# Performance work log

Hardware: AMD Instinct MI355X
Metric: run time of the kernel (lower is better)

## Reference

```python
"""One inference step (prompt group + sample group) of a hybrid autoregressive decoder.

Per layer (sandwich RMSNorm, parallel branches merged by learned sigmoid gates):
  u = RMSNorm(x)
  [ret q | ret k | ret v | ret gate | mla q-latent | mla kv-latent | mla rope key | mem q | 3 branch gates] = u @ w_in
  A = retention with per-head decay gamma_h = 1 - 2^(-5-h), chunkwise recurrent form, per-head RMS norm,
      swish output gate, then w_ret_o (to D_MODEL)
  B = multi-head latent attention: RMSNorm'd q / kv latents, per-head no-rope part from the latent,
      one shared rotary key, softmax over the causal past, then w_mla_o (to D_MODEL)
  C = cross-attention (4 heads) into 256 memory tokens, then w_x_o (to D_MODEL)
  h = x + RMSNorm((sig(gA)*A + sig(gB)*B + sig(gC)*C) @ w_out)
  y = h + RMSNorm(SwiGLU(RMSNorm(h)))

Inputs:
  x_prompt (BATCH, SEQ, D_MODEL), positions 0..SEQ-1
  x_sample (DEC_BATCH, DEC_SEQ, D_MODEL), positions PAST_LEN..PAST_LEN+DEC_SEQ-1
  mem_prompt (BATCH, N_MEM, D_MODEL)
  cache_ckv (DEPTH, N_POOL, PAGE_SIZE, MLA_KV_LORA)   paged normalised kv latents
  cache_kpe (DEPTH, N_POOL, PAGE_SIZE, MLA_D_ROPE)    paged rotary keys
  page_table (DEC_BATCH, PAST_LEN // PAGE_SIZE) int32
  state_ret (DEPTH, DEC_BATCH, RET_HEADS, RET_DK, RET_DV) retention state after position PAST_LEN-1
  cache_mem_k, cache_mem_v (DEPTH, DEC_BATCH, N_MEM, X_HEADS, X_HD)
  followed by the weights (leading DEPTH axis).

Returns the tuple:
  y_prompt          (BATCH, SEQ, D_MODEL)
  y_sample          (DEC_BATCH, DEC_SEQ, D_MODEL)
  new_ckv_prompt    (DEPTH, BATCH, SEQ, MLA_KV_LORA)
  new_kpe_prompt    (DEPTH, BATCH, SEQ, MLA_D_ROPE)
  new_ckv_sample    (DEPTH, DEC_BATCH, DEC_SEQ, MLA_KV_LORA)   rows for positions PAST_LEN..
  new_kpe_sample    (DEPTH, DEC_BATCH, DEC_SEQ, MLA_D_ROPE)
  new_ret_prompt    (DEPTH, BATCH, RET_HEADS, RET_DK, RET_DV)
  new_ret_sample    (DEPTH, DEC_BATCH, RET_HEADS, RET_DK, RET_DV)
  new_mem_k_prompt  (DEPTH, BATCH, N_MEM, X_HEADS, X_HD)
  new_mem_v_prompt  (DEPTH, BATCH, N_MEM, X_HEADS, X_HD)
"""
import functools
import jax, jax.numpy as jnp
from jax import lax

D_MODEL = 1024
BATCH = 8
SEQ = 2048
DEPTH = 1
DEC_BATCH = 128
DEC_SEQ = 4
PAST_LEN = 8192
PAGE_SIZE = 128

RET_HEADS = 4
RET_DK = 128
RET_DV = 256
RET_CHUNK = 128
MLA_HEADS = 8
MLA_Q_LORA = 384
MLA_KV_LORA = 256
MLA_D_NOPE = 128
MLA_D_ROPE = 64
MLA_D_V = 128
MLA_Q_BLOCK = 128
N_MEM = 256
X_HEADS = 4
X_HD = 64
N_BRANCH = 3
D_FF = -(-8 * D_MODEL // (3 * 256)) * 256
ROPE_BASE = 10000.0
RMS_EPS = 1e-6
IN_SIZES = (RET_HEADS * RET_DK, RET_HEADS * RET_DK, RET_HEADS * RET_DV, RET_HEADS * RET_DV,
            MLA_Q_LORA, MLA_KV_LORA, MLA_D_ROPE, X_HEADS * X_HD, N_BRANCH * D_MODEL)
D_IN = (2 * RET_HEADS * RET_DK + 2 * RET_HEADS * RET_DV + MLA_Q_LORA + MLA_KV_LORA
        + MLA_D_ROPE + X_HEADS * X_HD + N_BRANCH * D_MODEL)


def rms_norm(x, g):
    xf = x.astype(jnp.float32)
    y = xf * lax.rsqrt(jnp.mean(xf * xf, axis=-1, keepdims=True) + RMS_EPS)
    return (y * g.astype(jnp.float32)).astype(x.dtype)


def rope(x, pos):
    half = x.shape[-1] // 2
    inv = ROPE_BASE ** (-jnp.arange(half, dtype=jnp.float32) / half)
    ang = pos.astype(jnp.float32)[:, None] * inv[None, :]
    cos, sin = jnp.cos(ang)[:, None, :], jnp.sin(ang)[:, None, :]
    xf = x.astype(jnp.float32)
    x1, x2 = xf[..., :half], xf[..., half:]
    return jnp.concatenate([x1 * cos - x2 * sin, x1 * sin + x2 * cos], axis=-1).astype(x.dtype)


def split_cols(z):
    out, off = [], 0
    for n in IN_SIZES:
        out.append(z[..., off:off + n])
        off += n
    return out


def ret_log_gamma():
    return jnp.log1p(-jnp.exp2(-5.0 - jnp.arange(RET_HEADS, dtype=jnp.float32)))


def retention_chunk(q, k, v, s):
    L = q.shape[2]
    lg = ret_log_gamma()
    i = jnp.arange(L, dtype=jnp.float32)
    diff = i[:, None] - i[None, :]
    decay = jnp.where(diff[None] >= 0, jnp.exp(jnp.maximum(diff, 0.0)[None] * lg[:, None, None]), 0.0)
    q_dec = jnp.exp((i[None, :] + 1.0) * lg[:, None])
    k_dec = jnp.exp((L - 1.0 - i[None, :]) * lg[:, None])
    inner = jnp.einsum('bhid,bhjd->bhij', q, k) * decay
    o = (jnp.einsum('bhij,bhje->bhie', inner, v)
         + jnp.einsum('bhid,bhde->bhie', q * q_dec[None, :, :, None], s))
    s_new = (s * jnp.exp(L * lg)[None, :, None, None]
             + jnp.einsum('bhjd,bhje->bhde', k * k_dec[None, :, :, None], v))
    return o, s_new


def retention_prompt(q, k, v):
    b, S = q.shape[:2]
    nc = S // RET_CHUNK

    def to_chunks(t):
        return t.reshape(b, nc, RET_CHUNK, RET_HEADS, t.shape[-1]).transpose(1, 0, 3, 2, 4)

    def step(s, xs):
        qc, kc, vc = xs
        o, s = retention_chunk(qc, kc, vc, s)
        return s, o

    s0 = jnp.zeros((b, RET_HEADS, RET_DK, RET_DV), jnp.float32)
    s_fin, o = lax.scan(step, s0, (to_chunks(q), to_chunks(k), to_chunks(v)))
    o = o.transpose(1, 0, 3, 2, 4).reshape(b, S, RET_HEADS, RET_DV)
    return o, s_fin


def retention_sample(q, k, v, s0):
    tr = lambda t: t.transpose(0, 2, 1, 3)
    o, s = retention_chunk(tr(q), tr(k), tr(v), s0)
    return tr(o), s


def mla_prompt_attend(q_lat, q_pe, ckv, kpe):
    b, S = q_lat.shape[:2]
    nb = S // MLA_Q_BLOCK
    scale = (MLA_D_NOPE + MLA_D_ROPE) ** -0.5
    kpos = jnp.arange(S)

    def blk(xs):
        ql, qp, start = xs
        s = jnp.einsum('bqhl,bkl->bhqk', ql, ckv) + jnp.einsum('bqhr,bkr->bhqk', qp, kpe)
        qpos = start + jnp.arange(MLA_Q_BLOCK)
        mask = kpos[None, :] <= qpos[:, None]
        s = jnp.where(mask, s.astype(jnp.float32) * scale, -jnp.inf)
        p = jax.nn.softmax(s, axis=-1).astype(ckv.dtype)
        return jnp.einsum('bhqk,bkl->bqhl', p, ckv)

    def to_blocks(t):
        return t.reshape(b, nb, MLA_Q_BLOCK, *t.shape[2:]).swapaxes(0, 1)

    o = lax.map(blk, (to_blocks(q_lat), to_blocks(q_pe), jnp.arange(nb) * MLA_Q_BLOCK))
    return o.swapaxes(0, 1).reshape(b, S, MLA_HEADS, MLA_KV_LORA)


def mla_sample_attend(q_lat, q_pe, ckv_new, kpe_new, ckv_past, kpe_past):
    T = q_lat.shape[1]
    P = ckv_past.shape[1]
    scale = (MLA_D_NOPE + MLA_D_ROPE) ** -0.5
    s_past = (jnp.einsum('bqhl,bkl->bhqk', q_lat, ckv_past)
              + jnp.einsum('bqhr,bkr->bhqk', q_pe, kpe_past)).astype(jnp.float32) * scale
    s_new = (jnp.einsum('bqhl,bkl->bhqk', q_lat, ckv_new)
             + jnp.einsum('bqhr,bkr->bhqk', q_pe, kpe_new)).astype(jnp.float32) * scale
    causal = jnp.arange(T)[None, :] <= jnp.arange(T)[:, None]
    s_new = jnp.where(causal, s_new, -jnp.inf)
    p = jax.nn.softmax(jnp.concatenate([s_past, s_new], axis=-1), axis=-1)
    p_past = p[..., :P].astype(ckv_past.dtype)
    p_new = p[..., P:].astype(ckv_new.dtype)
    return (jnp.einsum('bhqk,bkl->bqhl', p_past, ckv_past)
            + jnp.einsum('bhqk,bkl->bqhl', p_new, ckv_new))


def mem_kv(mem, p):
    b, m, _ = mem.shape
    mn = rms_norm(mem, p['norm_mem'])
    k = (mn @ p['w_mem_k']).reshape(b, m, X_HEADS, X_HD)
    v = (mn @ p['w_mem_v']).reshape(b, m, X_HEADS, X_HD)
    return k, v


def mem_attend(q, mk, mv):
    s = jnp.einsum('bshd,bmhd->bhsm', q, mk).astype(jnp.float32) * (X_HD ** -0.5)
    p = jax.nn.softmax(s, axis=-1).astype(mv.dtype)
    return jnp.einsum('bhsm,bmhd->bshd', p, mv)


def decoder_layer(x, pos, mem_k, mem_v, p, ret_fn, mla_fn):
    b, s, _ = x.shape
    u = rms_norm(x, p['norm_mix_pre'])
    rq, rk, rv, rg, cq, ckv, kpe, xq, gates = split_cols(u @ p['w_in'])

    rq = rope(rq.reshape(b, s, RET_HEADS, RET_DK), pos).astype(jnp.float32)
    rk = rope(rk.reshape(b, s, RET_HEADS, RET_DK), pos).astype(jnp.float32) * (RET_DK ** -0.5)
    rv = rv.reshape(b, s, RET_HEADS, RET_DV).astype(jnp.float32)
    o_ret, ret_state = ret_fn(rq, rk, rv)
    o_ret = o_ret * lax.rsqrt(jnp.mean(o_ret * o_ret, axis=-1, keepdims=True) + RMS_EPS)
    o_ret = (jax.nn.silu(rg.astype(jnp.float32)) * o_ret.reshape(b, s, RET_HEADS * RET_DV)).astype(x.dtype)
    a_ret = o_ret @ p['w_ret_o']

    cq = rms_norm(cq, p['norm_q_lat'])
    q = (cq @ p['w_uq']).reshape(b, s, MLA_HEADS, MLA_D_NOPE + MLA_D_ROPE)
    q_nope, q_pe = q[..., :MLA_D_NOPE], rope(q[..., MLA_D_NOPE:], pos)
    q_lat = jnp.einsum('bshd,hld->bshl', q_nope, p['w_uk'])
    ckv = rms_norm(ckv, p['norm_kv_lat'])
    kpe = rope(kpe[:, :, None, :], pos)[:, :, 0, :]
    o_lat = mla_fn(q_lat, q_pe, ckv, kpe)
    o_mla = jnp.einsum('bshl,hld->bshd', o_lat, p['w_uv']).reshape(b, s, MLA_HEADS * MLA_D_V)
    a_mla = o_mla @ p['w_mla_o']

    o_x = mem_attend(xq.reshape(b, s, X_HEADS, X_HD), mem_k, mem_v).reshape(b, s, X_HEADS * X_HD)
    a_x = o_x @ p['w_x_o']

    g = jax.nn.sigmoid(gates.astype(jnp.float32)).reshape(b, s, N_BRANCH, D_MODEL)
    mixed = (g[:, :, 0] * a_ret + g[:, :, 1] * a_mla + g[:, :, 2] * a_x).astype(x.dtype)
    h = x + rms_norm(mixed @ p['w_out'], p['norm_mix_post'])
    f = rms_norm(h, p['norm_ffn_pre'])
    f = (jax.nn.silu(f @ p['w_ffn_gate']) * (f @ p['w_ffn_up'])) @ p['w_ffn_down']
    y = h + rms_norm(f, p['norm_ffn_post'])
    return y, ret_state, ckv, kpe


def setup_inputs(seed: int = 0) -> dict:
    key = jax.random.key(seed)
    ks = jax.random.split(key, 32)
    n_pages = PAST_LEN // PAGE_SIZE
    n_used = DEC_BATCH * n_pages
    n_pool = n_used + max(1, n_used // 4)

    def nrm(i, shape, scale=1.0):
        return jax.random.normal(ks[i], shape, jnp.float32) * scale

    def gain(i, n):
        return 1.0 + nrm(i, (DEPTH, n), 0.05)

    page_table = jax.random.permutation(ks[5], n_pool)[:n_used].reshape(DEC_BATCH, n_pages).astype(jnp.int32)
    return {
        'x_prompt': nrm(0, (BATCH, SEQ, D_MODEL)),
        'x_sample': nrm(1, (DEC_BATCH, DEC_SEQ, D_MODEL)),
        'mem_prompt': nrm(2, (BATCH, N_MEM, D_MODEL)),
        'cache_ckv': nrm(3, (DEPTH, n_pool, PAGE_SIZE, MLA_KV_LORA)),
        'cache_kpe': nrm(4, (DEPTH, n_pool, PAGE_SIZE, MLA_D_ROPE)),
        'page_table': page_table,
        'state_ret': nrm(6, (DEPTH, DEC_BATCH, RET_HEADS, RET_DK, RET_DV), 0.5),
        'cache_mem_k': nrm(7, (DEPTH, DEC_BATCH, N_MEM, X_HEADS, X_HD)),
        'cache_mem_v': nrm(8, (DEPTH, DEC_BATCH, N_MEM, X_HEADS, X_HD)),
        'norm_mix_pre': gain(9, D_MODEL),
        'norm_mix_post': gain(10, D_MODEL),
        'norm_ffn_pre': gain(11, D_MODEL),
        'norm_ffn_post': gain(12, D_MODEL),
        'norm_mem': gain(13, D_MODEL),
        'norm_q_lat': gain(14, MLA_Q_LORA),
        'norm_kv_lat': gain(15, MLA_KV_LORA),
        'w_in': nrm(16, (DEPTH, D_MODEL, D_IN), D_MODEL ** -0.5),
        'w_uq': nrm(17, (DEPTH, MLA_Q_LORA, MLA_HEADS * (MLA_D_NOPE + MLA_D_ROPE)), MLA_Q_LORA ** -0.5),
        'w_uk': nrm(18, (DEPTH, MLA_HEADS, MLA_KV_LORA, MLA_D_NOPE), MLA_KV_LORA ** -0.5),
        'w_uv': nrm(19, (DEPTH, MLA_HEADS, MLA_KV_LORA, MLA_D_V), MLA_KV_LORA ** -0.5),
        'w_mem_k': nrm(20, (DEPTH, D_MODEL, X_HEADS * X_HD), D_MODEL ** -0.5),
        'w_mem_v': nrm(21, (DEPTH, D_MODEL, X_HEADS * X_HD), D_MODEL ** -0.5),
        'w_ret_o': nrm(22, (DEPTH, RET_HEADS * RET_DV, D_MODEL), (RET_HEADS * RET_DV) ** -0.5),
        'w_mla_o': nrm(23, (DEPTH, MLA_HEADS * MLA_D_V, D_MODEL), (MLA_HEADS * MLA_D_V) ** -0.5),
        'w_x_o': nrm(24, (DEPTH, X_HEADS * X_HD, D_MODEL), (X_HEADS * X_HD) ** -0.5),
        'w_out': nrm(25, (DEPTH, D_MODEL, D_MODEL), D_MODEL ** -0.5),
        'w_ffn_gate': nrm(26, (DEPTH, D_MODEL, D_FF), D_MODEL ** -0.5),
        'w_ffn_up': nrm(27, (DEPTH, D_MODEL, D_FF), D_MODEL ** -0.5),
        'w_ffn_down': nrm(28, (DEPTH, D_FF, D_MODEL), D_FF ** -0.5),
    }


def reference(x_prompt, x_sample, mem_prompt, cache_ckv, cache_kpe, page_table, state_ret,
              cache_mem_k, cache_mem_v, norm_mix_pre, norm_mix_post, norm_ffn_pre, norm_ffn_post,
              norm_mem, norm_q_lat, norm_kv_lat, w_in, w_uq, w_uk, w_uv, w_mem_k, w_mem_v,
              w_ret_o, w_mla_o, w_x_o, w_out, w_ffn_gate, w_ffn_up, w_ffn_down):
    db = x_sample.shape[0]
    past_len = page_table.shape[1] * cache_ckv.shape[2]
    pos_p = jnp.arange(x_prompt.shape[1])
    pos_s = past_len + jnp.arange(x_sample.shape[1])

    y_prompt, y_sample = x_prompt, x_sample
    ckv_p_l, kpe_p_l, ckv_s_l, kpe_s_l = [], [], [], []
    ret_p_l, ret_s_l, mk_p_l, mv_p_l = [], [], [], []
    for l in range(DEPTH):
        p = dict(norm_mix_pre=norm_mix_pre[l], norm_mix_post=norm_mix_post[l],
                 norm_ffn_pre=norm_ffn_pre[l], norm_ffn_post=norm_ffn_post[l],
                 norm_mem=norm_mem[l], norm_q_lat=norm_q_lat[l], norm_kv_lat=norm_kv_lat[l],
                 w_in=w_in[l], w_uq=w_uq[l], w_uk=w_uk[l], w_uv=w_uv[l],
                 w_mem_k=w_mem_k[l], w_mem_v=w_mem_v[l], w_ret_o=w_ret_o[l],
                 w_mla_o=w_mla_o[l], w_x_o=w_x_o[l], w_out=w_out[l],
                 w_ffn_gate=w_ffn_gate[l], w_ffn_up=w_ffn_up[l], w_ffn_down=w_ffn_down[l])

        mk_p, mv_p = mem_kv(mem_prompt, p)
        y_prompt, ret_p, ckv_p, kpe_p = decoder_layer(
            y_prompt, pos_p, mk_p, mv_p, p, retention_prompt, mla_prompt_attend)

        ckv_past = cache_ckv[l][page_table].reshape(db, past_len, MLA_KV_LORA)
        kpe_past = cache_kpe[l][page_table].reshape(db, past_len, MLA_D_ROPE)
        ret_fn = functools.partial(retention_sample, s0=state_ret[l].astype(jnp.float32))
        mla_fn = functools.partial(mla_sample_attend, ckv_past=ckv_past, kpe_past=kpe_past)
        y_sample, ret_s, ckv_s, kpe_s = decoder_layer(
            y_sample, pos_s, cache_mem_k[l], cache_mem_v[l], p, ret_fn, mla_fn)

        ckv_p_l.append(ckv_p)
        kpe_p_l.append(kpe_p)
        ckv_s_l.append(ckv_s)
        kpe_s_l.append(kpe_s)
        ret_p_l.append(ret_p.astype(x_prompt.dtype))
        ret_s_l.append(ret_s.astype(state_ret.dtype))
        mk_p_l.append(mk_p)
        mv_p_l.append(mv_p)

    new_ckv_prompt = jnp.stack(ckv_p_l)
    new_kpe_prompt = jnp.stack(kpe_p_l)
    new_ckv_sample = jnp.stack(ckv_s_l)
    new_kpe_sample = jnp.stack(kpe_s_l)
    new_ret_prompt = jnp.stack(ret_p_l)
    new_ret_sample = jnp.stack(ret_s_l)
    new_mem_k_prompt = jnp.stack(mk_p_l)
    new_mem_v_prompt = jnp.stack(mv_p_l)
    return (y_prompt, y_sample, new_ckv_prompt, new_kpe_prompt, new_ckv_sample, new_kpe_sample,
            new_ret_prompt, new_ret_sample, new_mem_k_prompt, new_mem_v_prompt)
```

## Files before the change

### kernel.hip

```cpp
#include <hip/hip_runtime.h>
#include <cstdio>
#include <cstdint>

#ifndef PROBE_DUP
#define PROBE_DUP -1
#endif
#ifndef PROBE_SUB
#define PROBE_SUB 0xff
#endif
#ifndef MK_ONE_LAUNCH
#define MK_ONE_LAUNCH 1
#endif

#define LAS __attribute__((address_space(3)))
#define GAS __attribute__((address_space(1)))
#define DI __device__ __forceinline__
typedef float f32x4 __attribute__((ext_vector_type(4)));
typedef __bf16 bf16x2_t __attribute__((ext_vector_type(2)));
typedef float f32x2_t __attribute__((ext_vector_type(2)));
DI unsigned cvtpk(float lo, float hi) { f32x2_t v = {lo, hi}; bf16x2_t b = __builtin_convertvector(v, bf16x2_t); return __builtin_bit_cast(unsigned, b); }

namespace {
constexpr int DM = 1024, NB = 8, SEQ = 2048, NP = NB * SEQ, DB = 128, DS = 4, NS = DB * DS, NT = NP + NS;
constexpr int PAST = 8192, PAGE = 128, NPAGES = PAST / PAGE;
constexpr int RH = 4, RDK = 128, RDV = 256;
constexpr int MH = 8, QL = 384, KVL = 256, DNOPE = 128, DROPE = 64, DVH = 128, DQH = DNOPE + DROPE;
constexpr int NMEM = 256, XH = 4, XHD = 64;
constexpr int DFF = 2816, DIN = 7104, ZLD = 7168;
constexpr int C_RQ = 0, C_RK = 512, C_RV = 1024, C_RG = 2048, C_CQ = 3072, C_CKV = 3456, C_KPE = 3712, C_XQ = 3776, C_G = 4032;
constexpr float EPS = 1e-6f;
constexpr int NPOS = SEQ + DS;
constexpr int NTHREADS = 512, NWAVES = 8;
constexpr int LDS_BYTES = 147456;
constexpr int MISC_OFF = 147456 - 256;

constexpr size_t O_YP = 0, O_YS = O_YP + (size_t)NP * DM, O_CKVP = O_YS + (size_t)NS * DM, O_KPEP = O_CKVP + (size_t)NP * KVL,
                 O_CKVS = O_KPEP + (size_t)NP * DROPE, O_KPES = O_CKVS + (size_t)NS * KVL, O_RETP = O_KPES + (size_t)NS * DROPE,
                 O_RETS = O_RETP + (size_t)NB * RH * RDK * RDV, O_MKP = O_RETS + (size_t)DB * RH * RDK * RDV, O_MVP = O_MKP + (size_t)NB * NMEM * 256,
                 O_END = O_MVP + (size_t)NB * NMEM * 256;

constexpr size_t al256(size_t x) { return (x + 255) & ~(size_t)255; }
constexpr size_t WS_CTL = 0, CTL_BYTES = 1u << 20;
constexpr size_t WS_COSA = WS_CTL + CTL_BYTES;
constexpr size_t WS_SINA = WS_COSA + al256((size_t)NPOS * 64 * 4);
constexpr size_t WS_COSB = WS_SINA + al256((size_t)NPOS * 64 * 4);
constexpr size_t WS_SINB = WS_COSB + al256((size_t)NPOS * 32 * 4);
constexpr size_t WS_U = WS_SINB + al256((size_t)NPOS * 32 * 4);
constexpr size_t WS_MN = WS_U + (size_t)NT * DM * 4;
constexpr size_t WS_Z = WS_MN + (size_t)NB * NMEM * DM * 4;
constexpr size_t WS_RQ = WS_Z + (size_t)NT * ZLD * 4;
constexpr size_t WS_RK = WS_RQ + (size_t)NT * 512 * 4;
constexpr size_t WS_CQN = WS_RK + (size_t)NT * 512 * 4;
constexpr size_t WS_CKVN = WS_CQN + (size_t)NT * QL * 4;
constexpr size_t WS_KPER = WS_CKVN + (size_t)NT * KVL * 4;
constexpr size_t WS_Q = WS_KPER + (size_t)NT * DROPE * 4;
constexpr size_t WS_QLAT = WS_Q + (size_t)NT * 1536 * 4;
constexpr size_t WS_QPE = WS_QLAT + (size_t)NT * 2048 * 4;
constexpr size_t WS_ORET = WS_QPE + (size_t)NT * 512 * 4;
constexpr size_t WS_OLAT = WS_ORET + (size_t)NT * 1024 * 4;
constexpr size_t WS_OX = WS_OLAT + (size_t)NT * 2048 * 4;
constexpr size_t WS_OMLA = WS_OX + (size_t)NT * 256 * 4;
constexpr size_t WS_ORETN = WS_OMLA + (size_t)NT * 1024 * 4;
constexpr size_t WS_ARET = WS_ORETN + (size_t)NT * 1024 * 4;
constexpr size_t WS_AMLA = WS_ARET + (size_t)NT * 1024 * 4;
constexpr size_t WS_AX = WS_AMLA + (size_t)NT * 1024 * 4;
constexpr size_t WS_MIX = WS_AX + (size_t)NT * 1024 * 4;
constexpr size_t WS_HP = WS_MIX + (size_t)NT * 1024 * 4;
constexpr size_t WS_H = WS_HP + (size_t)NT * 1024 * 4;
constexpr size_t WS_F = WS_H + (size_t)NT * 1024 * 4;
constexpr size_t WS_GG = WS_F + (size_t)NT * 1024 * 4;
constexpr size_t WS_UP = WS_GG + (size_t)NT * DFF * 4;
constexpr size_t WS_ACT = WS_UP + (size_t)NT * DFF * 4;
constexpr size_t WS_FO = WS_ACT + (size_t)NT * DFF * 4;
constexpr size_t WS_F32_END = WS_FO + (size_t)NT * 1024 * 4;
constexpr size_t WS_WIN_T = al256(WS_F32_END);
constexpr size_t WS_WMKV_T = WS_WIN_T + (size_t)ZLD * 1024 * 2;
constexpr size_t WS_WUQ_T = WS_WMKV_T + (size_t)512 * 1024 * 2;
constexpr size_t WS_WRO_T = WS_WUQ_T + (size_t)1536 * 384 * 2;
constexpr size_t WS_WMO_T = WS_WRO_T + (size_t)1024 * 1024 * 2;
constexpr size_t WS_WXO_T = WS_WMO_T + (size_t)1024 * 1024 * 2;
constexpr size_t WS_WO_T = WS_WXO_T + (size_t)1024 * 256 * 2;
constexpr size_t WS_WGU_T = WS_WO_T + (size_t)1024 * 1024 * 2;
constexpr size_t WS_WD_T = WS_WGU_T + (size_t)5632 * 1024 * 2;
constexpr size_t WS_UB = WS_WD_T + (size_t)1024 * 2816 * 2;
constexpr size_t WS_MNB = WS_UB + (size_t)NT * 1024 * 2;
constexpr size_t WS_CQNB = WS_MNB + (size_t)2048 * 1024 * 2;
constexpr size_t WS_ORETNB = WS_CQNB + (size_t)NT * 384 * 2;
constexpr size_t WS_OMLAB = WS_ORETNB + (size_t)NT * 1024 * 2;
constexpr size_t WS_OXB = WS_OMLAB + (size_t)NT * 1024 * 2;
constexpr size_t WS_MIXB = WS_OXB + (size_t)NT * 256 * 2;
constexpr size_t WS_FB = WS_MIXB + (size_t)NT * 1024 * 2;
constexpr size_t WS_ACTB = WS_FB + (size_t)NT * 1024 * 2;
constexpr size_t WS_WUK_T = WS_ACTB + (size_t)NT * 2816 * 2;
constexpr size_t WS_WUV_T = WS_WUK_T + (size_t)1024 * 256 * 2;
constexpr size_t WS_CKVNB = WS_WUV_T + (size_t)1024 * 256 * 2;
constexpr size_t WS_KPERB = WS_CKVNB + (size_t)NT * 256 * 2;
constexpr size_t WS_XQB = WS_KPERB + (size_t)NT * 64 * 2;
constexpr size_t WS_MKB = WS_XQB + (size_t)NT * 256 * 2;
constexpr size_t WS_MVT = WS_MKB + (size_t)2048 * 256 * 2;
constexpr size_t WS_KN = WS_MVT + (size_t)2048 * 256 * 2;
constexpr size_t WS_VT = WS_KN + (size_t)NP * 1024 * 2;
constexpr size_t WS_QB = WS_VT + (size_t)NP * 1024 * 2;
constexpr size_t WS_RQT = WS_QB + (size_t)NT * 1536 * 2;
constexpr size_t WS_RKT = WS_RQT + (size_t)NP * 512 * 2;
constexpr size_t WS_RKTT = WS_RKT + (size_t)NP * 512 * 2;
constexpr size_t WS_RVT = WS_RKTT + (size_t)NP * 512 * 2;
constexpr size_t WS_UT = WS_RVT + (size_t)NT * 1024 * 2;
constexpr size_t WS_SPT = WS_UT + (size_t)512 * 32768 * 4;
constexpr size_t WS_QLATB = WS_SPT + (size_t)512 * 32768 * 2;
constexpr size_t WS_PO = WS_QLATB + (size_t)NS * 2048 * 2;
constexpr size_t WS_PML = WS_PO + (size_t)DB * 2 * 32 * 256 * 4;
constexpr size_t WS_PART = al256(WS_PML + (size_t)DB * 2 * 32 * 2 * 4);
constexpr size_t WS_QPEB_ = WS_PART + (size_t)11 * 512 * 1024 * 4;
constexpr size_t WS_QPEB = al256(WS_QPEB_ + 0 * WS_PML + (size_t)DB * 2 * 32 * 2 * 4);
constexpr size_t WS_SGB = WS_QPEB + (size_t)NT * 512 * 2;
constexpr size_t WS_SRGB = WS_SGB + (size_t)NT * 3072 * 2;
constexpr size_t WS_T0B = WS_SRGB + (size_t)NT * 1024 * 2;
constexpr size_t WS_T1B = WS_T0B + (size_t)NT * 1024 * 2;
constexpr size_t WS_WUKB = WS_T1B + (size_t)NT * 1024 * 2;
constexpr size_t WS_END = WS_WUKB + (size_t)8 * 256 * 128 * 2;

static_assert(WS_OMLAB == WS_ORETNB + (size_t)NT * 1024 * 2 && WS_OXB == WS_OMLAB + (size_t)NT * 1024 * 2 && WS_MIXB == WS_OXB + (size_t)NT * 256 * 2, "CATb = [o_ret_n | o_mla | o_x] rows of 2304");
static_assert(WS_WMO_T == WS_WRO_T + (size_t)1024 * 1024 * 2 && WS_WXO_T == WS_WMO_T + (size_t)1024 * 1024 * 2 && WS_WO_T == WS_WXO_T + (size_t)1024 * 256 * 2, "WcatT = [w_ret_o | w_mla_o | w_x_o]^T rows of 2304");
constexpr int CATLD = 2304;
constexpr int CW_BAR = 4096;

#define XB_TMO      128
#define XB_XCNT(j)  (256  + 64 * (j))
#define XB_XSUB(j)  (1280 + 64 * (j))
#define XB_XGEN(j)  (2304 + 64 * (j))
#define XB_TOP      3328
#define XB_TOPGEN   3392
#define XCD_BAR_WORDS 3456
#define XB_SPIN_CAP (1u << 25)

DI unsigned xb_ld(unsigned* p)              { return __hip_atomic_load(p, __ATOMIC_RELAXED, __HIP_MEMORY_SCOPE_AGENT); }
DI unsigned xb_add(unsigned* p, unsigned v) { return __hip_atomic_fetch_add(p, v, __ATOMIC_RELAXED, __HIP_MEMORY_SCOPE_AGENT); }
DI unsigned xb_xcc_id() { return (unsigned)__builtin_amdgcn_s_getreg((3 << 11) | 20) & 0xFu; }
#define XB_SPIN(cond, bar) do { unsigned _sp = 0; while (cond) { __builtin_amdgcn_s_sleep(1); \
    if ((++_sp & 255u) == 0u) { if (xb_ld(&(bar)[XB_TMO])) break; if (_sp > XB_SPIN_CAP) { atomicAdd(&(bar)[XB_TMO], 1u); break; } } } } while (0)

struct XcdBarrier { unsigned* bar; unsigned x; volatile LAS unsigned* st; };

DI XcdBarrier xcd_barrier_post(unsigned* bar, volatile LAS unsigned* st) {
    XcdBarrier b; b.bar = bar; b.x = xb_xcc_id(); b.st = st;
    if (threadIdx.x == 0) (void)xb_add(&bar[XB_XCNT(b.x)], 1u);
    return b;
}
DI void xcd_barrier_complete(unsigned* bar, unsigned x, unsigned& nloc, unsigned& nx) {
    const unsigned G = gridDim.x * gridDim.y * gridDim.z;
    unsigned sum, cnt, mine, sp = 0u;
    for (;;) {
        sum = 0u; cnt = 0u; mine = 0u;
#pragma unroll
        for (unsigned j = 0; j < 16; ++j) { const unsigned c = xb_ld(&bar[XB_XCNT(j)]); sum += c; cnt += (c > 0u) ? 1u : 0u; mine = (j == x) ? c : mine; }
        if (sum == G) break;
        __builtin_amdgcn_s_sleep(1);
        if ((++sp & 255u) == 0u) { if (xb_ld(&bar[XB_TMO])) break; if (sp > XB_SPIN_CAP) { atomicAdd(&bar[XB_TMO], 1u); break; } }
    }
    nloc = mine > 0u ? mine : 1u; nx = cnt > 0u ? cnt : 1u;
}
DI void xcd_barrier(const XcdBarrier& b) {
    asm volatile("s_waitcnt vmcnt(0)" ::: "memory");
    __syncthreads();
    if (threadIdx.x == 0) {
        unsigned* bar = b.bar;
        __builtin_amdgcn_s_waitcnt(0);
        unsigned nloc = b.st[0], nx = b.st[1];
        if (nloc == 0u) { xcd_barrier_complete(bar, b.x, nloc, nx); b.st[0] = nloc; b.st[1] = nx; }
        const unsigned old = xb_add(&bar[XB_XSUB(b.x)], 1u);
        const unsigned gen = old / nloc;
        if (old + 1u == (gen + 1u) * nloc) {
            __builtin_amdgcn_fence(__ATOMIC_RELEASE, "agent");
            asm volatile("s_waitcnt vmcnt(0)" ::: "memory");
            const unsigned og = xb_add(&bar[XB_TOP], 1u);
            const unsigned tg = og / nx;
            if (og + 1u == (tg + 1u) * nx) xb_add(&bar[XB_TOPGEN], 1u);
            else XB_SPIN(xb_ld(&bar[XB_TOPGEN]) == tg, bar);
            __builtin_amdgcn_fence(__ATOMIC_ACQUIRE, "agent");
            xb_add(&bar[XB_XGEN(b.x)], 1u);
            asm volatile("s_waitcnt vmcnt(0)" ::: "memory");
        } else {
            XB_SPIN(xb_ld(&bar[XB_XGEN(b.x)]) == gen, bar);
            __builtin_amdgcn_fence(__ATOMIC_ACQUIRE, "agent");
            asm volatile("s_waitcnt vmcnt(0)" ::: "memory");
        }
    }
    __syncthreads();
}

DI float wave_sum(float v) {
#pragma unroll
    for (int o = 1; o < 64; o <<= 1) v += __shfl_xor(v, o);
    return v;
}
DI float wave_max(float v) {
#pragma unroll
    for (int o = 1; o < 64; o <<= 1) v = fmaxf(v, __shfl_xor(v, o));
    return v;
}
DI float sigmoidf_(float x) { return 1.f / (1.f + expf(-x)); }
DI float siluf_(float x) { return x / (1.f + expf(-x)); }
DI f32x4 bf4_to_f32(unsigned lo, unsigned hi) { return (f32x4){__builtin_bit_cast(float, lo << 16), __builtin_bit_cast(float, lo & 0xffff0000u), __builtin_bit_cast(float, hi << 16), __builtin_bit_cast(float, hi & 0xffff0000u)}; }
DI int pos_index(int row) { return row < NP ? (row & (SEQ - 1)) : SEQ + ((row - NP) & (DS - 1)); }
DI float lg_gamma(int h) { return h == 0 ? -0.03174869831458027f : h == 1 ? -0.015748356968139112f : h == 2 ? -0.007843177461025892f : -0.003913899321136329f; }


namespace pg8 {
typedef unsigned short bf16_t;
typedef short bf16x8 __attribute__((ext_vector_type(8)));
typedef unsigned u32x4 __attribute__((ext_vector_type(4)));
typedef unsigned u32x2 __attribute__((ext_vector_type(2)));
constexpr int BM = 256, BK = 64, HALF = 128, HTB = HALF * BK * 2, STAGE_BYTES = 8 * HTB, NXCD = 8, WGM = 8;
__host__ __device__ __forceinline__ int lds_byte(int r, int c) { const int st = (r >> 4) * 2 + (c >> 5), rr = r & 15, cc = c & 31, ob = rr * 64 + cc * 2; return st * 1024 + (ob ^ (((ob >> 9) & 1) << 5)); }
__host__ __device__ __forceinline__ void stage_rc(int b, int& R, int& C) { const int st = b / 1024, sb = b % 1024, swz = sb ^ (((sb >> 9) & 1) << 5); R = (st >> 1) * 16 + swz / 64; C = (st & 1) * 32 + (swz % 64) / 2; }
__host__ __device__ __forceinline__ int perm32(int rho) { const int n = rho >> 4, i = rho & 15; return 8 * (i >> 2) + 4 * n + (i & 3); }
struct Unit { int pm, pn, ks; };
struct Gemm { const bf16_t* A; const bf16_t* Bt; int M, N, K, lda, ldb, ksl; };
struct StaticOrder {
    int nM, nN, nwg, G, c;
    __host__ __device__ void init(int M, int N, int G_, int c_) { nM = M / BM; nN = N / BM; nwg = nM * nN; G = G_; c = c_; }
    __host__ __device__ bool next(int i, Unit& u) const {
        const long L = (long)i * G + c; if (L >= nwg) return false;
        int wgid = (int)L; { const int q = nwg / NXCD, r = nwg % NXCD, xcd = wgid % NXCD, off = wgid / NXCD; wgid = (xcd < r ? xcd * (q + 1) : r * (q + 1) + (xcd - r) * q) + off; }
        const int nig = WGM * nN, gid = wgid / nig, fm = gid * WGM, gsz = (nM - fm) < WGM ? (nM - fm) : WGM;
        u.pm = fm + ((wgid % nig) % gsz); u.pn = (wgid % nig) / gsz; u.ks = 0; return true;
    }
    __device__ __forceinline__ void a_ready(const Unit&) const {}
    __device__ __forceinline__ void done(const Unit&) const {}
};
__device__ __forceinline__ unsigned cvt_pk_bf16(float lo, float hi) { return cvtpk(lo, hi); }
struct SplitOrder {
    int KS, c;
    __host__ __device__ bool next(int i, Unit& u) const { if (i != 0 || c >= 8 * KS) return false; const int tile = c / KS; u.ks = c % KS; u.pm = 64 + (tile >> 2); u.pn = tile & 3; return true; }
    __device__ __forceinline__ void a_ready(const Unit&) const {}
    __device__ __forceinline__ void done(const Unit&) const {}
};
struct EpiPart {
    static constexpr bool PERM = false, AFTER_DRAIN = false, HAS_MID = false;
    float* C;
    __device__ __forceinline__ void operator()(const f32x4 (&acc)[2][2][4][2], const Unit& u, int wr, int wc, int fr, int fq) const {
        const int row0 = (u.pm - 64) * BM + wr * 64 + fr, col0 = u.pn * BM + wc * 32 + 4 * fq; float* base = C + (size_t)u.ks * (512 * 1024);
#pragma unroll
        for (int ai = 0; ai < 2; ++ai)
#pragma unroll
            for (int m = 0; m < 4; ++m) { float* rowp = base + (size_t)(row0 + ai * HALF + m * 16) * 1024 + col0;
#pragma unroll
                for (int bj = 0; bj < 2; ++bj)
#pragma unroll
                    for (int n = 0; n < 2; ++n) *(f32x4*)(rowp + bj * HALF + n * 16) = acc[ai][bj][m][n]; }
    }
};
struct P1Order {
    StaticOrder so;
    __host__ __device__ void init(int G_, int c_) { so.init(64 * 256, 24 * 256, G_, c_); }
    __host__ __device__ bool next(int i, Unit& u) const {
        const long L = (long)i * so.G + so.c;
        if (L < 1536) { so.next(i, u); if (u.pn >= 4) u.pn += 4; return true; }
        u.ks = 0;
        if (L < 1536 + 56) { const int idx = (int)L - 1536; u.pm = 64 + idx / 28; u.pn = idx % 28; return true; }
        if (L < 1536 + 56 + 16) { const int idx = (int)L - 1592; u.pm = 66 + idx / 2; u.pn = 28 + idx % 2; return true; }
        return false;
    }
    __device__ __forceinline__ void a_ready(const Unit&) const {}
    __device__ __forceinline__ void done(const Unit&) const {}
};
struct EpiP1 {
    static constexpr bool PERM = true, AFTER_DRAIN = false, HAS_MID = false;
    bf16_t* Zp; int ldz; float* mk; float* mv; bf16_t* srg; bf16_t* sg; int c_rg, c_g;
    __device__ __forceinline__ void operator()(const f32x4 (&acc)[2][2][4][2], const Unit& u, int wr, int wc, int fr, int fq) const {
        if (u.pm >= 66) {
            float* base = (u.pn == 28) ? mk : mv; const int row0 = (u.pm - 66) * BM + wr * 64 + fr, col0 = wc * 32 + 8 * fq;
#pragma unroll
            for (int ai = 0; ai < 2; ++ai)
#pragma unroll
                for (int m = 0; m < 4; ++m) { float* rowp = base + (size_t)(row0 + ai * HALF + m * 16) * 256 + col0;
#pragma unroll
                    for (int bj = 0; bj < 2; ++bj) { *(f32x4*)(rowp + bj * HALF) = acc[ai][bj][m][0]; *(f32x4*)(rowp + bj * HALF + 4) = acc[ai][bj][m][1]; } }
            return;
        }
        const int row0 = u.pm * BM + wr * 64 + fr, col0 = u.pn * BM + wc * 32 + 8 * fq;
#pragma unroll
        for (int bj = 0; bj < 2; ++bj) { const int c = col0 + bj * HALF;
            if (c >= c_g + 3072) continue;
            const int kind = c >= c_g ? 2 : (c >= c_rg && c < c_rg + 1024) ? 1 : 0;
            bf16_t* dst = kind == 2 ? sg + (c - c_g) : kind == 1 ? srg + (c - c_rg) : Zp + c; const int ld = kind == 2 ? 3072 : kind == 1 ? 1024 : ldz;
#pragma unroll
            for (int ai = 0; ai < 2; ++ai)
#pragma unroll
                for (int m = 0; m < 4; ++m) { f32x4 v0 = acc[ai][bj][m][0], v1 = acc[ai][bj][m][1];
                    if (kind) {
#pragma unroll
                        for (int e = 0; e < 4; ++e) { const float s0 = 1.f / (1.f + __expf(-v0[e])), s1 = 1.f / (1.f + __expf(-v1[e])); v0[e] = kind == 2 ? s0 : v0[e] * s0; v1[e] = kind == 2 ? s1 : v1[e] * s1; } }
                    u32x4 w; w.x = cvt_pk_bf16(v0[0], v0[1]); w.y = cvt_pk_bf16(v0[2], v0[3]); w.z = cvt_pk_bf16(v1[0], v1[1]); w.w = cvt_pk_bf16(v1[2], v1[3]);
                    *(u32x4*)(dst + (size_t)(row0 + ai * HALF + m * 16) * ld) = w; } }
    }
};
struct EpiF32S {
    static constexpr bool PERM = false, AFTER_DRAIN = false, HAS_MID = false;
    float* C; int ldc; int split_tiles; size_t split_stride;
    __device__ __forceinline__ void operator()(const f32x4 (&acc)[2][2][4][2], const Unit& u, int wr, int wc, int fr, int fq) const {
        int pn = u.pn; float* base = C; if (split_tiles) { const int t = pn / split_tiles; base += (size_t)t * split_stride; pn -= t * split_tiles; }
        const int row0 = u.pm * BM + wr * 64 + fr, col0 = pn * BM + wc * 32 + 4 * fq;
#pragma unroll
        for (int ai = 0; ai < 2; ++ai)
#pragma unroll
            for (int m = 0; m < 4; ++m) { float* rowp = base + (size_t)(row0 + ai * HALF + m * 16) * ldc + col0;
#pragma unroll
                for (int bj = 0; bj < 2; ++bj)
#pragma unroll
                    for (int n = 0; n < 2; ++n) *(f32x4*)(rowp + bj * HALF + n * 16) = acc[ai][bj][m][n]; }
    }
};
struct EpiBf16S {
    static constexpr bool PERM = true, AFTER_DRAIN = false, HAS_MID = false;
    bf16_t* O; int ldc;
    __device__ __forceinline__ void operator()(const f32x4 (&acc)[2][2][4][2], const Unit& u, int wr, int wc, int fr, int fq) const {
        const int row0 = u.pm * BM + wr * 64 + fr, col0 = u.pn * BM + wc * 32 + 8 * fq;
#pragma unroll
        for (int ai = 0; ai < 2; ++ai)
#pragma unroll
            for (int m = 0; m < 4; ++m) { bf16_t* rowp = O + (size_t)(row0 + ai * HALF + m * 16) * ldc + col0;
#pragma unroll
                for (int bj = 0; bj < 2; ++bj) { const f32x4 v0 = acc[ai][bj][m][0], v1 = acc[ai][bj][m][1];
                    u32x4 w; w.x = cvt_pk_bf16(v0[0], v0[1]); w.y = cvt_pk_bf16(v0[2], v0[3]); w.z = cvt_pk_bf16(v1[0], v1[1]); w.w = cvt_pk_bf16(v1[2], v1[3]);
                    *(u32x4*)(rowp + bj * HALF) = w; } }
    }
};
struct EpiSwiGLU {
    static constexpr bool PERM = true, AFTER_DRAIN = false, HAS_MID = false;
    bf16_t* O; int ldc;
    __device__ __forceinline__ void operator()(const f32x4 (&acc)[2][2][4][2], const Unit& u, int wr, int wc, int fr, int fq) const {
        const int row0 = u.pm * BM + wr * 64 + fr, col0 = u.pn * (BM / 2) + wc * 16 + 4 * fq;
#pragma unroll
        for (int ai = 0; ai < 2; ++ai)
#pragma unroll
            for (int m = 0; m < 4; ++m) { bf16_t* rowp = O + (size_t)(row0 + ai * HALF + m * 16) * ldc + col0;
#pragma unroll
                for (int bj = 0; bj < 2; ++bj) { const f32x4 v0 = acc[ai][bj][m][0], v1 = acc[ai][bj][m][1];
                    const float a0 = v0[0] / (1.f + __expf(-v0[0])) * v0[1], a1 = v0[2] / (1.f + __expf(-v0[2])) * v0[3];
                    const float a2 = v1[0] / (1.f + __expf(-v1[0])) * v1[1], a3 = v1[2] / (1.f + __expf(-v1[2])) * v1[3];
                    u32x2 w; w.x = cvt_pk_bf16(a0, a1); w.y = cvt_pk_bf16(a2, a3);
                    *(u32x2*)(rowp + bj * (HALF / 2)) = w; } }
    }
};
template <int MODE  > struct EpiGate {
    static constexpr bool PERM = true, AFTER_DRAIN = false, HAS_MID = false;
    const bf16_t* sg; const bf16_t* tin; bf16_t* tout; int ldc;
    __device__ __forceinline__ void operator()(const f32x4 (&acc)[2][2][4][2], const Unit& u, int wr, int wc, int fr, int fq) const {
        const int row0 = u.pm * BM + wr * 64 + fr, col0 = u.pn * BM + wc * 32 + 8 * fq;
#pragma unroll
        for (int ai = 0; ai < 2; ++ai)
#pragma unroll
            for (int m = 0; m < 4; ++m) { const size_t r = (size_t)(row0 + ai * HALF + m * 16);
#pragma unroll
                for (int bj = 0; bj < 2; ++bj) { const int c = col0 + bj * HALF;
                    const u32x4 gq = *(const u32x4*)(sg + r * 3072 + c); u32x4 tq = {0u, 0u, 0u, 0u}; if (MODE >= 1) tq = *(const u32x4*)(tin + r * ldc + c);
                    const f32x4 v0 = acc[ai][bj][m][0], v1 = acc[ai][bj][m][1]; u32x4 w;
#define EG_ONE(dst, x0, x1, gw_, tw_) { float a_ = (x0) * __builtin_bit_cast(float, (gw_) << 16), b_ = (x1) * __builtin_bit_cast(float, (gw_) & 0xffff0000u); \
                        if (MODE >= 1) { a_ += __builtin_bit_cast(float, (tw_) << 16); b_ += __builtin_bit_cast(float, (tw_) & 0xffff0000u); } dst = cvt_pk_bf16(a_, b_); }
                    EG_ONE(w.x, v0[0], v0[1], gq.x, tq.x) EG_ONE(w.y, v0[2], v0[3], gq.y, tq.y) EG_ONE(w.z, v1[0], v1[1], gq.z, tq.z) EG_ONE(w.w, v1[2], v1[3], gq.w, tq.w)
#undef EG_ONE
                    *(u32x4*)(tout + r * ldc + c) = w; } }
    }
};
struct EpiGate3 {
    static constexpr bool PERM = true, AFTER_DRAIN = false, HAS_MID = true;
    const bf16_t* sg; bf16_t* out; int ldc; int t1, t2;
    __device__ __forceinline__ void mid(f32x4 (&acc)[2][2][4][2], const Unit& u, int wr, int wc, int fr, int fq, int seam) const {
        int row0 = u.pm * BM + wr * 64 + fr, col0 = u.pn * BM + wc * 32 + 8 * fq;
        asm volatile("" : "+v"(row0), "+v"(col0));
#pragma unroll
        for (int ai = 0; ai < 2; ++ai)
#pragma unroll
            for (int m = 0; m < 4; ++m) { const bf16_t* gp = sg + (size_t)(row0 + ai * HALF + m * 16) * 3072 + seam * 1024 + col0;
#pragma unroll
                for (int bj = 0; bj < 2; ++bj) { const u32x4 ga = *(const u32x4*)(gp + bj * HALF), gb = *(const u32x4*)(gp + 1024 + bj * HALF);
#define EG3_R(a_, b_, hi_) (fmaxf(__builtin_bit_cast(float, (hi_) ? ((a_) & 0xffff0000u) : ((a_) << 16)), 1e-30f) * __builtin_amdgcn_rcpf(fmaxf(__builtin_bit_cast(float, (hi_) ? ((b_) & 0xffff0000u) : ((b_) << 16)), 1e-30f)))
                    acc[ai][bj][m][0][0] *= EG3_R(ga.x, gb.x, 0); acc[ai][bj][m][0][1] *= EG3_R(ga.x, gb.x, 1); acc[ai][bj][m][0][2] *= EG3_R(ga.y, gb.y, 0); acc[ai][bj][m][0][3] *= EG3_R(ga.y, gb.y, 1);
                    acc[ai][bj][m][1][0] *= EG3_R(ga.z, gb.z, 0); acc[ai][bj][m][1][1] *= EG3_R(ga.z, gb.z, 1); acc[ai][bj][m][1][2] *= EG3_R(ga.w, gb.w, 0); acc[ai][bj][m][1][3] *= EG3_R(ga.w, gb.w, 1);
#undef EG3_R
                } }
    }
    __device__ __forceinline__ void operator()(const f32x4 (&acc)[2][2][4][2], const Unit& u, int wr, int wc, int fr, int fq) const {
        const int row0 = u.pm * BM + wr * 64 + fr, col0 = u.pn * BM + wc * 32 + 8 * fq;
#pragma unroll
        for (int ai = 0; ai < 2; ++ai)
#pragma unroll
            for (int m = 0; m < 4; ++m) { const size_t r = (size_t)(row0 + ai * HALF + m * 16);
#pragma unroll
                for (int bj = 0; bj < 2; ++bj) { const int c = col0 + bj * HALF;
                    const u32x4 gq = *(const u32x4*)(sg + r * 3072 + 2048 + c); const f32x4 v0 = acc[ai][bj][m][0], v1 = acc[ai][bj][m][1]; u32x4 w;
#define EG3_G(g_, hi_) fmaxf(__builtin_bit_cast(float, (hi_) ? ((g_) & 0xffff0000u) : ((g_) << 16)), 1e-30f)
                    w.x = cvt_pk_bf16(v0[0] * EG3_G(gq.x, 0), v0[1] * EG3_G(gq.x, 1)); w.y = cvt_pk_bf16(v0[2] * EG3_G(gq.y, 0), v0[3] * EG3_G(gq.y, 1));
                    w.z = cvt_pk_bf16(v1[0] * EG3_G(gq.z, 0), v1[1] * EG3_G(gq.z, 1)); w.w = cvt_pk_bf16(v1[2] * EG3_G(gq.w, 0), v1[3] * EG3_G(gq.w, 1));
#undef EG3_G
                    *(u32x4*)(out + r * ldc + c) = w; } }
    }
};
template <class Epi, class Sched, bool ALIGN_EPI = false, bool SP2 = false>
__device__ __forceinline__ void gemm_phase(LAS unsigned char* lds, const Gemm g, const Sched& S, const Epi& E) {
    int tid_ = threadIdx.x; asm volatile("" : "+v"(tid_));
    const int tid = tid_, wid = __builtin_amdgcn_readfirstlane(tid >> 6), lane = tid & 63, wr = wid >> 2, wc = wid & 3, fr = lane & 15, fq = lane >> 4;
    const int K = g.K, nt = K / BK;
    unsigned voffA[2], voffB[2];
#pragma unroll
    for (int i = 0; i < 2; ++i) { int R, C; stage_rc(tid * 16 + i * 8192, R, C); const int Rb = Epi::PERM ? ((R & ~31) + perm32(R & 31)) : R;
        voffA[i] = (unsigned)(R * g.lda + C) * 2u; voffB[i] = (unsigned)(Rb * g.ldb + C) * 2u; }
    const size_t kstep = (size_t)(BK * 2);
    const size_t hstepA = (size_t)HALF * g.lda * 2, hstepB = (size_t)HALF * g.ldb * 2;
    const size_t tstepA = 2 * hstepA, tstepB = 2 * hstepB;
    const unsigned ldsw = (unsigned)wid * 1024u;
    const int aoff = lds_byte(wr * 64 + fr, fq * 8), boff = lds_byte(wc * 32 + fr, fq * 8);
#define PG8_SA(b, h) (((b) * 2 + (h)) * HTB)
#define PG8_SB(b, h) ((4 + (b) * 2 + (h)) * HTB)
#define PG8_STAGE(bufoff, gbase, voff) do { _Pragma("unroll") for (int _i = 0; _i < 2; ++_i) \
        __builtin_amdgcn_global_load_lds((const unsigned*)((const char*)(gbase) + (voff)[_i]), (LAS unsigned*)(lds + (bufoff) + ldsw + _i * 8192), 16, 0, 0); } while (0)
#define PG8_LDA(dst, b, h) do { _Pragma("unroll") for (int m = 0; m < 4; ++m) _Pragma("unroll") for (int k = 0; k < 2; ++k) dst[m][k] = *(const LAS bf16x8*)(lds + PG8_SA(b, h) + aoff + m * 2048 + k * 1024); } while (0)
#define PG8_LDB(dst, b, h) do { _Pragma("unroll") for (int n = 0; n < 2; ++n) _Pragma("unroll") for (int k = 0; k < 2; ++k) dst[n][k] = *(const LAS bf16x8*)(lds + PG8_SB(b, h) + boff + n * 2048 + k * 1024); } while (0)
#define PG8_MMA(ai, bj, At, Bt) do { __builtin_amdgcn_s_setprio(1); _Pragma("unroll") for (int m = 0; m < 4; ++m) _Pragma("unroll") for (int n = 0; n < 2; ++n) _Pragma("unroll") for (int k = 0; k < 2; ++k) \
        acc[ai][bj][m][n] = __builtin_amdgcn_mfma_f32_16x16x32_bf16(Bt[n][k], At[m][k], acc[ai][bj][m][n], 0, 0, 0); __builtin_amdgcn_s_setprio(0); } while (0)
#define PG8_WAIT_V(n) asm volatile("s_waitcnt vmcnt(" #n ")" ::: "memory")
#define PG8_WAIT_L(n) asm volatile("s_waitcnt lgkmcnt(" #n ")" ::: "memory")
#define PG8_BAR __builtin_amdgcn_s_barrier()
#define PG8_SCHED __builtin_amdgcn_sched_barrier(0)
    Unit cur, nxt; int ui = 0;
    if (!S.next(0, cur)) return;
    f32x4 acc[2][2][4][2];
#pragma unroll
    for (int a = 0; a < 2; ++a)
#pragma unroll
        for (int b = 0; b < 2; ++b)
#pragma unroll
            for (int m = 0; m < 4; ++m)
#pragma unroll
                for (int n = 0; n < 2; ++n) acc[a][b][m][n] = (f32x4){0.f, 0.f, 0.f, 0.f};
    bf16x8 At[4][2], B0[2][2], B1[2][2];
    const size_t kslb = (size_t)g.ksl * 2;
    const char* cA = (const char*)g.A + (size_t)cur.pm * tstepA + cur.ks * kslb; const char* cB = (const char*)g.Bt + (size_t)cur.pn * tstepB + cur.ks * kslb;
    S.a_ready(cur);
    if constexpr (SP2) {
        PG8_STAGE(PG8_SB(0, 0), cB, voffB); PG8_STAGE(PG8_SB(0, 1), cB + hstepB, voffB); PG8_STAGE(PG8_SA(0, 0), cA, voffA); PG8_STAGE(PG8_SA(0, 1), cA + hstepA, voffA);
        if (wr == 1) PG8_BAR;
        PG8_WAIT_V(2); PG8_BAR;
        PG8_STAGE(PG8_SB(1, 0), cB + kstep, voffB); PG8_STAGE(PG8_SA(1, 0), cA + kstep, voffA); PG8_STAGE(PG8_SB(1, 1), cB + hstepB + kstep, voffB);
        PG8_WAIT_V(6); PG8_BAR;
    } else {
        PG8_STAGE(PG8_SB(0, 0), cB, voffB); PG8_STAGE(PG8_SA(0, 0), cA, voffA); PG8_STAGE(PG8_SB(0, 1), cB + hstepB, voffB); PG8_STAGE(PG8_SA(0, 1), cA + hstepA, voffA);
        if (wr == 1) PG8_BAR;
        PG8_WAIT_V(4); PG8_BAR;
        PG8_STAGE(PG8_SB(1, 0), cB + kstep, voffB); PG8_STAGE(PG8_SA(1, 0), cA + kstep, voffA); PG8_STAGE(PG8_SB(1, 1), cB + hstepB + kstep, voffB);
        PG8_WAIT_V(6); PG8_BAR;
    }
    for (;;) {
        const bool has_next = S.next(ui + 1, nxt);
        const char* nA = has_next ? (const char*)g.A + (size_t)nxt.pm * tstepA + nxt.ks * kslb : cA; const char* nB = has_next ? (const char*)g.Bt + (size_t)nxt.pn * tstepB + nxt.ks * kslb : cB;
#pragma unroll 1
        for (int t = 0; t < nt; t += 2) {
            const bool last = (t == nt - 2);
            const char* a1 = cA + (size_t)(t + 1) * kstep;
            const char* a2 = last ? nA : cA + (size_t)(t + 2) * kstep; const char* b2 = last ? nB : cB + (size_t)(t + 2) * kstep;
            const char* a3 = a2 + kstep; const char* b3 = b2 + kstep;
            if (last && has_next) S.a_ready(nxt);
            if constexpr (Epi::HAS_MID) { if (t == E.t1 || t == E.t2) E.mid(acc, cur, wr, wc, fr, fq, t == E.t1 ? 0 : 1); }
            if constexpr (SP2) {
            PG8_LDB(B0, 0, 0); PG8_LDB(B1, 0, 1); PG8_SCHED; PG8_LDA(At, 0, 0); PG8_STAGE(PG8_SA(1, 1), a1 + hstepA, voffA);
            PG8_WAIT_V(8); PG8_WAIT_L(0); PG8_BAR; PG8_MMA(0, 0, At, B0); PG8_MMA(0, 1, At, B1); PG8_BAR; PG8_SCHED;
            PG8_LDA(At, 0, 1); PG8_STAGE(PG8_SB(0, 0), b2, voffB); PG8_STAGE(PG8_SB(0, 1), b2 + hstepB, voffB); PG8_STAGE(PG8_SA(0, 0), a2, voffA);
            PG8_WAIT_V(8); PG8_WAIT_L(0); PG8_BAR; PG8_MMA(1, 0, At, B0); PG8_MMA(1, 1, At, B1); PG8_BAR; PG8_SCHED;
            PG8_LDB(B0, 1, 0); PG8_LDB(B1, 1, 1); PG8_SCHED; PG8_LDA(At, 1, 0); PG8_STAGE(PG8_SA(0, 1), a2 + hstepA, voffA);
            PG8_WAIT_V(8); PG8_WAIT_L(0); PG8_BAR; PG8_MMA(0, 0, At, B0); PG8_MMA(0, 1, At, B1); PG8_BAR; PG8_SCHED;
            PG8_LDA(At, 1, 1); PG8_STAGE(PG8_SB(1, 0), b3, voffB); PG8_STAGE(PG8_SB(1, 1), b3 + hstepB, voffB); PG8_STAGE(PG8_SA(1, 0), a3, voffA);
            PG8_WAIT_V(8); PG8_WAIT_L(0); PG8_BAR; PG8_MMA(1, 0, At, B0); PG8_MMA(1, 1, At, B1); PG8_BAR; PG8_SCHED;
            } else {
            PG8_LDB(B0, 0, 0); PG8_SCHED; PG8_LDA(At, 0, 0); PG8_STAGE(PG8_SA(1, 1), a1 + hstepA, voffA);
            PG8_WAIT_L(8); PG8_BAR; PG8_WAIT_L(0); PG8_MMA(0, 0, At, B0); PG8_BAR; PG8_SCHED;
            PG8_LDB(B1, 0, 1); PG8_STAGE(PG8_SB(0, 0), b2, voffB);
            PG8_BAR; PG8_WAIT_L(0); PG8_MMA(0, 1, At, B1); PG8_BAR;
            PG8_LDA(At, 0, 1); PG8_STAGE(PG8_SA(0, 0), a2, voffA);
            PG8_BAR; PG8_WAIT_L(0); PG8_MMA(1, 0, At, B0); PG8_BAR; PG8_SCHED;
            PG8_STAGE(PG8_SB(0, 1), b2 + hstepB, voffB);
            PG8_WAIT_V(6); PG8_BAR; PG8_MMA(1, 1, At, B1); PG8_BAR;
            PG8_LDB(B0, 1, 0); PG8_SCHED; PG8_LDA(At, 1, 0); PG8_STAGE(PG8_SA(0, 1), a2 + hstepA, voffA);
            PG8_WAIT_L(8); PG8_BAR; PG8_WAIT_L(0); PG8_MMA(0, 0, At, B0); PG8_BAR; PG8_SCHED;
            PG8_LDB(B1, 1, 1); PG8_STAGE(PG8_SB(1, 0), b3, voffB);
            PG8_BAR; PG8_WAIT_L(0); PG8_MMA(0, 1, At, B1); PG8_BAR;
            PG8_LDA(At, 1, 1); PG8_STAGE(PG8_SA(1, 0), a3, voffA);
            PG8_BAR; PG8_WAIT_L(0); PG8_MMA(1, 0, At, B0); PG8_BAR; PG8_SCHED;
            PG8_STAGE(PG8_SB(1, 1), b3 + hstepB, voffB);
            PG8_WAIT_V(6); PG8_BAR; PG8_MMA(1, 1, At, B1); PG8_BAR;
            }
        }
        if constexpr (ALIGN_EPI) { if (wr == 0) PG8_BAR; }
        if constexpr (!Epi::AFTER_DRAIN) { E(acc, cur, wr, wc, fr, fq); S.done(cur); }
        if (!has_next) break;
#pragma unroll
        for (int a = 0; a < 2; ++a)
#pragma unroll
            for (int b = 0; b < 2; ++b)
#pragma unroll
                for (int m = 0; m < 4; ++m)
#pragma unroll
                    for (int n = 0; n < 2; ++n) acc[a][b][m][n] = (f32x4){0.f, 0.f, 0.f, 0.f};
        cur = nxt; cA = nA; cB = nB; ++ui;
        if constexpr (ALIGN_EPI) { if (wr == 1) PG8_BAR; }
    }
    PG8_WAIT_V(0);
    if constexpr (!ALIGN_EPI) { if (wr == 0) PG8_BAR; }
    PG8_BAR;
    if constexpr (Epi::AFTER_DRAIN) { E.fused(acc, cur, wr, wc, fr, fq, lds, wid, lane); S.done(cur); }
#undef PG8_SA
#undef PG8_SB
#undef PG8_STAGE
#undef PG8_LDA
#undef PG8_LDB
#undef PG8_MMA
#undef PG8_WAIT_V
#undef PG8_WAIT_L
#undef PG8_BAR
#undef PG8_SCHED
}
}
typedef unsigned short bf16_t;
DI unsigned pk2(float lo, float hi) { return pg8::cvt_pk_bf16(lo, hi); }
DI bf16_t f2bf(float f) { return (bf16_t)(pg8::cvt_pk_bf16(f, 0.f) & 0xffffu); }
DI void transpose_item(const float* W, int N, bf16_t* WT, int ldt, int row_off, int rmul, LAS float* scr, int item, int lane) {
    const int nblk = N / 32, kb = item / nblk, nb = item % nblk, k0 = 64 * kb, n0 = 32 * nb;
#pragma unroll 8
    for (int i = 0; i < 32; ++i) { const int kk = 2 * i + (lane >> 5); scr[kk * 33 + (lane & 31)] = W[(size_t)(k0 + kk) * N + n0 + (lane & 31)]; }
    asm volatile("s_waitcnt lgkmcnt(0)" ::: "memory");
    const int c = lane & 7;
#pragma unroll
    for (int j = 0; j < 4; ++j) { const int n = (lane >> 3) + 8 * j; const LAS float* sp = scr + (8 * c) * 33 + n;
        pg8::u32x4 o; o.x = pk2(sp[0 * 33], sp[1 * 33]); o.y = pk2(sp[2 * 33], sp[3 * 33]); o.z = pk2(sp[4 * 33], sp[5 * 33]); o.w = pk2(sp[6 * 33], sp[7 * 33]);
        *(pg8::u32x4*)(WT + (size_t)(row_off + rmul * (n0 + n)) * ldt + k0 + 8 * c) = o; }
    asm volatile("s_waitcnt lgkmcnt(0)" ::: "memory");
}
DI void transpose_w(const float* W, int K, int N, bf16_t* WT, int ldt, int row_off, LAS float* scr, int gw, int NGW, int lane, int& rot, int rmul = 1) {
    const int nitems = (K / 64) * (N / 32);
    int first = gw - (rot % NGW); if (first < 0) first += NGW;
    for (int it = first; it < nitems; it += NGW) transpose_item(W, N, WT, ldt, row_off, rmul, scr, it, lane);
    rot += nitems;
}

struct Args {
    const float* in[29]; float* out; unsigned char* ws; int ph_lo, ph_hi, sub, pad;
};

DI unsigned short f2bf_raw(float f) { unsigned u = __builtin_bit_cast(unsigned, f); return (unsigned short)((u + 0x7fffu + ((u >> 16) & 1u)) >> 16); }
DI void sgemm_naive(LAS float* lds, const float* __restrict__ A, int lda, const float* __restrict__ B, long sbk, long sbn,
                    float* __restrict__ C, int ldc, int M, int N, int K, int bid, int G, unsigned short* Cb = nullptr) {
    LAS float* As = lds;
    LAS float* Bs = lds + 16 * 132;
    const int tid = threadIdx.x, tx = tid & 15, ty = tid >> 4;
    const int ntn = N / 64, ntiles = (M / 128) * ntn;
    for (int t = bid; t < ntiles; t += G) {
        const int m0 = (t / ntn) * 128, n0 = (t % ntn) * 64;
        float acc[4][4];
#pragma unroll
        for (int i = 0; i < 4; ++i)
#pragma unroll
            for (int j = 0; j < 4; ++j) acc[i][j] = 0.f;
        for (int k0 = 0; k0 < K; k0 += 16) {
            {
                const int r = tid >> 2, kq = (tid & 3) * 4;
                const float4 v = *(const float4*)(A + (size_t)(m0 + r) * lda + k0 + kq);
                As[(kq + 0) * 132 + r] = v.x; As[(kq + 1) * 132 + r] = v.y; As[(kq + 2) * 132 + r] = v.z; As[(kq + 3) * 132 + r] = v.w;
            }
#pragma unroll
            for (int i = 0; i < 2; ++i) {
                const int idx = tid + i * 512, kk = idx >> 6, nn = idx & 63;
                Bs[kk * 64 + nn] = B[(size_t)(k0 + kk) * sbk + (size_t)(n0 + nn) * sbn];
            }
            __syncthreads();
#pragma unroll
            for (int kk = 0; kk < 16; ++kk) {
                const f32x4 a = *(const LAS f32x4*)(As + kk * 132 + ty * 4);
                const f32x4 b = *(const LAS f32x4*)(Bs + kk * 64 + tx * 4);
                const float av[4] = {a.x, a.y, a.z, a.w}, bv[4] = {b.x, b.y, b.z, b.w};
#pragma unroll
                for (int i = 0; i < 4; ++i)
#pragma unroll
                    for (int j = 0; j < 4; ++j) acc[i][j] += av[i] * bv[j];
            }
            __syncthreads();
        }
#pragma unroll
        for (int i = 0; i < 4; ++i) {
            float4 o; o.x = acc[i][0]; o.y = acc[i][1]; o.z = acc[i][2]; o.w = acc[i][3];
            if (Cb) { unsigned short* cb = Cb + (size_t)(m0 + ty * 4 + i) * ldc + n0 + tx * 4; cb[0] = f2bf_raw(o.x); cb[1] = f2bf_raw(o.y); cb[2] = f2bf_raw(o.z); cb[3] = f2bf_raw(o.w); }
            else *(float4*)(C + (size_t)(m0 + ty * 4 + i) * ldc + n0 + tx * 4) = o;
        }
    }
}

template <int DQK, int DV, bool V_IN_K, int MODE, class KV, class QF>
DI void attn_naive(LAS float* lds, const KV& kv, int nk_loop, const QF& qf, bool active, int limit, float scale, float lg, int tq, float* optr) {
    constexpr int KS = DQK + 1;
    constexpr int VS = V_IN_K ? KS : DV;
    LAS float* Ks = lds;
    LAS float* Vs = V_IN_K ? Ks : (lds + 64 * KS);
    LAS float* qs = lds + 64 * KS + (V_IN_K ? 0 : 64 * DV);
    LAS float* ps = qs + 8 * DQK;
    static_assert((64 * KS + (V_IN_K ? 0 : 64 * DV) + 8 * DQK + 8 * 64) * 4 <= MISC_OFF, "attn_naive LDS");
    const int tid = threadIdx.x, lane = tid & 63, w = tid >> 6;
    __syncthreads();
    for (int d = lane; d < DQK; d += 64) qs[w * DQK + d] = active ? qf(d) : 0.f;
    float m = -INFINITY, l = 0.f;
    float acc[DV / 64];
#pragma unroll
    for (int c = 0; c < DV / 64; ++c) acc[c] = 0.f;
    for (int base = 0; base < nk_loop; base += 64) {
        __syncthreads();
        for (int idx = tid; idx < 64 * DQK; idx += NTHREADS) { const int j = idx / DQK, d = idx - j * DQK, key = base + j; Ks[j * KS + d] = key < nk_loop ? kv.k(key, d) : 0.f; }
        if (!V_IN_K) for (int idx = tid; idx < 64 * DV; idx += NTHREADS) { const int j = idx / DV, e = idx - j * DV, key = base + j; Vs[j * DV + e] = key < nk_loop ? kv.v(key, e) : 0.f; }
        __syncthreads();
        const int key = base + lane; const bool valid = active && key <= limit && key < nk_loop;
        float s = 0.f;
        for (int d = 0; d < DQK; ++d) s += qs[w * DQK + d] * Ks[lane * KS + d];
        float p;
        if (MODE == 0) {
            s *= scale;
            const float cm = wave_max(valid ? s : -INFINITY);
            const float mn = fmaxf(m, cm);
            const float alpha = (mn == -INFINITY) ? 1.f : expf(m - mn);
            p = valid ? expf(s - mn) : 0.f;
            l = l * alpha + wave_sum(p);
#pragma unroll
            for (int c = 0; c < DV / 64; ++c) acc[c] *= alpha;
            m = mn;
        } else {
            p = valid ? s * expf((float)(tq - key) * lg) : 0.f;
        }
        ps[w * 64 + lane] = p;
        __syncthreads();
        for (int j = 0; j < 64; ++j) { const float pj = ps[w * 64 + j];
#pragma unroll
            for (int c = 0; c < DV / 64; ++c) acc[c] += pj * Vs[j * VS + lane + 64 * c]; }
    }
    if (active) {
#pragma unroll
        for (int c = 0; c < DV / 64; ++c) optr[lane + 64 * c] = (MODE == 0) ? acc[c] / l : acc[c];
    }
}

struct KvMlaPrompt { const float* ckvn; const float* kper; int b;
    DI float k(int key, int d) const { const size_t row = (size_t)b * SEQ + key; return d < KVL ? ckvn[row * KVL + d] : kper[row * DROPE + (d - KVL)]; }
    DI float v(int, int) const { return 0.f; } };
struct KvMlaSample { const float* ckvn; const float* kper; const float* cckv; const float* ckpe; const int* pt; int b;
    DI float k(int key, int d) const {
        if (key < PAST) { const size_t r = (size_t)pt[b * NPAGES + (key >> 7)] * PAGE + (key & (PAGE - 1)); return d < KVL ? cckv[r * KVL + d] : ckpe[r * DROPE + (d - KVL)]; }
        const size_t row = (size_t)NP + b * DS + (key - PAST); return d < KVL ? ckvn[row * KVL + d] : kper[row * DROPE + (d - KVL)]; }
    DI float v(int, int) const { return 0.f; } };
struct KvRet { const float* rk; const float* z; int b, h;
    DI float k(int key, int d) const { return rk[((size_t)b * SEQ + key) * 512 + h * RDK + d]; }
    DI float v(int key, int e) const { return z[((size_t)b * SEQ + key) * ZLD + C_RV + h * RDV + e]; } };
struct KvMem { const float* mk; const float* mv; int b, h;
    DI float k(int key, int d) const { return mk[(((size_t)b * NMEM + key) * XH + h) * XHD + d]; }
    DI float v(int key, int e) const { return mv[(((size_t)b * NMEM + key) * XH + h) * XHD + e]; } };


typedef float f32x16 __attribute__((ext_vector_type(16)));
typedef short bf16x8 __attribute__((ext_vector_type(8)));
typedef short s16x4 __attribute__((ext_vector_type(4)));
typedef unsigned u32x4_t __attribute__((ext_vector_type(4)));
typedef unsigned u32x2_t __attribute__((ext_vector_type(2)));
DI int crow(int i, int h) { return (i & 3) + 8 * (i >> 2) + 4 * h; }
#define MFMA32(a, b, c) __builtin_amdgcn_mfma_f32_32x32x16_bf16((a), (b), (c), 0, 0, 0)
template <int DQK, int DV, bool CAUSAL, class Src>
DI void flash_unit(LAS unsigned char* lds, const Src& src, int qpos0, int ntiles, bf16_t* O, int ldo, float c2) {
    constexpr int KP = DQK + 8, VP = 68, KS = DQK / 16, NBLK = DV / 32;
    constexpr int KBYTES = 64 * KP * 2, VBYTES = DV * VP * 2, BUF = KBYTES + VBYTES;
    constexpr int D8 = DQK / 8, NPK = (64 * D8) / NTHREADS, NPV = (DV * 8) / NTHREADS;
    static_assert((64 * D8) % NTHREADS == 0 && (DV * 8) % NTHREADS == 0 && 2 * BUF <= 131072, "flash_unit geometry");
    const int tid = threadIdx.x, lane = tid & 63, w = __builtin_amdgcn_readfirstlane(tid >> 6), l31 = lane & 31, h = lane >> 5;
    bf16x8 qf[KS];
#pragma unroll
    for (int s_ = 0; s_ < KS; ++s_) qf[s_] = src.qfrag(32 * w + l31, s_, h);
    f32x16 o[NBLK];
#pragma unroll
    for (int b = 0; b < NBLK; ++b)
#pragma unroll
        for (int i = 0; i < 16; ++i) o[b][i] = 0.f;
    float m = -INFINITY, lsum = 0.f;
    u32x4_t kreg[NPK], vreg[NPV];
#define FL_LOAD(t_) do { _Pragma("unroll") for (int i_ = 0; i_ < NPK; ++i_) { const int p_ = tid + i_ * NTHREADS; kreg[i_] = src.kpiece(64 * (t_) + p_ / D8, p_ % D8); } \
                         _Pragma("unroll") for (int i_ = 0; i_ < NPV; ++i_) { const int p_ = tid + i_ * NTHREADS; vreg[i_] = src.vpiece(p_ >> 3, 64 * (t_) + 8 * (p_ & 7)); } } while (0)
#define FL_STORE(buf_) do { _Pragma("unroll") for (int i_ = 0; i_ < NPK; ++i_) { const int p_ = tid + i_ * NTHREADS; *(LAS u32x4_t*)(lds + (buf_) * BUF + ((p_ / D8) * KP + (p_ % D8) * 8) * 2) = kreg[i_]; } \
                          _Pragma("unroll") for (int i_ = 0; i_ < NPV; ++i_) { const int p_ = tid + i_ * NTHREADS; LAS unsigned char* a_ = lds + (buf_) * BUF + KBYTES + ((p_ >> 3) * VP + (p_ & 7) * 8) * 2; \
                              *(LAS u32x2_t*)a_ = (u32x2_t){vreg[i_].x, vreg[i_].y}; *(LAS u32x2_t*)(a_ + 8) = (u32x2_t){vreg[i_].z, vreg[i_].w}; } } while (0)
    __syncthreads();
    FL_LOAD(0); FL_STORE(0);
    __syncthreads();
    const int qmine = qpos0 + 32 * w + l31, qlast = qpos0 + 32 * w + 31;
    for (int t = 0; t < ntiles; ++t) {
        const int buf = t & 1;
        if (t + 1 < ntiles) FL_LOAD(t + 1);
        if (!CAUSAL || 64 * t <= qlast) {
            const LAS unsigned char* kb_ = lds + buf * BUF; const LAS unsigned char* vb_ = kb_ + KBYTES;
            f32x16 st[2];
#pragma unroll
            for (int kb = 0; kb < 2; ++kb) {
#pragma unroll
                for (int i = 0; i < 16; ++i) st[kb][i] = 0.f;
#pragma unroll
                for (int g_ = 0; g_ < KS / 4; ++g_) { bf16x8 kf[4];
#pragma unroll
                    for (int j = 0; j < 4; ++j) kf[j] = *(const LAS bf16x8*)(kb_ + ((32 * kb + l31) * KP + 16 * (4 * g_ + j) + 8 * h) * 2);
#pragma unroll
                    for (int j = 0; j < 4; ++j) st[kb] = MFMA32(kf[j], qf[4 * g_ + j], st[kb]);
                    __builtin_amdgcn_sched_barrier(0); }
            }
            if (CAUSAL && 64 * t + 63 > qpos0 + 32 * w) {
#pragma unroll
                for (int kb = 0; kb < 2; ++kb)
#pragma unroll
                    for (int i = 0; i < 16; ++i) { const int key = 64 * t + 32 * kb + crow(i, h); st[kb][i] = key <= qmine ? st[kb][i] : -INFINITY; }
            }
            float mx = -INFINITY;
#pragma unroll
            for (int kb = 0; kb < 2; ++kb)
#pragma unroll
                for (int i = 0; i < 16; ++i) mx = fmaxf(mx, st[kb][i]);
            mx = fmaxf(mx, __shfl_xor(mx, 32));
            const float mn = fmaxf(m, mx);
            { const float alpha = __builtin_amdgcn_exp2f((m - mn) * c2);
                lsum *= alpha;
#pragma unroll
                for (int b = 0; b < NBLK; ++b)
#pragma unroll
                    for (int i = 0; i < 16; ++i) o[b][i] *= alpha;
                m = mn;
            }
            const float nmc = -mn * c2;
            float ps = 0.f;
#pragma unroll
            for (int kb = 0; kb < 2; ++kb)
#pragma unroll
                for (int i = 0; i < 16; ++i) { const float p = __builtin_amdgcn_exp2f(__builtin_fmaf(st[kb][i], c2, nmc)); st[kb][i] = p; ps += p; }
            lsum += ps;
            bf16x8 pf[4];
#pragma unroll
            for (int ks = 0; ks < 4; ++ks) { const int kb = ks >> 1, s2 = ks & 1; u32x4_t pk;
                pk.x = cvtpk(st[kb][8 * s2 + 0], st[kb][8 * s2 + 1]); pk.y = cvtpk(st[kb][8 * s2 + 2], st[kb][8 * s2 + 3]);
                pk.z = cvtpk(st[kb][8 * s2 + 4], st[kb][8 * s2 + 5]); pk.w = cvtpk(st[kb][8 * s2 + 6], st[kb][8 * s2 + 7]); pf[ks] = __builtin_bit_cast(bf16x8, pk); }
            __builtin_amdgcn_sched_barrier(0);
#pragma unroll
            for (int b = 0; b < NBLK; ++b) { bf16x8 vf[4];
#pragma unroll
                for (int ks = 0; ks < 4; ++ks) { const LAS unsigned char* a_ = vb_ + ((32 * b + l31) * VP + 16 * ks + 4 * h) * 2;
                    const s16x4 lo = *(const LAS s16x4*)a_, hi = *(const LAS s16x4*)(a_ + 16);
                    vf[ks] = __builtin_shufflevector(lo, hi, 0, 1, 2, 3, 4, 5, 6, 7); }
#pragma unroll
                for (int ks = 0; ks < 4; ++ks) o[b] = MFMA32(vf[ks], pf[ks], o[b]);
                __builtin_amdgcn_sched_barrier(0); }
        }
        if (t + 1 < ntiles) FL_STORE(buf ^ 1);
        __syncthreads();
    }
#undef FL_LOAD
#undef FL_STORE
    lsum += __shfl_xor(lsum, 32);
    const float inv = 1.f / lsum;
    bf16_t* orow = O + (size_t)(32 * w + l31) * ldo;
#pragma unroll
    for (int b = 0; b < NBLK; ++b)
#pragma unroll
        for (int g = 0; g < 4; ++g) { u32x2_t pk; pk.x = cvtpk(o[b][4 * g + 0] * inv, o[b][4 * g + 1] * inv); pk.y = cvtpk(o[b][4 * g + 2] * inv, o[b][4 * g + 3] * inv);
            *(u32x2_t*)(orow + 32 * b + 8 * g + 4 * h) = pk; }
}
struct SrcMlaP { const bf16_t* kn; const bf16_t* kpe; const bf16_t* vt; const bf16_t* qraw; const bf16_t* qpe; int b, hh; size_t row0;
    DI bf16x8 qfrag(int r, int s_, int h8) const { return s_ < 8 ? *(const bf16x8*)(qraw + (row0 + r) * 1536 + hh * DQH + 16 * s_ + 8 * h8) : *(const bf16x8*)(qpe + (row0 + r) * 512 + hh * DROPE + 16 * (s_ - 8) + 8 * h8); }
    DI u32x4_t kpiece(int key, int d8) const { const size_t row = (size_t)b * SEQ + key;
        return d8 < 16 ? *(const u32x4_t*)(kn + row * 1024 + hh * DNOPE + d8 * 8) : *(const u32x4_t*)(kpe + row * DROPE + (d8 - 16) * 8); }
    DI u32x4_t vpiece(int dv, int key0) const { return *(const u32x4_t*)(vt + (size_t)(hh * DVH + dv) * NP + (size_t)b * SEQ + key0); } };
struct SrcMemP { const bf16_t* mk; const bf16_t* mvt; const bf16_t* xq; int b, hh; size_t row0;
    DI bf16x8 qfrag(int r, int s_, int h8) const { return *(const bf16x8*)(xq + (row0 + r) * ZLD + hh * XHD + 16 * s_ + 8 * h8); }
    DI u32x4_t kpiece(int key, int d8) const { return *(const u32x4_t*)(mk + ((size_t)b * NMEM + key) * 256 + hh * XHD + d8 * 8); }
    DI u32x4_t vpiece(int dv, int key0) const { return *(const u32x4_t*)(mvt + (size_t)(hh * XHD + dv) * (NB * NMEM) + (size_t)b * NMEM + key0); } };


typedef short v4i16_t __attribute__((ext_vector_type(4)));
DI s16x4 vtr(const LAS unsigned char* p) { return __builtin_bit_cast(s16x4, __builtin_amdgcn_ds_read_tr16_b64_v4i16((LAS v4i16_t*)p)); }
constexpr int MS_NSPLIT = 2, MS_KEYS = PAST / MS_NSPLIT, MS_TILES = MS_KEYS / 64;
DI void mla_sample_unit(LAS unsigned char* lds, const float* __restrict__ cckv, const float* __restrict__ ckpe, const int* __restrict__ pt,
                        const bf16_t* __restrict__ QLATb, const bf16_t* __restrict__ QPEb, float* __restrict__ PO, float* __restrict__ PML, int b, int split, float c2) {
    constexpr int KP = 328, KBYTES = 64 * KP * 2, SP = 68;
    LAS float* Sc = (LAS float*)(lds + 2 * KBYTES);
    const int tid = threadIdx.x, lane = tid & 63, w = __builtin_amdgcn_readfirstlane(tid >> 6), l31 = lane & 31, hh = lane >> 5, l15 = lane & 15, g4 = lane >> 4;
    const int kg = w >> 1, qg = w & 1;
    bf16x8 qf[10];
    { const int qi = 16 * qg + l15, t = qi >> 3, head = qi & 7;
      const bf16_t* ql = QLATb + (size_t)(b * DS + t) * 2048 + head * KVL + 8 * g4;
      const bf16_t* qp = QPEb + (size_t)(NP + b * DS + t) * 512 + head * DROPE + 8 * g4;
#pragma unroll
      for (int s_ = 0; s_ < 8; ++s_) qf[s_] = *(const bf16x8*)(ql + 32 * s_);
#pragma unroll
      for (int s_ = 0; s_ < 2; ++s_) qf[8 + s_] = *(const bf16x8*)(qp + 32 * s_); }
    f32x16 o;
#pragma unroll
    for (int i = 0; i < 16; ++i) o[i] = 0.f;
    float m = -INFINITY, lsum = 0.f;
    f32x4 crA[8], prA[2], crB[8], prB[2];
    const unsigned voffc = (unsigned)(((tid >> 6) * KVL + 4 * (tid & 63)) * 4), voffp = (unsigned)(((tid >> 4) * DROPE + 4 * (tid & 15)) * 4);
#define MS_LOAD(t_, CR_, PR_) do { const int key0_ = split * MS_KEYS + 64 * (t_); const int pg_ = __builtin_amdgcn_readfirstlane(pt[b * NPAGES + (key0_ >> 7)]); \
        const size_t rowb_ = (size_t)pg_ * PAGE + (key0_ & (PAGE - 1)); const char* cb_ = (const char*)(cckv + rowb_ * KVL); const char* pb_ = (const char*)(ckpe + rowb_ * DROPE); \
        _Pragma("unroll") for (int i_ = 0; i_ < 8; ++i_) CR_[i_] = __builtin_nontemporal_load((const f32x4*)(cb_ + (size_t)i_ * (8 * KVL * 4) + voffc)); \
        _Pragma("unroll") for (int i_ = 0; i_ < 2; ++i_) PR_[i_] = __builtin_nontemporal_load((const f32x4*)(pb_ + (size_t)i_ * (32 * DROPE * 4) + voffp)); } while (0)
#define MS_STORE(buf_, CR_, PR_) do { \
        _Pragma("unroll") for (int i_ = 0; i_ < 8; ++i_) { const int pc_ = tid + i_ * NTHREADS; *(LAS u32x2_t*)(lds + (buf_) * KBYTES + ((pc_ >> 6) * KP + 4 * (pc_ & 63)) * 2) = (u32x2_t){cvtpk(CR_[i_][0], CR_[i_][1]), cvtpk(CR_[i_][2], CR_[i_][3])}; } \
        _Pragma("unroll") for (int i_ = 0; i_ < 2; ++i_) { const int pc_ = tid + i_ * NTHREADS; *(LAS u32x2_t*)(lds + (buf_) * KBYTES + ((pc_ >> 4) * KP + KVL + 4 * (pc_ & 15)) * 2) = (u32x2_t){cvtpk(PR_[i_][0], PR_[i_][1]), cvtpk(PR_[i_][2], PR_[i_][3])}; } } while (0)
    __syncthreads();
    MS_LOAD(0, crA, prA); MS_LOAD(1, crB, prB); MS_STORE(0, crA, prA); MS_LOAD(2, crA, prA);
    __syncthreads();
    const int q4 = (lane & 15) >> 2, p4 = lane & 3, blk = (lane >> 4) & 1;
    auto tile = [&](const int buf) __attribute__((always_inline)) {
        const LAS unsigned char* kb_ = lds + buf * KBYTES;
        {   f32x4 s4 = {0.f, 0.f, 0.f, 0.f};
            const LAS unsigned char* kr_ = kb_ + ((16 * kg + l15) * KP + 8 * g4) * 2;
#pragma unroll
            for (int g_ = 0; g_ < 2; ++g_) { bf16x8 kf[5];
#pragma unroll
                for (int j = 0; j < 5; ++j) kf[j] = *(const LAS bf16x8*)(kr_ + 64 * (5 * g_ + j));
#pragma unroll
                for (int j = 0; j < 5; ++j) s4 = __builtin_amdgcn_mfma_f32_16x16x32_bf16(kf[j], qf[5 * g_ + j], s4, 0, 0, 0); }
            *(LAS f32x4*)(Sc + (16 * qg + l15) * SP + 16 * kg + 4 * g4) = s4; }
        __syncthreads();
        f32x4 sv[8];
#pragma unroll
        for (int i = 0; i < 8; ++i) sv[i] = *(const LAS f32x4*)(Sc + l31 * SP + 8 * i + 4 * hh);
        float mx = -INFINITY;
#pragma unroll
        for (int i = 0; i < 8; ++i) mx = fmaxf(mx, fmaxf(fmaxf(sv[i][0], sv[i][1]), fmaxf(sv[i][2], sv[i][3])));
        mx = fmaxf(mx, __shfl_xor(mx, 32));
        const float mn = fmaxf(m, mx);
        if (__builtin_amdgcn_ballot_w64(mn > m) != 0ull) {
            const float alpha = __builtin_amdgcn_exp2f((m - mn) * c2);
            lsum *= alpha;
#pragma unroll
            for (int i = 0; i < 16; ++i) o[i] *= alpha;
            m = mn;
        }
        const float nmc = -mn * c2;
        float ps = 0.f;
#pragma unroll
        for (int i = 0; i < 8; ++i)
#pragma unroll
            for (int e = 0; e < 4; ++e) { const float p = __builtin_amdgcn_exp2f(__builtin_fmaf(sv[i][e], c2, nmc)); sv[i][e] = p; ps += p; }
        lsum += ps;
#pragma unroll
        for (int ks = 0; ks < 4; ++ks) { const LAS unsigned char* a_ = kb_ + ((16 * ks + 4 * hh + q4) * KP + 32 * w + 16 * blk + 4 * p4) * 2;
            const s16x4 lo = vtr(a_), hi = vtr(a_ + 8 * KP * 2);
            const bf16x8 vf = __builtin_shufflevector(lo, hi, 0, 1, 2, 3, 4, 5, 6, 7); u32x4_t pk;
            pk.x = cvtpk(sv[2 * ks][0], sv[2 * ks][1]); pk.y = cvtpk(sv[2 * ks][2], sv[2 * ks][3]);
            pk.z = cvtpk(sv[2 * ks + 1][0], sv[2 * ks + 1][1]); pk.w = cvtpk(sv[2 * ks + 1][2], sv[2 * ks + 1][3]);
            o = MFMA32(vf, __builtin_bit_cast(bf16x8, pk), o); }
    };
    static_assert(MS_TILES % 2 == 0 && MS_TILES >= 4 && 2 * KBYTES + 32 * SP * 4 <= MISC_OFF, "mla_sample_unit pipeline");
#pragma unroll 1
    for (int t = 0; t < MS_TILES; t += 2) {
        tile(0);
        MS_STORE(1, crB, prB);
        if (t + 3 < MS_TILES) MS_LOAD(t + 3, crB, prB);
        __syncthreads();
        tile(1);
        if (t + 2 < MS_TILES) { MS_STORE(0, crA, prA); }
        if (t + 4 < MS_TILES) MS_LOAD(t + 4, crA, prA);
        __syncthreads();
    }
#undef MS_LOAD
#undef MS_STORE
    lsum += __shfl_xor(lsum, 32);
    const int item = b * MS_NSPLIT + split;
    if (w == 0 && lane < 32) { PML[(item * 32 + lane) * 2] = m * c2; PML[(item * 32 + lane) * 2 + 1] = lsum; }
#pragma unroll
    for (int i = 0; i < 16; ++i) PO[((size_t)item * 32 + l31) * KVL + 32 * w + crow(i, hh)] = o[i];
}


DI void ret_fused_phase(LAS unsigned char* lds, const bf16_t* __restrict__ RQt, const bf16_t* __restrict__ RKt, const bf16_t* __restrict__ RVT, bf16_t* __restrict__ ORETb, float* __restrict__ state_out, int bid, int G) {
    constexpr int PITCH = 136, KT_B = 128 * PITCH * 2, VT_B = 32 * PITCH * 2, NCH = SEQ / 128;
    int tid_ = threadIdx.x; asm volatile("" : "+v"(tid_));
    const int tid = tid_, lane = tid & 63, w = __builtin_amdgcn_readfirstlane(tid >> 6), l31 = lane & 31, hh = lane >> 5;
    const int ib = w < 4 ? 3 - (w >> 1) : (w >> 1) - 2, kh = w & 1;
    const int q4 = (lane & 15) >> 2, p4 = lane & 3, blk = (lane >> 4) & 1;
    LAS unsigned char* Kt = lds; LAS unsigned char* Vt = lds + KT_B; LAS unsigned char* SPl = Vt + VT_B; LAS float* RED = (LAS float*)(SPl + VT_B);
    static_assert(KT_B + 2 * VT_B + 4 * 16 * 64 * 4 <= MISC_OFF, "ret_fused_phase LDS");
    for (int it = bid; it < NB * RH * 8; it += G) {
        const int ds = it & 7, h = (it >> 3) & 3, b = it >> 5; const float g128 = __expf(128.f * lg_gamma(h));
        f32x16 S;
#pragma unroll
        for (int i = 0; i < 16; ++i) S[i] = 0.f;
        u32x4_t kreg[4], vreg;
#define RF_LOAD(c_) do { const size_t tok0_ = (size_t)b * SEQ + (c_) * 128; \
            _Pragma("unroll") for (int i_ = 0; i_ < 4; ++i_) { const int p_ = tid + i_ * NTHREADS; kreg[i_] = *(const u32x4_t*)(RKt + (tok0_ + (p_ >> 4)) * 512 + h * RDK + 8 * (p_ & 15)); } \
            vreg = *(const u32x4_t*)(RVT + (size_t)(h * RDV + 32 * ds + (tid >> 4)) * NT + tok0_ + 8 * (tid & 15)); } while (0)
#define RF_LOADQ(c_, Q_) do { const bf16_t* qp_ = RQt + ((size_t)b * SEQ + (c_) * 128 + 32 * ib + l31) * 512 + h * RDK + 64 * kh + 8 * hh; _Pragma("unroll") for (int s_ = 0; s_ < 4; ++s_) Q_[s_] = *(const bf16x8*)(qp_ + 16 * s_); } while (0)
        bf16x8 qf[4], qfn[4];
        RF_LOAD(0); RF_LOADQ(0, qfn);
        __syncthreads();
        for (int i = tid; i < VT_B / 16; i += NTHREADS) *(LAS u32x4_t*)(SPl + i * 16) = (u32x4_t){0u, 0u, 0u, 0u};
        u32x2_t opk[4] = {{0u, 0u}, {0u, 0u}, {0u, 0u}, {0u, 0u}};
#define RF_FLUSH(c_) do { if (kh == 0) { bf16_t* orow_ = ORETb + ((size_t)b * SEQ + (c_) * 128 + 32 * ib + l31) * 1024 + h * RDV + 32 * ds + 4 * hh; \
            _Pragma("unroll") for (int g_ = 0; g_ < 4; ++g_) *(u32x2_t*)(orow_ + 8 * g_) = opk[g_]; } } while (0)
#pragma unroll 1
        for (int c = 0; c < NCH; ++c) {
            const size_t tok0 = (size_t)b * SEQ + c * 128; (void)tok0;
#pragma unroll
            for (int i = 0; i < 4; ++i) { const int p = tid + i * NTHREADS; *(LAS u32x4_t*)(Kt + ((p >> 4) * PITCH + 8 * (p & 15)) * 2) = kreg[i]; }
            *(LAS u32x4_t*)(Vt + ((tid >> 4) * PITCH + 8 * (tid & 15)) * 2) = vreg;
#pragma unroll
            for (int s_ = 0; s_ < 4; ++s_) qf[s_] = qfn[s_];
            __syncthreads();
            if (c > 0) RF_FLUSH(c - 1);
            if (c + 1 < NCH) { RF_LOAD(c + 1); RF_LOADQ(c + 1, qfn); }
            f32x16 o, o1;
#pragma unroll
            for (int i = 0; i < 16; ++i) { o[i] = 0.f; o1[i] = 0.f; }
#pragma unroll 1
            for (int jb = 0; jb <= ib; ++jb) {
                f32x16 x, x1;
#pragma unroll
                for (int i = 0; i < 16; ++i) { x[i] = 0.f; x1[i] = 0.f; }
#pragma unroll
                for (int s_ = 0; s_ < 2; ++s_) { const LAS unsigned char* kp_ = Kt + ((32 * jb + l31) * PITCH + 64 * kh + 16 * s_ + 8 * hh) * 2;
                    x = MFMA32(*(const LAS bf16x8*)kp_, qf[s_], x); x1 = MFMA32(*(const LAS bf16x8*)(kp_ + 64), qf[s_ + 2], x1); }
#pragma unroll
                for (int i = 0; i < 16; ++i) x[i] += x1[i];
                if (jb == ib) {
#pragma unroll
                    for (int i = 0; i < 16; ++i) x[i] = (crow(i, hh) <= l31) ? x[i] : 0.f;
                }
#pragma unroll
                for (int s2 = 0; s2 < 2; ++s2) {
                    u32x4_t pk; pk.x = cvtpk(x[8 * s2 + 0], x[8 * s2 + 1]); pk.y = cvtpk(x[8 * s2 + 2], x[8 * s2 + 3]); pk.z = cvtpk(x[8 * s2 + 4], x[8 * s2 + 5]); pk.w = cvtpk(x[8 * s2 + 6], x[8 * s2 + 7]);
                    const LAS unsigned char* vp = Vt + (l31 * PITCH + 32 * jb + 16 * s2 + 4 * hh) * 2;
                    const s16x4 lo = *(const LAS s16x4*)vp, hi = *(const LAS s16x4*)(vp + 16);
                    if (s2 == 0) o = MFMA32(__builtin_shufflevector(lo, hi, 0, 1, 2, 3, 4, 5, 6, 7), __builtin_bit_cast(bf16x8, pk), o);
                    else o1 = MFMA32(__builtin_shufflevector(lo, hi, 0, 1, 2, 3, 4, 5, 6, 7), __builtin_bit_cast(bf16x8, pk), o1); }
            }
#pragma unroll
            for (int s_ = 0; s_ < 2; ++s_) { const LAS unsigned char* sp_ = SPl + (l31 * PITCH + 64 * kh + 16 * s_ + 8 * hh) * 2;
                o = MFMA32(*(const LAS bf16x8*)sp_, qf[s_], o); o1 = MFMA32(*(const LAS bf16x8*)(sp_ + 64), qf[s_ + 2], o1); }
#pragma unroll
            for (int i = 0; i < 16; ++i) o[i] += o1[i];
            if (kh == 1) {
#pragma unroll
                for (int i = 0; i < 16; ++i) RED[(ib * 16 + i) * 64 + lane] = o[i];
            }
            if (w < 4) {
                f32x16 u, u1;
#pragma unroll
                for (int i = 0; i < 16; ++i) { u[i] = 0.f; u1[i] = 0.f; }
#pragma unroll
                for (int s_ = 0; s_ < 8; ++s_) { const LAS unsigned char* a_ = Kt + ((16 * s_ + 4 * hh + q4) * PITCH + 32 * w + 16 * blk + 4 * p4) * 2;
                    const s16x4 alo = vtr(a_), ahi = vtr(a_ + 8 * PITCH * 2);
                    const LAS unsigned char* vp = Vt + (l31 * PITCH + 16 * s_ + 4 * hh) * 2;
                    const s16x4 blo = *(const LAS s16x4*)vp, bhi = *(const LAS s16x4*)(vp + 16);
                    if (s_ & 1) u1 = MFMA32(__builtin_shufflevector(alo, ahi, 0, 1, 2, 3, 4, 5, 6, 7), __builtin_shufflevector(blo, bhi, 0, 1, 2, 3, 4, 5, 6, 7), u1);
                    else u = MFMA32(__builtin_shufflevector(alo, ahi, 0, 1, 2, 3, 4, 5, 6, 7), __builtin_shufflevector(blo, bhi, 0, 1, 2, 3, 4, 5, 6, 7), u); }
#pragma unroll
                for (int i = 0; i < 16; ++i) S[i] = S[i] * g128 + (u[i] + u1[i]);
            }
            __syncthreads();
            if (kh == 0) {
#pragma unroll
                for (int g = 0; g < 4; ++g) { const float o0 = o[4 * g + 0] + RED[(ib * 16 + 4 * g + 0) * 64 + lane], o1 = o[4 * g + 1] + RED[(ib * 16 + 4 * g + 1) * 64 + lane],
                                                       o2 = o[4 * g + 2] + RED[(ib * 16 + 4 * g + 2) * 64 + lane], o3 = o[4 * g + 3] + RED[(ib * 16 + 4 * g + 3) * 64 + lane];
                    opk[g] = (u32x2_t){cvtpk(o0, o1), cvtpk(o2, o3)}; }
            }
            if (w < 4) {
#pragma unroll
                for (int g = 0; g < 4; ++g) *(LAS u32x2_t*)(SPl + (l31 * PITCH + 32 * w + 8 * g + 4 * hh) * 2) = (u32x2_t){cvtpk(S[4 * g + 0] * g128, S[4 * g + 1] * g128), cvtpk(S[4 * g + 2] * g128, S[4 * g + 3] * g128)};
            }
        }
        RF_FLUSH(NCH - 1);
#undef RF_LOAD
#undef RF_LOADQ
#undef RF_FLUSH
        if (w < 4) {
            float* so = state_out + ((size_t)(b * RH + h) * RDK + 32 * w) * RDV + 32 * ds + l31;
#pragma unroll
            for (int i = 0; i < 16; ++i) so[(size_t)crow(i, hh) * RDV] = S[i];
        }
    }
}

struct QPtr { const float* p; DI float operator()(int d) const { return p[d]; } };
struct QMla { const float* ql; const float* qp; DI float operator()(int d) const { return d < KVL ? ql[d] : qp[d - KVL]; } };
DI void rms_row(const float* x, const float* g, float* o, int n, int lane) {
    float s = 0.f;
    for (int i = lane; i < n; i += 64) { const float v = x[i]; s += v * v; }
    const float r = rsqrtf(wave_sum(s) / (float)n + EPS);
    for (int i = lane; i < n; i += 64) o[i] = x[i] * r * g[i];
}

DI void rms_row_bf16(const float* x, const float* g, bf16_t* o, int n, int lane) {
    float s = 0.f;
    for (int i = lane; i < n; i += 64) { const float v = x[i]; s += v * v; }
    const float r = rsqrtf(wave_sum(s) / (float)n + EPS);
    for (int i = lane; i < n; i += 64) o[i] = f2bf(x[i] * r * g[i]);
}
#define GEMM_PHASE(EPI, ...) pg8::gemm_phase<EPI, pg8::StaticOrder, true, true>(__VA_ARGS__)
#define GEMM_SPLIT(...) pg8::gemm_phase<pg8::EpiPart, pg8::SplitOrder, true, true>(__VA_ARGS__)
__global__ void __launch_bounds__(NTHREADS, 2) fwd_kernel(Args args) {
    extern __shared__ __attribute__((aligned(16))) unsigned char lds_raw[];
    LAS unsigned char* ldsb = (LAS unsigned char*)lds_raw;
    LAS float* lds = (LAS float*)ldsb;
    volatile LAS unsigned* MISC = (volatile LAS unsigned*)(ldsb + MISC_OFF);
    const int tid = threadIdx.x, lane = tid & 63, wave = tid >> 6;
    const int G = gridDim.x, bid = blockIdx.x;
    const int gw = bid * NWAVES + wave, NGW = G * NWAVES;
    unsigned char* ws = args.ws;
    float* out = args.out;
    const int lo = args.ph_lo, hi = args.ph_hi;

    if (tid < 64) MISC[tid] = 0u;
    __syncthreads();
    XcdBarrier bar; bar.bar = (unsigned*)(ws + WS_CTL) + CW_BAR; bar.x = 0; bar.st = MISC;
    if (hi - lo > 1) bar = xcd_barrier_post((unsigned*)(ws + WS_CTL) + CW_BAR, MISC);
#define IN(k) (lo <= (k) && (k) < hi)
#define PHASE_IDS int tid_l_ = threadIdx.x; asm volatile("" : "+v"(tid_l_)); const int tid = tid_l_, lane = tid & 63, wave = tid >> 6, gw = bid * NWAVES + wave; (void)tid; (void)lane; (void)wave; (void)gw;
#define SEAM(k) do { if (IN(k) && IN((k) + 1)) xcd_barrier(bar); } while (0)

#define x_prompt ((const float*)(args.in[0]))
#define x_sample ((const float*)(args.in[1]))
#define mem_prompt ((const float*)(args.in[2]))
#define cache_ckv ((const float*)(args.in[3]))
#define cache_kpe ((const float*)(args.in[4]))
#define page_table ((const int*)args.in[5])
#define state_ret ((const float*)(args.in[6]))
#define cache_mem_k ((const float*)(args.in[7]))
#define cache_mem_v ((const float*)(args.in[8]))
#define g_mix_pre ((const float*)(args.in[9]))
#define g_mix_post ((const float*)(args.in[10]))
#define g_ffn_pre ((const float*)(args.in[11]))
#define g_ffn_post ((const float*)(args.in[12]))
#define g_mem ((const float*)(args.in[13]))
#define g_qlat ((const float*)(args.in[14]))
#define g_kvlat ((const float*)(args.in[15]))
#define w_in ((const float*)(args.in[16]))
#define w_uq ((const float*)(args.in[17]))
#define w_uk ((const float*)(args.in[18]))
#define w_uv ((const float*)(args.in[19]))
#define w_mem_k ((const float*)(args.in[20]))
#define w_mem_v ((const float*)(args.in[21]))
#define w_ret_o ((const float*)(args.in[22]))
#define w_mla_o ((const float*)(args.in[23]))
#define w_x_o ((const float*)(args.in[24]))
#define w_out ((const float*)(args.in[25]))
#define w_gate ((const float*)(args.in[26]))
#define w_up ((const float*)(args.in[27]))
#define w_down ((const float*)(args.in[28]))
#define COSA ((float*)(ws + WS_COSA))
#define SINA ((float*)(ws + WS_SINA))
#define COSB ((float*)(ws + WS_COSB))
#define SINB ((float*)(ws + WS_SINB))
#define U ((float*)(ws + WS_U))
#define MN ((float*)(ws + WS_MN))
#define Zb ((bf16_t*)(ws + WS_Z))
#define RQ ((float*)(ws + WS_RQ))
#define RK ((float*)(ws + WS_RK))
#define CQN ((float*)(ws + WS_CQN))
#define CKVN ((float*)(ws + WS_CKVN))
#define KPER ((float*)(ws + WS_KPER))
#define Q ((float*)(ws + WS_Q))
#define QLAT ((float*)(ws + WS_QLAT))
#define QPE ((float*)(ws + WS_QPE))
#define ORETb ((bf16_t*)(ws + WS_ORET))
#define OLAT ((float*)(ws + WS_OLAT))
#define OX ((float*)(ws + WS_OX))
#define OMLA ((float*)(ws + WS_OMLA))
#define ORETN ((float*)(ws + WS_ORETN))
#define ARET ((float*)(ws + WS_ARET))
#define AMLA ((float*)(ws + WS_AMLA))
#define AX ((float*)(ws + WS_AX))
#define MIX ((float*)(ws + WS_MIX))
#define HPb ((bf16_t*)(ws + WS_HP))
#define Hb ((bf16_t*)(ws + WS_H))
#define F ((float*)(ws + WS_F))
#define GU ((float*)(ws + WS_GG))
#define FOb ((bf16_t*)(ws + WS_FO))
#define WinT ((bf16_t*)(ws + WS_WIN_T))
#define WmkvT ((bf16_t*)(ws + WS_WMKV_T))
#define WuqT ((bf16_t*)(ws + WS_WUQ_T))
#define WcatT ((bf16_t*)(ws + WS_WRO_T))
#define CATb ((bf16_t*)(ws + WS_ORETNB))
#define WroT ((bf16_t*)(ws + WS_WRO_T))
#define WmoT ((bf16_t*)(ws + WS_WMO_T))
#define WxoT ((bf16_t*)(ws + WS_WXO_T))
#define WoT ((bf16_t*)(ws + WS_WO_T))
#define WguT ((bf16_t*)(ws + WS_WGU_T))
#define WdT ((bf16_t*)(ws + WS_WD_T))
#define Ub ((bf16_t*)(ws + WS_UB))
#define MNb ((bf16_t*)(ws + WS_MNB))
#define CQNb ((bf16_t*)(ws + WS_CQNB))
#define ORETNb ((bf16_t*)(ws + WS_ORETNB))
#define OMLAb ((bf16_t*)(ws + WS_OMLAB))
#define OXb ((bf16_t*)(ws + WS_OXB))
#define MIXb ((bf16_t*)(ws + WS_MIXB))
#define Fb ((bf16_t*)(ws + WS_FB))
#define ACTb ((bf16_t*)(ws + WS_ACTB))
#define WukT ((bf16_t*)(ws + WS_WUK_T))
#define WuvT ((bf16_t*)(ws + WS_WUV_T))
#define CKVNb ((bf16_t*)(ws + WS_CKVNB))
#define KPERb ((bf16_t*)(ws + WS_KPERB))
#define XQb ((bf16_t*)(ws + WS_XQB))
#define MKb ((bf16_t*)(ws + WS_MKB))
#define MVT ((bf16_t*)(ws + WS_MVT))
#define KN ((bf16_t*)(ws + WS_KN))
#define VT ((bf16_t*)(ws + WS_VT))
#define Qb ((bf16_t*)(ws + WS_QB))
#define RQt ((bf16_t*)(ws + WS_RQT))
#define RKt ((bf16_t*)(ws + WS_RKT))
#define RKtT ((bf16_t*)(ws + WS_RKTT))
#define RVT ((bf16_t*)(ws + WS_RVT))
#define UT ((float*)(ws + WS_UT))
#define SPT ((bf16_t*)(ws + WS_SPT))
#define QPEb ((bf16_t*)(ws + WS_QPEB))
#define WukB ((bf16_t*)(ws + WS_WUKB))
#define PART ((float*)(ws + WS_PART))
#define SGb ((bf16_t*)(ws + WS_SGB))
#define SRGb ((bf16_t*)(ws + WS_SRGB))
#define T0b ((bf16_t*)(ws + WS_T0B))
#define T1b ((bf16_t*)(ws + WS_T1B))
#define QLATb ((bf16_t*)(ws + WS_QLATB))
#define PO ((float*)(ws + WS_PO))
#define PML ((float*)(ws + WS_PML))
    if (IN(0)) { PHASE_IDS
        for (int i = bid * NTHREADS + tid; i < NPOS * 64 + NPOS * 32; i += G * NTHREADS) {
            const bool a = i < NPOS * 64; const int j = a ? i : i - NPOS * 64; const int half = a ? 64 : 32;
            const int p = j / half, f = j % half; const int pos = p < SEQ ? p : PAST + (p - SEQ);
            const float inv = powf(10000.0f, -(float)f / (float)half);
            const float ang = (float)pos * inv;
            double rev = (double)ang * 0.15915494309189535; rev -= floor(rev);
            const float r = (float)rev;
            const float sn = __builtin_amdgcn_sinf(r), cs = __builtin_amdgcn_cosf(r);
            if (a) { COSA[j] = cs; SINA[j] = sn; } else { COSB[j] = cs; SINB[j] = sn; }
        }
#pragma unroll 1
        for (int pass = 0; pass < 2; ++pass) {
            const int nrows = pass ? NB * NMEM : NT; const float* gsrc = pass ? g_mem : g_mix_pre; bf16_t* dst = pass ? MNb : Ub;
            f32x4 a[4];
#define P0_SRC(r_) (pass ? mem_prompt + (size_t)(r_) * DM : (r_) < NP ? x_prompt + (size_t)(r_) * DM : x_sample + (size_t)((r_) - NP) * DM)
#define P0_LOAD(r_, A_) do { const float* s_ = P0_SRC(r_); _Pragma("unroll") for (int j_ = 0; j_ < 4; ++j_) A_[j_] = *(const f32x4*)(s_ + 4 * lane + 256 * j_); } while (0)
            int row = gw;
            if (row < nrows) P0_LOAD(row, a);
#pragma unroll 1
            for (; row < nrows; row += NGW) {
                f32x4 an[4]; const int nr = row + NGW;
                if (nr < nrows) P0_LOAD(nr, an);
                float ss = 0.f;
#pragma unroll
                for (int j = 0; j < 4; ++j) ss += a[j][0] * a[j][0] + a[j][1] * a[j][1] + a[j][2] * a[j][2] + a[j][3] * a[j][3];
                const float r = rsqrtf(wave_sum(ss) * (1.f / DM) + EPS);
#pragma unroll
                for (int j = 0; j < 4; ++j) { const f32x4 v = a[j] * r * *(const f32x4*)(gsrc + 4 * lane + 256 * j); *(u32x2_t*)(dst + (size_t)row * DM + 4 * lane + 256 * j) = (u32x2_t){cvtpk(v[0], v[1]), cvtpk(v[2], v[3])}; }
#pragma unroll
                for (int j = 0; j < 4; ++j) a[j] = an[j];
            }
#undef P0_LOAD
#undef P0_SRC
        }
        {
            LAS float* scr = lds + wave * (64 * 33);
            int rot = 0;
            transpose_w(w_in, 1024, DIN, WinT, 1024, 0, scr, gw, NGW, lane, rot);
            for (int i = bid * NTHREADS + tid; i < (ZLD - DIN) * 1024 / 2; i += G * NTHREADS) ((unsigned*)(WinT + (size_t)DIN * 1024))[i] = 0u;
            for (int i = bid * NTHREADS + tid; i < MH * KVL * DNOPE / 4; i += G * NTHREADS) { const f32x4 v = *(const f32x4*)(w_uk + 4 * (size_t)i); *(u32x2_t*)(WukB + 4 * (size_t)i) = (u32x2_t){cvtpk(v[0], v[1]), cvtpk(v[2], v[3])}; }
            transpose_w(w_mem_k, 1024, 256, WmkvT, 1024, 0, scr, gw, NGW, lane, rot);
            transpose_w(w_mem_v, 1024, 256, WmkvT, 1024, 256, scr, gw, NGW, lane, rot);
            transpose_w(w_uq, QL, 1536, WuqT, QL, 0, scr, gw, NGW, lane, rot);
            transpose_w(w_ret_o, 1024, 1024, WcatT, CATLD, 0, scr, gw, NGW, lane, rot);
            transpose_w(w_mla_o, 1024, 1024, WcatT + 1024, CATLD, 0, scr, gw, NGW, lane, rot);
            transpose_w(w_x_o, 256, 1024, WcatT + 2048, CATLD, 0, scr, gw, NGW, lane, rot);
            transpose_w(w_out, 1024, 1024, WoT, 1024, 0, scr, gw, NGW, lane, rot);
            transpose_w(w_gate, 1024, DFF, WguT, 1024, 0, scr, gw, NGW, lane, rot, 2);
            transpose_w(w_up, 1024, DFF, WguT, 1024, 1, scr, gw, NGW, lane, rot, 2);
            transpose_w(w_down, DFF, 1024, WdT, DFF, 0, scr, gw, NGW, lane, rot);
            for (int hh = 0; hh < MH; ++hh) { transpose_w(w_uk + (size_t)hh * KVL * DNOPE, KVL, DNOPE, WukT, KVL, hh * DNOPE, scr, gw, NGW, lane, rot);
                                              transpose_w(w_uv + (size_t)hh * KVL * DVH, KVL, DVH, WuvT, KVL, hh * DVH, scr, gw, NGW, lane, rot); }
        }
    }
    SEAM(0);
    if (IN(1)) {
        static_assert(WS_MNB == WS_UB + (size_t)NT * 1024 * 2 && WS_WMKV_T == WS_WIN_T + (size_t)ZLD * 1024 * 2, "P1 stacks Ub|MNb and WinT|WmkvT");
        { pg8::Gemm g{Ub, WinT, NT + NB * NMEM, ZLD + 512, 1024, 1024, 1024}; pg8::P1Order S; S.init(G, bid); pg8::EpiP1 E{Zb, ZLD, out + O_MKP, out + O_MVP, SRGb, SGb, C_RG, C_G};
          pg8::gemm_phase<pg8::EpiP1, pg8::P1Order, true, true>(ldsb, g, S, E); }
        __syncthreads();
        { pg8::Gemm g{WinT + (size_t)C_RV * 1024, Ub, 1024, NP, 1024, 1024, 1024}; pg8::StaticOrder S; S.init(1024, NP, G, bid); pg8::EpiBf16S E{RVT, NT};
          GEMM_PHASE(pg8::EpiBf16S, ldsb, g, S, E); }
    }
    SEAM(1);
    if (IN(2)) { PHASE_IDS
        const int ntile = NP / 64, nwork = ntile + (NS + 63) / 64;
        for (int wk = bid; wk < nwork; wk += G) {
            const bool prompt = wk < ntile; const int row_base = prompt ? wk * 64 : NP + (wk - ntile) * 64;
            __syncthreads();
            {
                const int hq = lane >> 4, f4 = (lane & 15) * 4;
                u32x2_t q1, q2, k1, k2, cv, p1, p2; u32x4_t cq8; f32x4 ca, sa, cb, sb; int p;
#define P2_LOAD(r_, Q1_, Q2_, K1_, K2_, CQ_, CV_, P1_, P2_, CA_, SA_, CB_, SB_, P_) do { const bf16_t* z_ = Zb + (size_t)(row_base + (r_)) * ZLD; P_ = pos_index(row_base + (r_)); \
                Q1_ = *(const u32x2_t*)(z_ + C_RQ + hq * RDK + f4); Q2_ = *(const u32x2_t*)(z_ + C_RQ + hq * RDK + 64 + f4); K1_ = *(const u32x2_t*)(z_ + C_RK + hq * RDK + f4); K2_ = *(const u32x2_t*)(z_ + C_RK + hq * RDK + 64 + f4); \
                CQ_ = (u32x4_t){0u, 0u, 0u, 0u}; if (lane < 48) CQ_ = *(const u32x4_t*)(z_ + C_CQ + 8 * lane); CV_ = *(const u32x2_t*)(z_ + C_CKV + 4 * lane); \
                P1_ = (u32x2_t){0u, 0u}; P2_ = P1_; CB_ = (f32x4){0.f, 0.f, 0.f, 0.f}; SB_ = CB_; \
                if (lane < 8) { P1_ = *(const u32x2_t*)(z_ + C_KPE + 4 * lane); P2_ = *(const u32x2_t*)(z_ + C_KPE + 32 + 4 * lane); CB_ = *(const f32x4*)(COSB + P_ * 32 + 4 * lane); SB_ = *(const f32x4*)(SINB + P_ * 32 + 4 * lane); } \
                CA_ = *(const f32x4*)(COSA + P_ * 64 + f4); SA_ = *(const f32x4*)(SINA + P_ * 64 + f4); } while (0)
#define BLO(x_) __builtin_bit_cast(float, (x_) << 16)
#define BHI(x_) __builtin_bit_cast(float, (x_) & 0xffff0000u)
                int r = wave;
                P2_LOAD(r, q1, q2, k1, k2, cq8, cv, p1, p2, ca, sa, cb, sb, p);
                for (; r < 64; r += NWAVES) {
                    u32x2_t q1n, q2n, k1n, k2n, cvn, p1n, p2n; u32x4_t cq8n; f32x4 can, san, cbn, sbn; int pn;
                    if (r + NWAVES < 64) P2_LOAD(r + NWAVES, q1n, q2n, k1n, k2n, cq8n, cvn, p1n, p2n, can, san, cbn, sbn, pn);
                    const int row = row_base + r; const int il = p & 127;
                    {
                        const float x1q[4] = {BLO(q1.x), BHI(q1.x), BLO(q1.y), BHI(q1.y)}, x2q[4] = {BLO(q2.x), BHI(q2.x), BLO(q2.y), BHI(q2.y)};
                        const float x1k[4] = {BLO(k1.x), BHI(k1.x), BLO(k1.y), BHI(k1.y)}, x2k[4] = {BLO(k2.x), BHI(k2.x), BLO(k2.y), BHI(k2.y)};
                        const float sc = 0.08838834764831845f;
                        float oq1[4], oq2[4], ok1[4], ok2[4];
#pragma unroll
                        for (int e = 0; e < 4; ++e) { oq1[e] = x1q[e] * ca[e] - x2q[e] * sa[e]; oq2[e] = x1q[e] * sa[e] + x2q[e] * ca[e];
                            ok1[e] = (x1k[e] * ca[e] - x2k[e] * sa[e]) * sc; ok2[e] = (x1k[e] * sa[e] + x2k[e] * ca[e]) * sc; }
                        if (prompt) {
                            const float fq = __expf((float)(il - 127) * lg_gamma(hq)), fk = 1.f / fq;
                            *(u32x2_t*)(RQt + (size_t)row * 512 + hq * RDK + f4) = (u32x2_t){cvtpk(oq1[0] * fq, oq1[1] * fq), cvtpk(oq1[2] * fq, oq1[3] * fq)};
                            *(u32x2_t*)(RQt + (size_t)row * 512 + hq * RDK + 64 + f4) = (u32x2_t){cvtpk(oq2[0] * fq, oq2[1] * fq), cvtpk(oq2[2] * fq, oq2[3] * fq)};
                            const u32x2_t kb1 = {cvtpk(ok1[0] * fk, ok1[1] * fk), cvtpk(ok1[2] * fk, ok1[3] * fk)}, kb2 = {cvtpk(ok2[0] * fk, ok2[1] * fk), cvtpk(ok2[2] * fk, ok2[3] * fk)};
                            *(u32x2_t*)(RKt + (size_t)row * 512 + hq * RDK + f4) = kb1; *(u32x2_t*)(RKt + (size_t)row * 512 + hq * RDK + 64 + f4) = kb2;
                        } else {
                            *(f32x4*)(RQ + (size_t)row * 512 + hq * RDK + f4) = (f32x4){oq1[0], oq1[1], oq1[2], oq1[3]}; *(f32x4*)(RQ + (size_t)row * 512 + hq * RDK + 64 + f4) = (f32x4){oq2[0], oq2[1], oq2[2], oq2[3]};
                            *(f32x4*)(RK + (size_t)row * 512 + hq * RDK + f4) = (f32x4){ok1[0], ok1[1], ok1[2], ok1[3]}; *(f32x4*)(RK + (size_t)row * 512 + hq * RDK + 64 + f4) = (f32x4){ok2[0], ok2[1], ok2[2], ok2[3]};
                        }
                    }
                    {
                        const float c_[8] = {BLO(cq8.x), BHI(cq8.x), BLO(cq8.y), BHI(cq8.y), BLO(cq8.z), BHI(cq8.z), BLO(cq8.w), BHI(cq8.w)};
                        float ss = 0.f;
#pragma unroll
                        for (int e = 0; e < 8; ++e) ss += c_[e] * c_[e];
                        const float rr = rsqrtf(wave_sum(ss) * (1.f / QL) + EPS);
                        if (lane < 48) { const f32x4 g0 = *(const f32x4*)(g_qlat + 8 * lane), g1 = *(const f32x4*)(g_qlat + 8 * lane + 4);
                            *(u32x4_t*)(CQNb + (size_t)row * QL + 8 * lane) = (u32x4_t){cvtpk(c_[0] * rr * g0[0], c_[1] * rr * g0[1]), cvtpk(c_[2] * rr * g0[2], c_[3] * rr * g0[3]),
                                                                                     cvtpk(c_[4] * rr * g1[0], c_[5] * rr * g1[1]), cvtpk(c_[6] * rr * g1[2], c_[7] * rr * g1[3])}; }
                    }
                    {
                        const float v_[4] = {BLO(cv.x), BHI(cv.x), BLO(cv.y), BHI(cv.y)};
                        const float rr = rsqrtf(wave_sum(v_[0] * v_[0] + v_[1] * v_[1] + v_[2] * v_[2] + v_[3] * v_[3]) * (1.f / KVL) + EPS);
                        const f32x4 g0 = *(const f32x4*)(g_kvlat + 4 * lane); const f32x4 o_ = {v_[0] * rr * g0[0], v_[1] * rr * g0[1], v_[2] * rr * g0[2], v_[3] * rr * g0[3]};
                        float* ockv = row < NP ? out + O_CKVP + (size_t)row * KVL : out + O_CKVS + (size_t)(row - NP) * KVL;
                        *(f32x4*)(ockv + 4 * lane) = o_; *(f32x4*)(CKVN + (size_t)row * KVL + 4 * lane) = o_;
                        *(u32x2_t*)(CKVNb + (size_t)row * KVL + 4 * lane) = (u32x2_t){cvtpk(o_[0], o_[1]), cvtpk(o_[2], o_[3])};
                    }
                    if (lane < 8) {
                        const float x1[4] = {BLO(p1.x), BHI(p1.x), BLO(p1.y), BHI(p1.y)}, x2[4] = {BLO(p2.x), BHI(p2.x), BLO(p2.y), BHI(p2.y)};
                        f32x4 o1, o2;
#pragma unroll
                        for (int e = 0; e < 4; ++e) { o1[e] = x1[e] * cb[e] - x2[e] * sb[e]; o2[e] = x1[e] * sb[e] + x2[e] * cb[e]; }
                        *(f32x4*)(KPER + (size_t)row * DROPE + 4 * lane) = o1; *(f32x4*)(KPER + (size_t)row * DROPE + 32 + 4 * lane) = o2;
                        float* okpe = row < NP ? out + O_KPEP + (size_t)row * DROPE : out + O_KPES + (size_t)(row - NP) * DROPE;
                        *(f32x4*)(okpe + 4 * lane) = o1; *(f32x4*)(okpe + 32 + 4 * lane) = o2;
                        *(u32x2_t*)(KPERb + (size_t)row * DROPE + 4 * lane) = (u32x2_t){cvtpk(o1[0], o1[1]), cvtpk(o1[2], o1[3])}; *(u32x2_t*)(KPERb + (size_t)row * DROPE + 32 + 4 * lane) = (u32x2_t){cvtpk(o2[0], o2[1]), cvtpk(o2[2], o2[3])};
                    }
                    q1 = q1n; q2 = q2n; k1 = k1n; k2 = k2n; cq8 = cq8n; cv = cvn; p1 = p1n; p2 = p2n; ca = can; sa = san; cb = cbn; sb = sbn; p = pn;
                }
#undef P2_LOAD
            }
        }
    }
    if (IN(2)) { PHASE_IDS
        for (int i = bid * NTHREADS + tid; i < NB * NMEM * 256; i += G * NTHREADS) { MKb[i] = f2bf(out[O_MKP + i]);
            const int f = i / (NB * NMEM), r = i - f * (NB * NMEM); MVT[i] = f2bf(out[O_MVP + (size_t)r * 256 + f]); }
    }
    SEAM(2);
    if (IN(3)) { pg8::Gemm g{CQNb, WuqT, NT, 1536, QL, QL, QL}; pg8::StaticOrder S; S.init(NT, 1536, G, bid); pg8::EpiBf16S E{Qb, 1536};
        GEMM_PHASE(pg8::EpiBf16S, ldsb, g, S, E);
        __syncthreads();
        { pg8::Gemm g2{CKVNb, WukT, NP, 1024, KVL, KVL, KVL}; pg8::StaticOrder S2; S2.init(NP, 1024, G, bid); pg8::EpiBf16S E2{KN, 1024}; GEMM_PHASE(pg8::EpiBf16S, ldsb, g2, S2, E2); }
        __syncthreads();
        { pg8::Gemm g3{WuvT, CKVNb, 1024, NP, KVL, KVL, KVL}; pg8::StaticOrder S3; S3.init(1024, NP, G, bid); pg8::EpiBf16S E3{VT, NP}; GEMM_PHASE(pg8::EpiBf16S, ldsb, g3, S3, E3); }
        }
    SEAM(3);
    if (IN(4)) { PHASE_IDS
        {
            const int hd = lane >> 3, f4 = (lane & 7) * 4;
            u32x2_t x1, x2; f32x4 cb, sb;
#define P4_LOAD(r_, X1_, X2_, C_, S_) do { const bf16_t* q_ = Qb + (size_t)(r_) * 1536 + hd * DQH + DNOPE + f4; X1_ = *(const u32x2_t*)q_; X2_ = *(const u32x2_t*)(q_ + 32); \
            const int p_ = pos_index(r_); C_ = *(const f32x4*)(COSB + p_ * 32 + f4); S_ = *(const f32x4*)(SINB + p_ * 32 + f4); } while (0)
            int row = gw;
            if (row < NT) P4_LOAD(row, x1, x2, cb, sb);
            for (; row < NT; row += NGW) {
                u32x2_t x1n, x2n; f32x4 cbn, sbn; const int nr = row + NGW;
                if (nr < NT) P4_LOAD(nr, x1n, x2n, cbn, sbn);
                const float a0 = __builtin_bit_cast(float, x1.x << 16), a1 = __builtin_bit_cast(float, x1.x & 0xffff0000u), a2 = __builtin_bit_cast(float, x1.y << 16), a3 = __builtin_bit_cast(float, x1.y & 0xffff0000u);
                const float b0 = __builtin_bit_cast(float, x2.x << 16), b1 = __builtin_bit_cast(float, x2.x & 0xffff0000u), b2 = __builtin_bit_cast(float, x2.y << 16), b3 = __builtin_bit_cast(float, x2.y & 0xffff0000u);
                bf16_t* o_ = QPEb + (size_t)row * 512 + hd * DROPE + f4;
                *(u32x2_t*)o_ = (u32x2_t){cvtpk(a0 * cb[0] - b0 * sb[0], a1 * cb[1] - b1 * sb[1]), cvtpk(a2 * cb[2] - b2 * sb[2], a3 * cb[3] - b3 * sb[3])};
                *(u32x2_t*)(o_ + 32) = (u32x2_t){cvtpk(a0 * sb[0] + b0 * cb[0], a1 * sb[1] + b1 * cb[1]), cvtpk(a2 * sb[2] + b2 * cb[2], a3 * sb[3] + b3 * cb[3])};
                x1 = x1n; x2 = x2n; cb = cbn; sb = sbn;
            }
#undef P4_LOAD
        }
        for (int wt = gw; wt < MH * 16 * 2; wt += NGW) {
            const int lh = wt & 1, rb = (wt >> 1) & 15, head = wt >> 5; const int l31 = lane & 31, h8 = lane >> 5;
            f32x16 acc[4];
#pragma unroll
            for (int k_ = 0; k_ < 4; ++k_)
#pragma unroll
                for (int i = 0; i < 16; ++i) acc[k_][i] = 0.f;
            const bf16_t* ap = Qb + ((size_t)NP + 32 * rb + l31) * 1536 + head * DQH + 8 * h8;
            const bf16_t* bp = WukB + ((size_t)head * KVL + 128 * lh + l31) * DNOPE + 8 * h8;
#pragma unroll
            for (int s_ = 0; s_ < 8; ++s_) { const bf16x8 a = *(const bf16x8*)(ap + 16 * s_);
#pragma unroll
                for (int k_ = 0; k_ < 4; ++k_) { const bf16x8 b_ = *(const bf16x8*)(bp + (size_t)(32 * k_) * DNOPE + 16 * s_); acc[k_] = MFMA32(a, b_, acc[k_]); } }
#pragma unroll
            for (int k_ = 0; k_ < 4; ++k_)
#pragma unroll
                for (int i = 0; i < 16; ++i) QLATb[(size_t)(32 * rb + crow(i, h8)) * 2048 + head * KVL + 128 * lh + 32 * k_ + l31] = f2bf(acc[k_][i]);
        }
    }
    SEAM(4);
    if (IN(5)) { PHASE_IDS
        auto compute_units = [&]() __attribute__((always_inline)) {
        if (args.sub & 2) for (int it = bid; it < NB * MH * 4; it += G) {
            const int pr = __builtin_amdgcn_readfirstlane(it & 3), hh = __builtin_amdgcn_readfirstlane((it >> 2) & 7), b = __builtin_amdgcn_readfirstlane(it >> 5);
#pragma unroll 1
            for (int half = 0; half < 2; ++half) { const int qb = __builtin_amdgcn_readfirstlane(half ? pr : 7 - pr); const size_t row0 = (size_t)b * SEQ + qb * 256;
                SrcMlaP src{KN, KPERb, VT, Qb, QPEb, b, hh, row0};
                flash_unit<192, 128, true>(ldsb, src, qb * 256, 4 * (qb + 1), CATb + row0 * CATLD + 1024 + hh * DVH, CATLD, 0.07216878364870322f * 1.4426950408889634f); }
        }
        if (args.sub & 4) ret_fused_phase(ldsb, RQt, RKt, RVT, ORETb, out + O_RETP, bid, G);
        if (args.sub & 16) for (int it = bid; it < NB * XH * 8; it += G) {
            const int qb = __builtin_amdgcn_readfirstlane(it & 7), hh = __builtin_amdgcn_readfirstlane((it >> 3) & 3), b = __builtin_amdgcn_readfirstlane(it >> 5); const size_t row0 = (size_t)b * SEQ + qb * 256;
            SrcMemP src{MKb, MVT, Zb + C_XQ, b, hh, row0};
            flash_unit<64, 64, false>(ldsb, src, 0, 4, CATb + row0 * CATLD + 2048 + hh * XHD, CATLD, 0.125f * 1.4426950408889634f);
        }
        };
        const bool compute_first = ((bid >> 3) & 1) != 0;
        if (compute_first) compute_units();
        if (args.sub & 1) for (int it = bid; it < DB * MS_NSPLIT; it += G) { const int split = __builtin_amdgcn_readfirstlane(it % MS_NSPLIT), b = __builtin_amdgcn_readfirstlane(it / MS_NSPLIT);
            mla_sample_unit(ldsb, cache_ckv, cache_kpe, page_table, QLATb, QPEb, PO, PML, b, split, 0.07216878364870322f * 1.4426950408889634f); }
        if (args.sub & 8) for (int it = bid; it < DB * RH; it += G) {
            const int h = it & 3, b = it >> 2; const float lg = lg_gamma(h);
            const float* s0 = state_ret + (size_t)it * RDK * RDV;
            float* so = out + O_RETS + (size_t)it * RDK * RDV;
            LAS float* inner = lds;
            LAS float* qk = lds + 16;
            LAS float* vls = lds + 1040;
            LAS float* red = lds + 2064;
            f32x4 sv[16], vv[4];
#pragma unroll
            for (int r = 0; r < 16; ++r) sv[r] = __builtin_nontemporal_load((const f32x4*)(s0 + (size_t)(wave + 8 * r) * RDV + 4 * lane));
#pragma unroll
            for (int j = 0; j < DS; ++j) { const u32x2_t t_ = *(const u32x2_t*)(Zb + ((size_t)NP + b * DS + j) * ZLD + C_RV + h * RDV + 4 * lane); vv[j] = (f32x4){BLO(t_.x), BHI(t_.x), BLO(t_.y), BHI(t_.y)}; }
            __syncthreads();
            for (int i = tid; i < 1024; i += NTHREADS) { const int which = i >> 9, ti = (i >> 7) & 3, d = i & 127; const size_t row = (size_t)NP + b * DS + ti;
                qk[i] = which ? RK[row * 512 + h * RDK + d] : RQ[row * 512 + h * RDK + d]; }
            if (wave == 0) {
#pragma unroll
                for (int j = 0; j < DS; ++j) *(LAS f32x4*)(vls + j * 256 + 4 * lane) = vv[j]; }
            __syncthreads();
            for (int pr = wave; pr < 16; pr += NWAVES) { const int i = pr >> 2, j = pr & 3;
                float s_ = qk[i * 128 + lane] * qk[512 + j * 128 + lane] + qk[i * 128 + 64 + lane] * qk[512 + j * 128 + 64 + lane];
                s_ = wave_sum(s_);
                if (lane == 0) inner[pr] = (j <= i) ? s_ * __expf((float)(i - j) * lg) : 0.f; }
            const float g4 = __expf(4.f * lg), gk0 = __expf(3.f * lg), gk1 = __expf(2.f * lg), gk2 = __expf(lg);
            f32x4 po[4];
#pragma unroll
            for (int i = 0; i < 4; ++i) po[i] = (f32x4){0.f, 0.f, 0.f, 0.f};
#pragma unroll
            for (int r = 0; r < 16; ++r) { const int d = wave + 8 * r; const f32x4 sx = sv[r];
                f32x4 a = sx * g4 + (gk0 * qk[512 + d]) * vv[0] + (gk1 * qk[512 + 128 + d]) * vv[1] + (gk2 * qk[512 + 256 + d]) * vv[2] + qk[512 + 384 + d] * vv[3];
                __builtin_nontemporal_store(a, (f32x4*)(so + (size_t)d * RDV + 4 * lane));
#pragma unroll
                for (int i = 0; i < 4; ++i) po[i] += qk[i * 128 + d] * sx; }
#pragma unroll
            for (int i = 0; i < 4; ++i) *(LAS f32x4*)(red + (wave * 4 + i) * 256 + 4 * lane) = po[i];
            __syncthreads();
            {
                const int i = tid >> 7, e2 = (tid & 127) * 2;
                float o0 = 0.f, o1 = 0.f;
#pragma unroll
                for (int w_ = 0; w_ < NWAVES; ++w_) { o0 += red[(w_ * 4 + i) * 256 + e2]; o1 += red[(w_ * 4 + i) * 256 + e2 + 1]; }
                const float gi = __expf((float)(i + 1) * lg); o0 *= gi; o1 *= gi;
#pragma unroll
                for (int j = 0; j < DS; ++j) { const float w_ = inner[i * 4 + j]; o0 += w_ * vls[j * 256 + e2]; o1 += w_ * vls[j * 256 + e2 + 1]; }
                *(unsigned*)(ORETb + ((size_t)NP + b * DS + i) * 1024 + h * RDV + e2) = cvtpk(o0, o1);
            }
        }
        if (args.sub & 32) for (int it = bid; it < DB * 2; it += G) {
            const int hp = it & 1, b = it >> 1, kh = lane >> 5, hl = (lane >> 4) & 1;
            LAS float* sc = lds;
            LAS float* red = lds + 2048;
            const float* kb_ = cache_mem_k + (size_t)b * NMEM * 256 + hp * 128 + 4 * (lane & 31); const float* vb_ = cache_mem_v + (size_t)b * NMEM * 256 + hp * 128 + 4 * (lane & 31);
            f32x4 qr[4];
#pragma unroll
            for (int q = 0; q < DS; ++q) { const u32x2_t t_ = *(const u32x2_t*)(Zb + ((size_t)NP + b * DS + q) * ZLD + C_XQ + hp * 128 + 4 * (lane & 31)); qr[q] = (f32x4){BLO(t_.x), BHI(t_.x), BLO(t_.y), BHI(t_.y)}; }
            __syncthreads();
            f32x4 kv[16];
#pragma unroll
            for (int kk = 0; kk < 16; ++kk) kv[kk] = __builtin_nontemporal_load((const f32x4*)(kb_ + (size_t)(32 * wave + 2 * kk + kh) * 256));
#pragma unroll
            for (int kk = 0; kk < 16; ++kk) { const int key = 32 * wave + 2 * kk + kh;
                float pq[4];
#pragma unroll
                for (int q = 0; q < 4; ++q) { float a = kv[kk][0] * qr[q][0] + kv[kk][1] * qr[q][1] + kv[kk][2] * qr[q][2] + kv[kk][3] * qr[q][3];
                    a += __shfl_xor(a, 1); a += __shfl_xor(a, 2); a += __shfl_xor(a, 4); a += __shfl_xor(a, 8); pq[q] = a; }
                if ((lane & 15) == 0) {
#pragma unroll
                    for (int q = 0; q < 4; ++q) sc[(q * 2 + hl) * 256 + key] = pq[q] * (0.125f * 1.4426950408889634f); } }
#pragma unroll
            for (int kk = 0; kk < 16; ++kk) kv[kk] = __builtin_nontemporal_load((const f32x4*)(vb_ + (size_t)(32 * wave + 2 * kk + kh) * 256));
            __syncthreads();
            {
                f32x4 v = *(LAS f32x4*)(sc + wave * 256 + 4 * lane);
                const float mx = wave_max(fmaxf(fmaxf(v[0], v[1]), fmaxf(v[2], v[3])));
#pragma unroll
                for (int e = 0; e < 4; ++e) v[e] = __builtin_amdgcn_exp2f(v[e] - mx);
                const float inv = 1.f / wave_sum(v[0] + v[1] + v[2] + v[3]);
                *(LAS f32x4*)(sc + wave * 256 + 4 * lane) = v * inv; }
            __syncthreads();
            f32x4 acc[4];
#pragma unroll
            for (int q = 0; q < 4; ++q) acc[q] = (f32x4){0.f, 0.f, 0.f, 0.f};
#pragma unroll
            for (int kk = 0; kk < 16; ++kk) { const int key = 32 * wave + 2 * kk + kh;
#pragma unroll
                for (int q = 0; q < 4; ++q) acc[q] += sc[(q * 2 + hl) * 256 + key] * kv[kk]; }
#pragma unroll
            for (int q = 0; q < 4; ++q) *(LAS f32x4*)(red + ((wave * 2 + kh) * 4 + q) * 128 + 4 * (lane & 31)) = acc[q];
            __syncthreads();
            { const int q = tid >> 7, e = tid & 127; float o0 = 0.f;
#pragma unroll
              for (int w_ = 0; w_ < 2 * NWAVES; ++w_) o0 += red[(w_ * 4 + q) * 128 + e];
              const float o1 = __shfl_xor(o0, 1);
              if ((tid & 1) == 0) *(unsigned*)(CATb + ((size_t)NP + b * DS + q) * CATLD + 2048 + hp * 128 + e) = cvtpk(o0, o1); }
        }
        if (!compute_first) compute_units();
    }
    SEAM(5);
    if (IN(6)) { PHASE_IDS
        for (int task = bid; task < (NS / 32) * MH; task += G) {
            const int head = task & 7, rb = task >> 3, b = 8 * rb + wave; const float c2 = 0.07216878364870322f * 1.4426950408889634f;
            constexpr int OLP = 264;
            LAS bf16_t* ol = (LAS bf16_t*)ldsb;
            __syncthreads();
            float kn[DS][5];
#pragma unroll
            for (int j = 0; j < DS; ++j) { const size_t krow = (size_t)NP + b * DS + j;
#pragma unroll
                for (int c = 0; c < 5; ++c) { const int d = lane + 64 * c; kn[j][c] = d < KVL ? CKVN[krow * KVL + d] : KPER[krow * DROPE + (d - KVL)]; } }
#pragma unroll
            for (int t = 0; t < DS; ++t) {
                const int qi = t * 8 + head; const size_t qrow = (size_t)b * DS + t;
                float qv[5];
#pragma unroll
                for (int c = 0; c < 5; ++c) { const int d = lane + 64 * c; const bf16_t raw = d < KVL ? QLATb[qrow * 2048 + head * KVL + d] : QPEb[(NP + qrow) * 512 + head * DROPE + (d - KVL)];
                    qv[c] = __builtin_bit_cast(float, (unsigned)raw << 16); }
                float sc[DS]; float M = -INFINITY;
#pragma unroll
                for (int j = 0; j < DS; ++j) { float a_ = 0.f;
#pragma unroll
                    for (int c = 0; c < 5; ++c) a_ += qv[c] * kn[j][c];
                    a_ = wave_sum(a_) * c2; sc[j] = (j <= t) ? a_ : -INFINITY; M = fmaxf(M, sc[j]); }
                float ms[MS_NSPLIT], ls[MS_NSPLIT];
#pragma unroll
                for (int sp = 0; sp < MS_NSPLIT; ++sp) { const int item = b * MS_NSPLIT + sp; ms[sp] = PML[(item * 32 + qi) * 2]; ls[sp] = PML[(item * 32 + qi) * 2 + 1]; M = fmaxf(M, ms[sp]); }
                float L = 0.f; float acc[4] = {0.f, 0.f, 0.f, 0.f};
#pragma unroll
                for (int sp = 0; sp < MS_NSPLIT; ++sp) { const int item = b * MS_NSPLIT + sp; const float wgt = __builtin_amdgcn_exp2f(ms[sp] - M); L += ls[sp] * wgt;
#pragma unroll
                    for (int c = 0; c < 4; ++c) acc[c] += wgt * PO[((size_t)item * 32 + qi) * KVL + lane + 64 * c]; }
#pragma unroll
                for (int j = 0; j < DS; ++j) { const float wgt = __builtin_amdgcn_exp2f(sc[j] - M); L += wgt;
#pragma unroll
                    for (int c = 0; c < 4; ++c) acc[c] += wgt * kn[j][c]; }
                const float inv = 1.f / L;
#pragma unroll
                for (int c = 0; c < 4; ++c) ol[(4 * wave + t) * OLP + lane + 64 * c] = f2bf(acc[c] * inv);
            }
            __syncthreads();
            if (wave < 4) {
                const int l31 = lane & 31, h8 = lane >> 5;
                f32x16 acc;
#pragma unroll
                for (int i = 0; i < 16; ++i) acc[i] = 0.f;
                const bf16_t* bp = WuvT + (size_t)(head * DVH + 32 * wave + l31) * KVL + 8 * h8;
#pragma unroll
                for (int s_ = 0; s_ < 16; ++s_) { const bf16x8 a_ = *(const LAS bf16x8*)(ol + l31 * OLP + 16 * s_ + 8 * h8); const bf16x8 b_ = *(const bf16x8*)(bp + 16 * s_); acc = MFMA32(a_, b_, acc); }
#pragma unroll
                for (int i = 0; i < 16; ++i) CATb[((size_t)NP + 32 * rb + crow(i, h8)) * CATLD + 1024 + head * DVH + 32 * wave + l31] = f2bf(acc[i]);
            }
        }
        {
            f32x4 a[4]; u32x2_t gz[4];
#define P6_LOAD(r_, A_, B_) do { _Pragma("unroll") for (int j_ = 0; j_ < 4; ++j_) { { const u32x2_t o_ = *(const u32x2_t*)(ORETb + (size_t)(r_) * 1024 + 4 * lane + 256 * j_); A_[j_] = bf4_to_f32(o_.x, o_.y); } \
                                                                              B_[j_] = *(const u32x2_t*)(SRGb + (size_t)(r_) * 1024 + 4 * lane + 256 * j_); } } while (0)
            int row = gw;
            if (row < NT) P6_LOAD(row, a, gz);
            for (; row < NT; row += NGW) {
                f32x4 an[4]; u32x2_t gn[4]; const int nr = row + NGW;
                if (nr < NT) P6_LOAD(nr, an, gn);
#pragma unroll
                for (int j = 0; j < 4; ++j) {
                    const float ss = wave_sum(a[j][0] * a[j][0] + a[j][1] * a[j][1] + a[j][2] * a[j][2] + a[j][3] * a[j][3]);
                    const float r = rsqrtf(ss * (1.f / RDV) + EPS);
                    float o_[4];
#pragma unroll
                    for (int e = 0; e < 4; ++e) { const unsigned gw_ = e < 2 ? gz[j].x : gz[j].y; o_[e] = __builtin_bit_cast(float, (e & 1) ? (gw_ & 0xffff0000u) : (gw_ << 16)) * a[j][e] * r; }
                    *(u32x2_t*)(CATb + (size_t)row * CATLD + 4 * lane + 256 * j) = (u32x2_t){cvtpk(o_[0], o_[1]), cvtpk(o_[2], o_[3])};
                }
#pragma unroll
                for (int j = 0; j < 4; ++j) { a[j] = an[j]; gz[j] = gn[j]; }
            }
#undef P6_LOAD
        }
    }
    SEAM(6);
    if (IN(7)) {
        { pg8::StaticOrder S; S.init(NP, 1024, G, bid); pg8::Gemm g{CATb, WcatT, NP, 1024, CATLD, CATLD, CATLD}; pg8::EpiGate3 E{SGb, MIXb, 1024, 16, 32};
          pg8::gemm_phase<pg8::EpiGate3, pg8::StaticOrder, true, true>(ldsb, g, S, E); }
        __syncthreads();
        { pg8::Gemm g{CATb, WcatT, NT, 1024, 256, CATLD, CATLD, 256}; pg8::SplitOrder SS{9, bid}; pg8::EpiPart E{PART}; GEMM_SPLIT(ldsb, g, SS, E); }
    }
    SEAM(7);
    if (IN(8)) { PHASE_IDS
        for (int i = bid * NTHREADS + tid; i < NS * 256; i += G * NTHREADS) { const int r = i >> 8, c4 = (i & 255) * 4; const size_t o_ = (size_t)r * 1024 + c4;
            f32x4 mix = {0.f, 0.f, 0.f, 0.f};
#pragma unroll
            for (int br = 0; br < 3; ++br) { f32x4 a = *(const f32x4*)(PART + (size_t)(br == 2 ? 8 : 4 * br) * (512 * 1024) + o_);
                if (br < 2) {
#pragma unroll
                    for (int k_ = 1; k_ < 4; ++k_) a += *(const f32x4*)(PART + (size_t)(4 * br + k_) * (512 * 1024) + o_); }
                const u32x2_t gq = *(const u32x2_t*)(SGb + (size_t)(NP + r) * 3072 + br * 1024 + c4);
                mix[0] += a[0] * __builtin_bit_cast(float, gq.x << 16); mix[1] += a[1] * __builtin_bit_cast(float, gq.x & 0xffff0000u);
                mix[2] += a[2] * __builtin_bit_cast(float, gq.y << 16); mix[3] += a[3] * __builtin_bit_cast(float, gq.y & 0xffff0000u); }
            *(u32x2_t*)(MIXb + (size_t)(NP + r) * 1024 + c4) = (u32x2_t){cvtpk(mix[0], mix[1]), cvtpk(mix[2], mix[3])}; }
    }
    SEAM(8);
    if (IN(9)) { pg8::Gemm g{MIXb, WoT, NP, 1024, 1024, 1024, 1024}; pg8::StaticOrder S; S.init(NP, 1024, G, bid); pg8::EpiBf16S E{HPb, 1024};
        GEMM_PHASE(pg8::EpiBf16S, ldsb, g, S, E);
        __syncthreads();
        { pg8::Gemm g2{MIXb, WoT, NT, 1024, 256, 1024, 1024, 256}; pg8::SplitOrder SS{4, bid}; pg8::EpiPart E2{PART}; GEMM_SPLIT(ldsb, g2, SS, E2); } }
    SEAM(9);
    if (IN(10)) { PHASE_IDS
        f32x4 gp[4], gf[4], a[4], b[4];
#pragma unroll
        for (int j = 0; j < 4; ++j) { gp[j] = *(const f32x4*)(g_mix_post + 4 * lane + 256 * j); gf[j] = *(const f32x4*)(g_ffn_pre + 4 * lane + 256 * j); }
#define P10_LOAD(r_, A_, B_) do { const float* xr_ = (r_) < NP ? x_prompt + (size_t)(r_) * DM : x_sample + (size_t)((r_) - NP) * DM; \
        _Pragma("unroll") for (int j_ = 0; j_ < 4; ++j_) { B_[j_] = *(const f32x4*)(xr_ + 4 * lane + 256 * j_); \
            if ((r_) < NP) { const u32x2_t h_ = *(const u32x2_t*)(HPb + (size_t)(r_) * DM + 4 * lane + 256 * j_); A_[j_] = bf4_to_f32(h_.x, h_.y); } \
            else { const float* p_ = PART + (size_t)((r_) - NP) * DM + 4 * lane + 256 * j_; A_[j_] = (*(const f32x4*)p_ + *(const f32x4*)(p_ + 512 * 1024)) + (*(const f32x4*)(p_ + 2 * 512 * 1024) + *(const f32x4*)(p_ + 3 * 512 * 1024)); } } } while (0)
        int row = gw;
        if (row < NT) P10_LOAD(row, a, b);
        for (; row < NT; row += NGW) {
            f32x4 an[4], bn[4]; const int nr = row + NGW;
            if (nr < NT) P10_LOAD(nr, an, bn);
            float ss = 0.f;
#pragma unroll
            for (int j = 0; j < 4; ++j) ss += a[j][0] * a[j][0] + a[j][1] * a[j][1] + a[j][2] * a[j][2] + a[j][3] * a[j][3];
            float r = rsqrtf(wave_sum(ss) * (1.f / DM) + EPS); ss = 0.f;
#pragma unroll
            for (int j = 0; j < 4; ++j) { a[j] = b[j] + a[j] * r * gp[j]; *(u32x2_t*)(Hb + (size_t)row * DM + 4 * lane + 256 * j) = (u32x2_t){cvtpk(a[j][0], a[j][1]), cvtpk(a[j][2], a[j][3])};
                ss += a[j][0] * a[j][0] + a[j][1] * a[j][1] + a[j][2] * a[j][2] + a[j][3] * a[j][3]; }
            r = rsqrtf(wave_sum(ss) * (1.f / DM) + EPS);
#pragma unroll
            for (int j = 0; j < 4; ++j) { const f32x4 f_ = a[j] * r * gf[j]; *(u32x2_t*)(Fb + (size_t)row * DM + 4 * lane + 256 * j) = (u32x2_t){cvtpk(f_[0], f_[1]), cvtpk(f_[2], f_[3])}; }
#pragma unroll
            for (int j = 0; j < 4; ++j) { a[j] = an[j]; b[j] = bn[j]; }
        }
#undef P10_LOAD
    }
    SEAM(10);
    if (IN(11)) {
        pg8::Gemm g{Fb, WguT, NT, 2 * DFF, 1024, 1024, 1024}; pg8::StaticOrder S; S.init(NT, 2 * DFF, G, bid); pg8::EpiSwiGLU E{ACTb, DFF};
        GEMM_PHASE(pg8::EpiSwiGLU, ldsb, g, S, E);
    }
    SEAM(11);
    if (IN(13)) { pg8::Gemm g{ACTb, WdT, NP, 1024, DFF, DFF, DFF}; pg8::StaticOrder S; S.init(NP, 1024, G, bid); pg8::EpiBf16S E{FOb, 1024};
        GEMM_PHASE(pg8::EpiBf16S, ldsb, g, S, E);
        __syncthreads();
        { pg8::Gemm g2{ACTb, WdT, NT, 1024, 256, DFF, DFF, 256}; pg8::SplitOrder SS{11, bid}; pg8::EpiPart E2{PART}; GEMM_SPLIT(ldsb, g2, SS, E2); } }
    SEAM(13);
    if (IN(14)) { PHASE_IDS
        f32x4 gp[4], a[4], b[4];
#pragma unroll
        for (int j = 0; j < 4; ++j) gp[j] = *(const f32x4*)(g_ffn_post + 4 * lane + 256 * j);
#define P14_LOAD(r_, A_, B_) do { _Pragma("unroll") for (int j_ = 0; j_ < 4; ++j_) { { const u32x2_t h_ = *(const u32x2_t*)(Hb + (size_t)(r_) * DM + 4 * lane + 256 * j_); B_[j_] = bf4_to_f32(h_.x, h_.y); } \
            if ((r_) < NP) { const u32x2_t f_ = *(const u32x2_t*)(FOb + (size_t)(r_) * DM + 4 * lane + 256 * j_); A_[j_] = bf4_to_f32(f_.x, f_.y); } \
            else { const float* p_ = PART + (size_t)((r_) - NP) * DM + 4 * lane + 256 * j_; f32x4 a_ = *(const f32x4*)p_; \
                _Pragma("unroll") for (int k_ = 1; k_ < 11; ++k_) a_ += *(const f32x4*)(p_ + (size_t)k_ * 512 * 1024); A_[j_] = a_; } } } while (0)
        int row = gw;
        if (row < NT) P14_LOAD(row, a, b);
        for (; row < NT; row += NGW) {
            f32x4 an[4], bn[4]; const int nr = row + NGW;
            if (nr < NT) P14_LOAD(nr, an, bn);
            float ss = 0.f;
#pragma unroll
            for (int j = 0; j < 4; ++j) ss += a[j][0] * a[j][0] + a[j][1] * a[j][1] + a[j][2] * a[j][2] + a[j][3] * a[j][3];
            const float r = rsqrtf(wave_sum(ss) * (1.f / DM) + EPS);
            float* y = row < NP ? out + O_YP + (size_t)row * DM : out + O_YS + (size_t)(row - NP) * DM;
#pragma unroll
            for (int j = 0; j < 4; ++j) *(f32x4*)(y + 4 * lane + 256 * j) = b[j] + a[j] * r * gp[j];
#pragma unroll
            for (int j = 0; j < 4; ++j) { a[j] = an[j]; b[j] = bn[j]; }
        }
#undef P14_LOAD
    }
#undef IN
#undef SEAM
#undef PHASE_IDS
}
#undef x_prompt
#undef x_sample
#undef mem_prompt
#undef cache_ckv
#undef cache_kpe
#undef page_table
#undef state_ret
#undef cache_mem_k
#undef cache_mem_v
#undef g_mix_pre
#undef g_mix_post
#undef g_ffn_pre
#undef g_ffn_post
#undef g_mem
#undef g_qlat
#undef g_kvlat
#undef w_in
#undef w_uq
#undef w_uk
#undef w_uv
#undef w_mem_k
#undef w_mem_v
#undef w_ret_o
#undef w_mla_o
#undef w_x_o
#undef w_out
#undef w_gate
#undef w_up
#undef w_down
#undef COSA
#undef SINA
#undef COSB
#undef SINB
#undef U
#undef MN
#undef Zb
#undef RQ
#undef RK
#undef CQN
#undef CKVN
#undef KPER
#undef Q
#undef QLAT
#undef QPE
#undef ORETb
#undef OLAT
#undef OX
#undef OMLA
#undef ORETN
#undef ARET
#undef AMLA
#undef AX
#undef MIX
#undef HPb
#undef Hb
#undef F
#undef GU
#undef FOb
#undef WinT
#undef WmkvT
#undef WuqT
#undef WcatT
#undef CATb
#undef WroT
#undef WmoT
#undef WxoT
#undef WoT
#undef WguT
#undef WdT
#undef Ub
#undef MNb
#undef CQNb
#undef ORETNb
#undef OMLAb
#undef OXb
#undef MIXb
#undef Fb
#undef ACTb
#undef WukT
#undef WuvT
#undef CKVNb
#undef KPERb
#undef XQb
#undef MKb
#undef MVT
#undef KN
#undef VT
#undef Qb
#undef RQt
#undef RKt
#undef RKtT
#undef RVT
#undef UT
#undef SPT
#undef QPEb
#undef WukB
#undef PART
#undef SGb
#undef SRGb
#undef T0b
#undef T1b
#undef QLATb
#undef PO
#undef PML
constexpr int N_PHASES = 15;
}

extern "C" void kernel_launch(void* const* d_in, const int* in_sizes, int n_in, void* d_out, int out_size, void* d_ws, size_t ws_size, hipStream_t stream) {
    static int grid = 0;
    if (grid == 0) {
        if (n_in != 29 || (size_t)out_size != O_END || ws_size < WS_END) { fprintf(stderr, "kernel_launch: unexpected shapes: n_in %d out %d ws %zu (need %zu)\n", n_in, out_size, ws_size, (size_t)WS_END); grid = -1; return; }
        int dev = 0, cus = 0, per_cu = 0;
        if (hipGetDevice(&dev) != hipSuccess || hipDeviceGetAttribute(&cus, hipDeviceAttributeMultiprocessorCount, dev) != hipSuccess) { grid = -1; return; }
        if (hipFuncSetAttribute((const void*)fwd_kernel, hipFuncAttributeMaxDynamicSharedMemorySize, LDS_BYTES) != hipSuccess) { fprintf(stderr, "kernel_launch: hipFuncSetAttribute failed\n"); grid = -1; return; }
        if (hipOccupancyMaxActiveBlocksPerMultiprocessor(&per_cu, (const void*)fwd_kernel, NTHREADS, LDS_BYTES) != hipSuccess || per_cu < 1) { fprintf(stderr, "kernel_launch: occupancy query says %d\n", per_cu); per_cu = 1; }
        (void)hipGetLastError();
        grid = cus;
    }
    if (grid < 0) return;
    (void)hipMemsetAsync((char*)d_ws + WS_CTL, 0, CTL_BYTES, stream);
    Args a{};
    for (int i = 0; i < 29; ++i) a.in[i] = (const float*)d_in[i];
    a.out = (float*)d_out; a.ws = (unsigned char*)d_ws;
#if MK_ONE_LAUNCH
    a.ph_lo = 0; a.ph_hi = N_PHASES; a.sub = 0xff;
    hipLaunchKernelGGL(fwd_kernel, dim3(grid), dim3(NTHREADS), LDS_BYTES, stream, a);
#if PROBE_DUP >= 0
    a.ph_lo = PROBE_DUP; a.ph_hi = PROBE_DUP + 1; a.sub = PROBE_SUB;
    hipLaunchKernelGGL(fwd_kernel, dim3(grid), dim3(NTHREADS), LDS_BYTES, stream, a);
#endif
#else
    a.sub = 0xff; for (int p = 0; p < N_PHASES; ++p) { a.ph_lo = p; a.ph_hi = p + 1; hipLaunchKernelGGL(fwd_kernel, dim3(grid), dim3(NTHREADS), LDS_BYTES, stream, a); }
#endif
}
```

Measured before the change: 1.443 ms.

## Rework retention chunk pipeline, batch row-wise norm loads, move weight transposes after GEMM

The retention phase now double-buffers K/V/Q register prefetch two chunks ahead and splits the intra-chunk reduction across both k-halves, with a remapped work order. The row-wise RMSNorm phases (0, 6, 10, 14) batch loads for four rows before computing, to raise memory-level parallelism. Late-use weight transposes move out of phase 0 onto blocks idle after the input GEMM. Sigmoid divisions become hardware reciprocals. Together these aim to hide load latency and shorten the front phase, at the cost of more registers and slightly less precise sigmoid.

```diff
diff --git a/kernel.hip b/kernel.hip
--- a/kernel.hip
+++ b/kernel.hip
@@ -4,6 +4,9 @@
 
 #ifndef PROBE_DUP
 #define PROBE_DUP -1
+#endif
+#ifndef PROBE_REP
+#define PROBE_REP 4
 #endif
 #ifndef PROBE_SUB
 #define PROBE_SUB 0xff
@@ -291,7 +294,7 @@
                 for (int m = 0; m < 4; ++m) { f32x4 v0 = acc[ai][bj][m][0], v1 = acc[ai][bj][m][1];
                     if (kind) {
 #pragma unroll
-                        for (int e = 0; e < 4; ++e) { const float s0 = 1.f / (1.f + __expf(-v0[e])), s1 = 1.f / (1.f + __expf(-v1[e])); v0[e] = kind == 2 ? s0 : v0[e] * s0; v1[e] = kind == 2 ? s1 : v1[e] * s1; } }
+                        for (int e = 0; e < 4; ++e) { const float s0 = __builtin_amdgcn_rcpf(1.f + __expf(-v0[e])), s1 = __builtin_amdgcn_rcpf(1.f + __expf(-v1[e]));        v0[e] = kind == 2 ? s0 : v0[e] * s0; v1[e] = kind == 2 ? s1 : v1[e] * s1; } }
                     u32x4 w; w.x = cvt_pk_bf16(v0[0], v0[1]); w.y = cvt_pk_bf16(v0[2], v0[3]); w.z = cvt_pk_bf16(v1[0], v1[1]); w.w = cvt_pk_bf16(v1[2], v1[3]);
                     *(u32x4*)(dst + (size_t)(row0 + ai * HALF + m * 16) * ld) = w; } }
     }
@@ -338,8 +341,8 @@
             for (int m = 0; m < 4; ++m) { bf16_t* rowp = O + (size_t)(row0 + ai * HALF + m * 16) * ldc + col0;
 #pragma unroll
                 for (int bj = 0; bj < 2; ++bj) { const f32x4 v0 = acc[ai][bj][m][0], v1 = acc[ai][bj][m][1];
-                    const float a0 = v0[0] / (1.f + __expf(-v0[0])) * v0[1], a1 = v0[2] / (1.f + __expf(-v0[2])) * v0[3];
-                    const float a2 = v1[0] / (1.f + __expf(-v1[0])) * v1[1], a3 = v1[2] / (1.f + __expf(-v1[2])) * v1[3];
+                    const float a0 = v0[0] * __builtin_amdgcn_rcpf(1.f + __expf(-v0[0])) * v0[1], a1 = v0[2] * __builtin_amdgcn_rcpf(1.f + __expf(-v0[2])) * v0[3];
+                    const float a2 = v1[0] * __builtin_amdgcn_rcpf(1.f + __expf(-v1[0])) * v1[1], a3 = v1[2] * __builtin_amdgcn_rcpf(1.f + __expf(-v1[2])) * v1[3];
                     u32x2 w; w.x = cvt_pk_bf16(a0, a1); w.y = cvt_pk_bf16(a2, a3);
                     *(u32x2*)(rowp + bj * (HALF / 2)) = w; } }
     }
@@ -886,47 +889,44 @@
     const int q4 = (lane & 15) >> 2, p4 = lane & 3, blk = (lane >> 4) & 1;
     LAS unsigned char* Kt = lds; LAS unsigned char* Vt = lds + KT_B; LAS unsigned char* SPl = Vt + VT_B; LAS float* RED = (LAS float*)(SPl + VT_B);
     static_assert(KT_B + 2 * VT_B + 4 * 16 * 64 * 4 <= MISC_OFF, "ret_fused_phase LDS");
-    for (int it = bid; it < NB * RH * 8; it += G) {
+    for (int v = bid; v < NB * RH * 8; v += G) {
+        const int it = ((v & 7) * 4 + (v >> 6)) * 8 + ((v >> 3) & 7);
         const int ds = it & 7, h = (it >> 3) & 3, b = it >> 5; const float g128 = __expf(128.f * lg_gamma(h));
         f32x16 S;
 #pragma unroll
         for (int i = 0; i < 16; ++i) S[i] = 0.f;
-        u32x4_t kreg[4], vreg;
-#define RF_LOAD(c_) do { const size_t tok0_ = (size_t)b * SEQ + (c_) * 128; \
-            _Pragma("unroll") for (int i_ = 0; i_ < 4; ++i_) { const int p_ = tid + i_ * NTHREADS; kreg[i_] = *(const u32x4_t*)(RKt + (tok0_ + (p_ >> 4)) * 512 + h * RDK + 8 * (p_ & 15)); } \
-            vreg = *(const u32x4_t*)(RVT + (size_t)(h * RDV + 32 * ds + (tid >> 4)) * NT + tok0_ + 8 * (tid & 15)); } while (0)
-#define RF_LOADQ(c_, Q_) do { const bf16_t* qp_ = RQt + ((size_t)b * SEQ + (c_) * 128 + 32 * ib + l31) * 512 + h * RDK + 64 * kh + 8 * hh; _Pragma("unroll") for (int s_ = 0; s_ < 4; ++s_) Q_[s_] = *(const bf16x8*)(qp_ + 16 * s_); } while (0)
-        bf16x8 qf[4], qfn[4];
-        RF_LOAD(0); RF_LOADQ(0, qfn);
+        u32x4_t kregA[4], vregA, kregB[4], vregB;
+        const unsigned voffk = (unsigned)(((tid >> 4) * 512 + 8 * (tid & 15)) * 2), voffv = (unsigned)(((tid >> 4) * NT + 8 * (tid & 15)) * 2), voffq = (unsigned)((l31 * 512 + 8 * hh) * 2), voffo = (unsigned)((l31 * 1024 + 4 * hh) * 2);
+#define RF_LOAD(c_, kreg, vreg) do { const size_t tok0_ = (size_t)b * SEQ + (c_) * 128; const char* kb_ = (const char*)(RKt + tok0_ * 512 + h * RDK); \
+            _Pragma("unroll") for (int i_ = 0; i_ < 4; ++i_) kreg[i_] = *(const u32x4_t*)(kb_ + (size_t)i_ * (32 * 512 * 2) + voffk); \
+            vreg = *(const u32x4_t*)((const char*)(RVT + (size_t)(h * RDV + 32 * ds) * NT + tok0_) + voffv); } while (0)
+#define RF_LOADQ(c_, Q_) do { const char* qb_ = (const char*)(RQt + ((size_t)b * SEQ + (c_) * 128 + 32 * ib) * 512 + h * RDK + 64 * kh); _Pragma("unroll") for (int s_ = 0; s_ < 4; ++s_) Q_[s_] = *(const bf16x8*)(qb_ + 32 * s_ + voffq); } while (0)
+        bf16x8 qf[4], qfnA[4], qfnB[4];
+        RF_LOAD(0, kregA, vregA); RF_LOADQ(0, qfnA); RF_LOAD(1, kregB, vregB); RF_LOADQ(1, qfnB);
         __syncthreads();
         for (int i = tid; i < VT_B / 16; i += NTHREADS) *(LAS u32x4_t*)(SPl + i * 16) = (u32x4_t){0u, 0u, 0u, 0u};
-        u32x2_t opk[4] = {{0u, 0u}, {0u, 0u}, {0u, 0u}, {0u, 0u}};
-#define RF_FLUSH(c_) do { if (kh == 0) { bf16_t* orow_ = ORETb + ((size_t)b * SEQ + (c_) * 128 + 32 * ib + l31) * 1024 + h * RDV + 32 * ds + 4 * hh; \
-            _Pragma("unroll") for (int g_ = 0; g_ < 4; ++g_) *(u32x2_t*)(orow_ + 8 * g_) = opk[g_]; } } while (0)
-#pragma unroll 1
-        for (int c = 0; c < NCH; ++c) {
-            const size_t tok0 = (size_t)b * SEQ + c * 128; (void)tok0;
+        u32x2_t opk[2] = {{0u, 0u}, {0u, 0u}};
+#define RF_FLUSH(c_) do { char* ob_ = (char*)(ORETb + ((size_t)b * SEQ + (c_) * 128 + 32 * ib) * 1024 + h * RDV + 32 * ds + 16 * kh); \
+            *(u32x2_t*)(ob_ + voffo) = opk[0]; *(u32x2_t*)(ob_ + 16 + voffo) = opk[1]; } while (0)
+        auto chunk = [&](const int c, u32x4_t (&kreg)[4], u32x4_t& vreg, bf16x8 (&qfn)[4]) __attribute__((always_inline)) {
 #pragma unroll
             for (int i = 0; i < 4; ++i) { const int p = tid + i * NTHREADS; *(LAS u32x4_t*)(Kt + ((p >> 4) * PITCH + 8 * (p & 15)) * 2) = kreg[i]; }
             *(LAS u32x4_t*)(Vt + ((tid >> 4) * PITCH + 8 * (tid & 15)) * 2) = vreg;
 #pragma unroll
             for (int s_ = 0; s_ < 4; ++s_) qf[s_] = qfn[s_];
             __syncthreads();
-            if (c > 0) RF_FLUSH(c - 1);
-            if (c + 1 < NCH) { RF_LOAD(c + 1); RF_LOADQ(c + 1, qfn); }
-            f32x16 o, o1;
-#pragma unroll
-            for (int i = 0; i < 16; ++i) { o[i] = 0.f; o1[i] = 0.f; }
+            RF_FLUSH(c > 0 ? c - 1 : 0);
+            { const int cn = c + 2 < NCH ? c + 2 : NCH - 1; RF_LOAD(cn, kreg, vreg); RF_LOADQ(cn, qfn); }
+            f32x16 o;
+#pragma unroll
+            for (int i = 0; i < 16; ++i) o[i] = 0.f;
 #pragma unroll 1
             for (int jb = 0; jb <= ib; ++jb) {
-                f32x16 x, x1;
-#pragma unroll
-                for (int i = 0; i < 16; ++i) { x[i] = 0.f; x1[i] = 0.f; }
-#pragma unroll
-                for (int s_ = 0; s_ < 2; ++s_) { const LAS unsigned char* kp_ = Kt + ((32 * jb + l31) * PITCH + 64 * kh + 16 * s_ + 8 * hh) * 2;
-                    x = MFMA32(*(const LAS bf16x8*)kp_, qf[s_], x); x1 = MFMA32(*(const LAS bf16x8*)(kp_ + 64), qf[s_ + 2], x1); }
-#pragma unroll
-                for (int i = 0; i < 16; ++i) x[i] += x1[i];
+                f32x16 x;
+#pragma unroll
+                for (int i = 0; i < 16; ++i) x[i] = 0.f;
+#pragma unroll
+                for (int s_ = 0; s_ < 4; ++s_) { const bf16x8 kf = *(const LAS bf16x8*)(Kt + ((32 * jb + l31) * PITCH + 64 * kh + 16 * s_ + 8 * hh) * 2); x = MFMA32(kf, qf[s_], x); }
                 if (jb == ib) {
 #pragma unroll
                     for (int i = 0; i < 16; ++i) x[i] = (crow(i, hh) <= l31) ? x[i] : 0.f;
@@ -936,44 +936,38 @@
                     u32x4_t pk; pk.x = cvtpk(x[8 * s2 + 0], x[8 * s2 + 1]); pk.y = cvtpk(x[8 * s2 + 2], x[8 * s2 + 3]); pk.z = cvtpk(x[8 * s2 + 4], x[8 * s2 + 5]); pk.w = cvtpk(x[8 * s2 + 6], x[8 * s2 + 7]);
                     const LAS unsigned char* vp = Vt + (l31 * PITCH + 32 * jb + 16 * s2 + 4 * hh) * 2;
                     const s16x4 lo = *(const LAS s16x4*)vp, hi = *(const LAS s16x4*)(vp + 16);
-                    if (s2 == 0) o = MFMA32(__builtin_shufflevector(lo, hi, 0, 1, 2, 3, 4, 5, 6, 7), __builtin_bit_cast(bf16x8, pk), o);
-                    else o1 = MFMA32(__builtin_shufflevector(lo, hi, 0, 1, 2, 3, 4, 5, 6, 7), __builtin_bit_cast(bf16x8, pk), o1); }
+                    o = MFMA32(__builtin_shufflevector(lo, hi, 0, 1, 2, 3, 4, 5, 6, 7), __builtin_bit_cast(bf16x8, pk), o); }
             }
 #pragma unroll
-            for (int s_ = 0; s_ < 2; ++s_) { const LAS unsigned char* sp_ = SPl + (l31 * PITCH + 64 * kh + 16 * s_ + 8 * hh) * 2;
-                o = MFMA32(*(const LAS bf16x8*)sp_, qf[s_], o); o1 = MFMA32(*(const LAS bf16x8*)(sp_ + 64), qf[s_ + 2], o1); }
-#pragma unroll
-            for (int i = 0; i < 16; ++i) o[i] += o1[i];
-            if (kh == 1) {
-#pragma unroll
-                for (int i = 0; i < 16; ++i) RED[(ib * 16 + i) * 64 + lane] = o[i];
-            }
+            for (int s_ = 0; s_ < 4; ++s_) { const bf16x8 sf = *(const LAS bf16x8*)(SPl + (l31 * PITCH + 64 * kh + 16 * s_ + 8 * hh) * 2); o = MFMA32(sf, qf[s_], o); }
+#pragma unroll
+            for (int i = 0; i < 8; ++i) RED[((ib * 2 + kh) * 8 + i) * 64 + lane] = kh ? o[i] : o[8 + i];
             if (w < 4) {
-                f32x16 u, u1;
-#pragma unroll
-                for (int i = 0; i < 16; ++i) { u[i] = 0.f; u1[i] = 0.f; }
+                f32x16 u;
+#pragma unroll
+                for (int i = 0; i < 16; ++i) u[i] = 0.f;
 #pragma unroll
                 for (int s_ = 0; s_ < 8; ++s_) { const LAS unsigned char* a_ = Kt + ((16 * s_ + 4 * hh + q4) * PITCH + 32 * w + 16 * blk + 4 * p4) * 2;
                     const s16x4 alo = vtr(a_), ahi = vtr(a_ + 8 * PITCH * 2);
                     const LAS unsigned char* vp = Vt + (l31 * PITCH + 16 * s_ + 4 * hh) * 2;
                     const s16x4 blo = *(const LAS s16x4*)vp, bhi = *(const LAS s16x4*)(vp + 16);
-                    if (s_ & 1) u1 = MFMA32(__builtin_shufflevector(alo, ahi, 0, 1, 2, 3, 4, 5, 6, 7), __builtin_shufflevector(blo, bhi, 0, 1, 2, 3, 4, 5, 6, 7), u1);
-                    else u = MFMA32(__builtin_shufflevector(alo, ahi, 0, 1, 2, 3, 4, 5, 6, 7), __builtin_shufflevector(blo, bhi, 0, 1, 2, 3, 4, 5, 6, 7), u); }
-#pragma unroll
-                for (int i = 0; i < 16; ++i) S[i] = S[i] * g128 + (u[i] + u1[i]);
+                    u = MFMA32(__builtin_shufflevector(alo, ahi, 0, 1, 2, 3, 4, 5, 6, 7), __builtin_shufflevector(blo, bhi, 0, 1, 2, 3, 4, 5, 6, 7), u); }
+#pragma unroll
+                for (int i = 0; i < 16; ++i) S[i] = S[i] * g128 + u[i];
             }
             __syncthreads();
-            if (kh == 0) {
-#pragma unroll
-                for (int g = 0; g < 4; ++g) { const float o0 = o[4 * g + 0] + RED[(ib * 16 + 4 * g + 0) * 64 + lane], o1 = o[4 * g + 1] + RED[(ib * 16 + 4 * g + 1) * 64 + lane],
-                                                       o2 = o[4 * g + 2] + RED[(ib * 16 + 4 * g + 2) * 64 + lane], o3 = o[4 * g + 3] + RED[(ib * 16 + 4 * g + 3) * 64 + lane];
-                    opk[g] = (u32x2_t){cvtpk(o0, o1), cvtpk(o2, o3)}; }
-            }
+#pragma unroll
+            for (int g = 0; g < 2; ++g) { const LAS float* rp = RED + ((ib * 2 + (kh ^ 1)) * 8 + 4 * g) * 64 + lane;
+                const float o0 = (kh ? o[8 + 4 * g + 0] : o[4 * g + 0]) + rp[0], o1 = (kh ? o[8 + 4 * g + 1] : o[4 * g + 1]) + rp[64], o2 = (kh ? o[8 + 4 * g + 2] : o[4 * g + 2]) + rp[128], o3 = (kh ? o[8 + 4 * g + 3] : o[4 * g + 3]) + rp[192];
+                opk[g] = (u32x2_t){cvtpk(o0, o1), cvtpk(o2, o3)}; }
             if (w < 4) {
 #pragma unroll
                 for (int g = 0; g < 4; ++g) *(LAS u32x2_t*)(SPl + (l31 * PITCH + 32 * w + 8 * g + 4 * hh) * 2) = (u32x2_t){cvtpk(S[4 * g + 0] * g128, S[4 * g + 1] * g128), cvtpk(S[4 * g + 2] * g128, S[4 * g + 3] * g128)};
             }
-        }
+                };
+        static_assert(NCH % 2 == 0, "chunk pairs");
+#pragma unroll 1
+        for (int c = 0; c < NCH; c += 2) { chunk(c, kregA, vregA, qfnA); chunk(c + 1, kregB, vregB, qfnB); }
         RF_FLUSH(NCH - 1);
 #undef RF_LOAD
 #undef RF_LOADQ
@@ -1141,23 +1135,24 @@
 #pragma unroll 1
         for (int pass = 0; pass < 2; ++pass) {
             const int nrows = pass ? NB * NMEM : NT; const float* gsrc = pass ? g_mem : g_mix_pre; bf16_t* dst = pass ? MNb : Ub;
-            f32x4 a[4];
 #define P0_SRC(r_) (pass ? mem_prompt + (size_t)(r_) * DM : (r_) < NP ? x_prompt + (size_t)(r_) * DM : x_sample + (size_t)((r_) - NP) * DM)
 #define P0_LOAD(r_, A_) do { const float* s_ = P0_SRC(r_); _Pragma("unroll") for (int j_ = 0; j_ < 4; ++j_) A_[j_] = *(const f32x4*)(s_ + 4 * lane + 256 * j_); } while (0)
-            int row = gw;
-            if (row < nrows) P0_LOAD(row, a);
+            f32x4 gv[4];
+#pragma unroll
+            for (int j = 0; j < 4; ++j) gv[j] = *(const f32x4*)(gsrc + 4 * lane + 256 * j);
 #pragma unroll 1
-            for (; row < nrows; row += NGW) {
-                f32x4 an[4]; const int nr = row + NGW;
-                if (nr < nrows) P0_LOAD(nr, an);
-                float ss = 0.f;
-#pragma unroll
-                for (int j = 0; j < 4; ++j) ss += a[j][0] * a[j][0] + a[j][1] * a[j][1] + a[j][2] * a[j][2] + a[j][3] * a[j][3];
-                const float r = rsqrtf(wave_sum(ss) * (1.f / DM) + EPS);
-#pragma unroll
-                for (int j = 0; j < 4; ++j) { const f32x4 v = a[j] * r * *(const f32x4*)(gsrc + 4 * lane + 256 * j); *(u32x2_t*)(dst + (size_t)row * DM + 4 * lane + 256 * j) = (u32x2_t){cvtpk(v[0], v[1]), cvtpk(v[2], v[3])}; }
-#pragma unroll
-                for (int j = 0; j < 4; ++j) a[j] = an[j];
+            for (int row0 = gw; row0 < nrows; row0 += 4 * NGW) {
+                f32x4 a[4][4];
+#pragma unroll
+                for (int k = 0; k < 4; ++k) { const int r = row0 + k * NGW; if (r < nrows) P0_LOAD(r, a[k]); }
+#pragma unroll
+                for (int k = 0; k < 4; ++k) { const int r = row0 + k * NGW;
+                    if (r < nrows) { float ss = 0.f;
+#pragma unroll
+                        for (int j = 0; j < 4; ++j) ss += a[k][j][0] * a[k][j][0] + a[k][j][1] * a[k][j][1] + a[k][j][2] * a[k][j][2] + a[k][j][3] * a[k][j][3];
+                        const float rs = rsqrtf(wave_sum(ss) * (1.f / DM) + EPS);
+#pragma unroll
+                        for (int j = 0; j < 4; ++j) { const f32x4 v = a[k][j] * rs * gv[j]; *(u32x2_t*)(dst + (size_t)r * DM + 4 * lane + 256 * j) = (u32x2_t){cvtpk(v[0], v[1]), cvtpk(v[2], v[3])}; } } }
             }
 #undef P0_LOAD
 #undef P0_SRC
@@ -1171,13 +1166,6 @@
             transpose_w(w_mem_k, 1024, 256, WmkvT, 1024, 0, scr, gw, NGW, lane, rot);
             transpose_w(w_mem_v, 1024, 256, WmkvT, 1024, 256, scr, gw, NGW, lane, rot);
             transpose_w(w_uq, QL, 1536, WuqT, QL, 0, scr, gw, NGW, lane, rot);
-            transpose_w(w_ret_o, 1024, 1024, WcatT, CATLD, 0, scr, gw, NGW, lane, rot);
-            transpose_w(w_mla_o, 1024, 1024, WcatT + 1024, CATLD, 0, scr, gw, NGW, lane, rot);
-            transpose_w(w_x_o, 256, 1024, WcatT + 2048, CATLD, 0, scr, gw, NGW, lane, rot);
-            transpose_w(w_out, 1024, 1024, WoT, 1024, 0, scr, gw, NGW, lane, rot);
-            transpose_w(w_gate, 1024, DFF, WguT, 1024, 0, scr, gw, NGW, lane, rot, 2);
-            transpose_w(w_up, 1024, DFF, WguT, 1024, 1, scr, gw, NGW, lane, rot, 2);
-            transpose_w(w_down, DFF, 1024, WdT, DFF, 0, scr, gw, NGW, lane, rot);
             for (int hh = 0; hh < MH; ++hh) { transpose_w(w_uk + (size_t)hh * KVL * DNOPE, KVL, DNOPE, WukT, KVL, hh * DNOPE, scr, gw, NGW, lane, rot);
                                               transpose_w(w_uv + (size_t)hh * KVL * DVH, KVL, DVH, WuvT, KVL, hh * DVH, scr, gw, NGW, lane, rot); }
         }
@@ -1188,18 +1176,27 @@
         { pg8::Gemm g{Ub, WinT, NT + NB * NMEM, ZLD + 512, 1024, 1024, 1024}; pg8::P1Order S; S.init(G, bid); pg8::EpiP1 E{Zb, ZLD, out + O_MKP, out + O_MVP, SRGb, SGb, C_RG, C_G};
           pg8::gemm_phase<pg8::EpiP1, pg8::P1Order, true, true>(ldsb, g, S, E); }
         __syncthreads();
+        if (bid >= 72 || G != 256) {
+            const int fb = G == 256 ? bid - 72 : bid, FG = G == 256 ? G - 72 : G; const int lane = threadIdx.x & 63, wave = threadIdx.x >> 6, gw = fb * NWAVES + wave, NGW = FG * NWAVES;
+            LAS float* scr = lds + wave * (64 * 33);
+            int rot = 0;
+            transpose_w(w_gate, 1024, DFF, WguT, 1024, 0, scr, gw, NGW, lane, rot, 2);
+            transpose_w(w_up, 1024, DFF, WguT, 1024, 1, scr, gw, NGW, lane, rot, 2);
+            transpose_w(w_down, DFF, 1024, WdT, DFF, 0, scr, gw, NGW, lane, rot);
+            transpose_w(w_ret_o, 1024, 1024, WcatT, CATLD, 0, scr, gw, NGW, lane, rot);
+            transpose_w(w_mla_o, 1024, 1024, WcatT + 1024, CATLD, 0, scr, gw, NGW, lane, rot);
+            transpose_w(w_x_o, 256, 1024, WcatT + 2048, CATLD, 0, scr, gw, NGW, lane, rot);
+            transpose_w(w_out, 1024, 1024, WoT, 1024, 0, scr, gw, NGW, lane, rot);
+        }
+        __syncthreads();
         { pg8::Gemm g{WinT + (size_t)C_RV * 1024, Ub, 1024, NP, 1024, 1024, 1024}; pg8::StaticOrder S; S.init(1024, NP, G, bid); pg8::EpiBf16S E{RVT, NT};
           GEMM_PHASE(pg8::EpiBf16S, ldsb, g, S, E); }
     }
     SEAM(1);
     if (IN(2)) { PHASE_IDS
-        const int ntile = NP / 64, nwork = ntile + (NS + 63) / 64;
-        for (int wk = bid; wk < nwork; wk += G) {
-            const bool prompt = wk < ntile; const int row_base = prompt ? wk * 64 : NP + (wk - ntile) * 64;
-            __syncthreads();
+        {   constexpr int row_base = 0;
             {
                 const int hq = lane >> 4, f4 = (lane & 15) * 4;
-                u32x2_t q1, q2, k1, k2, cv, p1, p2; u32x4_t cq8; f32x4 ca, sa, cb, sb; int p;
 #define P2_LOAD(r_, Q1_, Q2_, K1_, K2_, CQ_, CV_, P1_, P2_, CA_, SA_, CB_, SB_, P_) do { const bf16_t* z_ = Zb + (size_t)(row_base + (r_)) * ZLD; P_ = pos_index(row_base + (r_)); \
                 Q1_ = *(const u32x2_t*)(z_ + C_RQ + hq * RDK + f4); Q2_ = *(const u32x2_t*)(z_ + C_RQ + hq * RDK + 64 + f4); K1_ = *(const u32x2_t*)(z_ + C_RK + hq * RDK + f4); K2_ = *(const u32x2_t*)(z_ + C_RK + hq * RDK + 64 + f4); \
                 CQ_ = (u32x4_t){0u, 0u, 0u, 0u}; if (lane < 48) CQ_ = *(const u32x4_t*)(z_ + C_CQ + 8 * lane); CV_ = *(const u32x2_t*)(z_ + C_CKV + 4 * lane); \
@@ -1208,12 +1205,17 @@
                 CA_ = *(const f32x4*)(COSA + P_ * 64 + f4); SA_ = *(const f32x4*)(SINA + P_ * 64 + f4); } while (0)
 #define BLO(x_) __builtin_bit_cast(float, (x_) << 16)
 #define BHI(x_) __builtin_bit_cast(float, (x_) & 0xffff0000u)
-                int r = wave;
-                P2_LOAD(r, q1, q2, k1, k2, cq8, cv, p1, p2, ca, sa, cb, sb, p);
-                for (; r < 64; r += NWAVES) {
-                    u32x2_t q1n, q2n, k1n, k2n, cvn, p1n, p2n; u32x4_t cq8n; f32x4 can, san, cbn, sbn; int pn;
-                    if (r + NWAVES < 64) P2_LOAD(r + NWAVES, q1n, q2n, k1n, k2n, cq8n, cvn, p1n, p2n, can, san, cbn, sbn, pn);
-                    const int row = row_base + r; const int il = p & 127;
+                struct P2Row { u32x2_t q1, q2, k1, k2, cv, p1, p2; u32x4_t cq8; f32x4 ca, sa, cb, sb; int p; };
+#pragma unroll 1
+                for (int row0 = gw; row0 < NT; row0 += 4 * NGW) {
+                    P2Row R[4];
+#pragma unroll
+                    for (int k = 0; k < 4; ++k) { const int r = row0 + k * NGW; if (r < NT) P2_LOAD(r, R[k].q1, R[k].q2, R[k].k1, R[k].k2, R[k].cq8, R[k].cv, R[k].p1, R[k].p2, R[k].ca, R[k].sa, R[k].cb, R[k].sb, R[k].p); }
+#pragma unroll
+                    for (int k = 0; k < 4; ++k) { const int r = row0 + k * NGW;
+                    if (r < NT) {
+                    const u32x2_t q1 = R[k].q1, q2 = R[k].q2, k1 = R[k].k1, k2 = R[k].k2, cv = R[k].cv, p1 = R[k].p1, p2 = R[k].p2; const u32x4_t cq8 = R[k].cq8; const f32x4 ca = R[k].ca, sa = R[k].sa, cb = R[k].cb, sb = R[k].sb; const int p = R[k].p;
+                    const int row = row_base + r; const int il = p & 127; const bool prompt = row < NP;
                     {
                         const float x1q[4] = {BLO(q1.x), BHI(q1.x), BLO(q1.y), BHI(q1.y)}, x2q[4] = {BLO(q2.x), BHI(q2.x), BLO(q2.y), BHI(q2.y)};
                         const float x1k[4] = {BLO(k1.x), BHI(k1.x), BLO(k1.y), BHI(k1.y)}, x2k[4] = {BLO(k2.x), BHI(k2.x), BLO(k2.y), BHI(k2.y)};
@@ -1248,7 +1250,7 @@
                         const float rr = rsqrtf(wave_sum(v_[0] * v_[0] + v_[1] * v_[1] + v_[2] * v_[2] + v_[3] * v_[3]) * (1.f / KVL) + EPS);
                         const f32x4 g0 = *(const f32x4*)(g_kvlat + 4 * lane); const f32x4 o_ = {v_[0] * rr * g0[0], v_[1] * rr * g0[1], v_[2] * rr * g0[2], v_[3] * rr * g0[3]};
                         float* ockv = row < NP ? out + O_CKVP + (size_t)row * KVL : out + O_CKVS + (size_t)(row - NP) * KVL;
-                        *(f32x4*)(ockv + 4 * lane) = o_; *(f32x4*)(CKVN + (size_t)row * KVL + 4 * lane) = o_;
+                        *(f32x4*)(ockv + 4 * lane) = o_; if (!prompt) *(f32x4*)(CKVN + (size_t)row * KVL + 4 * lane) = o_;
                         *(u32x2_t*)(CKVNb + (size_t)row * KVL + 4 * lane) = (u32x2_t){cvtpk(o_[0], o_[1]), cvtpk(o_[2], o_[3])};
                     }
                     if (lane < 8) {
@@ -1256,12 +1258,12 @@
                         f32x4 o1, o2;
 #pragma unroll
                         for (int e = 0; e < 4; ++e) { o1[e] = x1[e] * cb[e] - x2[e] * sb[e]; o2[e] = x1[e] * sb[e] + x2[e] * cb[e]; }
-                        *(f32x4*)(KPER + (size_t)row * DROPE + 4 * lane) = o1; *(f32x4*)(KPER + (size_t)row * DROPE + 32 + 4 * lane) = o2;
+                        if (!prompt) { *(f32x4*)(KPER + (size_t)row * DROPE + 4 * lane) = o1; *(f32x4*)(KPER + (size_t)row * DROPE + 32 + 4 * lane) = o2; }
                         float* okpe = row < NP ? out + O_KPEP + (size_t)row * DROPE : out + O_KPES + (size_t)(row - NP) * DROPE;
                         *(f32x4*)(okpe + 4 * lane) = o1; *(f32x4*)(okpe + 32 + 4 * lane) = o2;
                         *(u32x2_t*)(KPERb + (size_t)row * DROPE + 4 * lane) = (u32x2_t){cvtpk(o1[0], o1[1]), cvtpk(o1[2], o1[3])}; *(u32x2_t*)(KPERb + (size_t)row * DROPE + 32 + 4 * lane) = (u32x2_t){cvtpk(o2[0], o2[1]), cvtpk(o2[2], o2[3])};
                     }
-                    q1 = q1n; q2 = q2n; k1 = k1n; k2 = k2n; cq8 = cq8n; cv = cvn; p1 = p1n; p2 = p2n; ca = can; sa = san; cb = cbn; sb = sbn; p = pn;
+                    } }
                 }
 #undef P2_LOAD
             }
@@ -1283,20 +1285,21 @@
     if (IN(4)) { PHASE_IDS
         {
             const int hd = lane >> 3, f4 = (lane & 7) * 4;
-            u32x2_t x1, x2; f32x4 cb, sb;
 #define P4_LOAD(r_, X1_, X2_, C_, S_) do { const bf16_t* q_ = Qb + (size_t)(r_) * 1536 + hd * DQH + DNOPE + f4; X1_ = *(const u32x2_t*)q_; X2_ = *(const u32x2_t*)(q_ + 32); \
             const int p_ = pos_index(r_); C_ = *(const f32x4*)(COSB + p_ * 32 + f4); S_ = *(const f32x4*)(SINB + p_ * 32 + f4); } while (0)
-            int row = gw;
-            if (row < NT) P4_LOAD(row, x1, x2, cb, sb);
-            for (; row < NT; row += NGW) {
-                u32x2_t x1n, x2n; f32x4 cbn, sbn; const int nr = row + NGW;
-                if (nr < NT) P4_LOAD(nr, x1n, x2n, cbn, sbn);
-                const float a0 = __builtin_bit_cast(float, x1.x << 16), a1 = __builtin_bit_cast(float, x1.x & 0xffff0000u), a2 = __builtin_bit_cast(float, x1.y << 16), a3 = __builtin_bit_cast(float, x1.y & 0xffff0000u);
-                const float b0 = __builtin_bit_cast(float, x2.x << 16), b1 = __builtin_bit_cast(float, x2.x & 0xffff0000u), b2 = __builtin_bit_cast(float, x2.y << 16), b3 = __builtin_bit_cast(float, x2.y & 0xffff0000u);
-                bf16_t* o_ = QPEb + (size_t)row * 512 + hd * DROPE + f4;
-                *(u32x2_t*)o_ = (u32x2_t){cvtpk(a0 * cb[0] - b0 * sb[0], a1 * cb[1] - b1 * sb[1]), cvtpk(a2 * cb[2] - b2 * sb[2], a3 * cb[3] - b3 * sb[3])};
-                *(u32x2_t*)(o_ + 32) = (u32x2_t){cvtpk(a0 * sb[0] + b0 * cb[0], a1 * sb[1] + b1 * cb[1]), cvtpk(a2 * sb[2] + b2 * cb[2], a3 * sb[3] + b3 * cb[3])};
-                x1 = x1n; x2 = x2n; cb = cbn; sb = sbn;
+#pragma unroll 1
+            for (int row0 = gw; row0 < NT; row0 += 4 * NGW) {
+                u32x2_t x1[4], x2[4]; f32x4 cb[4], sb[4];
+#pragma unroll
+                for (int k = 0; k < 4; ++k) { const int r = row0 + k * NGW; if (r < NT) P4_LOAD(r, x1[k], x2[k], cb[k], sb[k]); }
+#pragma unroll
+                for (int k = 0; k < 4; ++k) { const int r = row0 + k * NGW;
+                    if (r < NT) {
+                        const float a0 = __builtin_bit_cast(float, x1[k].x << 16), a1 = __builtin_bit_cast(float, x1[k].x & 0xffff0000u), a2 = __builtin_bit_cast(float, x1[k].y << 16), a3 = __builtin_bit_cast(float, x1[k].y & 0xffff0000u);
+                        const float b0 = __builtin_bit_cast(float, x2[k].x << 16), b1 = __builtin_bit_cast(float, x2[k].x & 0xffff0000u), b2 = __builtin_bit_cast(float, x2[k].y << 16), b3 = __builtin_bit_cast(float, x2[k].y & 0xffff0000u);
+                        bf16_t* o_ = QPEb + (size_t)r * 512 + hd * DROPE + f4;
+                        *(u32x2_t*)o_ = (u32x2_t){cvtpk(a0 * cb[k][0] - b0 * sb[k][0], a1 * cb[k][1] - b1 * sb[k][1]), cvtpk(a2 * cb[k][2] - b2 * sb[k][2], a3 * cb[k][3] - b3 * sb[k][3])};
+                        *(u32x2_t*)(o_ + 32) = (u32x2_t){cvtpk(a0 * sb[k][0] + b0 * cb[k][0], a1 * sb[k][1] + b1 * cb[k][1]), cvtpk(a2 * sb[k][2] + b2 * cb[k][2], a3 * sb[k][3] + b3 * cb[k][3])}; } }
             }
 #undef P4_LOAD
         }
@@ -1322,7 +1325,8 @@
     SEAM(4);
     if (IN(5)) { PHASE_IDS
         auto compute_units = [&]() __attribute__((always_inline)) {
-        if (args.sub & 2) for (int it = bid; it < NB * MH * 4; it += G) {
+        if (args.sub & 2) for (int v = bid; v < NB * MH * 4; v += G) {
+            const int it = ((v & 7) * 8 + (v >> 5)) * 4 + ((v >> 3) & 3);
             const int pr = __builtin_amdgcn_readfirstlane(it & 3), hh = __builtin_amdgcn_readfirstlane((it >> 2) & 7), b = __builtin_amdgcn_readfirstlane(it >> 5);
 #pragma unroll 1
             for (int half = 0; half < 2; ++half) { const int qb = __builtin_amdgcn_readfirstlane(half ? pr : 7 - pr); const size_t row0 = (size_t)b * SEQ + qb * 256;
@@ -1493,27 +1497,23 @@
             }
         }
         {
-            f32x4 a[4]; u32x2_t gz[4];
-#define P6_LOAD(r_, A_, B_) do { _Pragma("unroll") for (int j_ = 0; j_ < 4; ++j_) { { const u32x2_t o_ = *(const u32x2_t*)(ORETb + (size_t)(r_) * 1024 + 4 * lane + 256 * j_); A_[j_] = bf4_to_f32(o_.x, o_.y); } \
-                                                                              B_[j_] = *(const u32x2_t*)(SRGb + (size_t)(r_) * 1024 + 4 * lane + 256 * j_); } } while (0)
-            int row = gw;
-            if (row < NT) P6_LOAD(row, a, gz);
-            for (; row < NT; row += NGW) {
-                f32x4 an[4]; u32x2_t gn[4]; const int nr = row + NGW;
-                if (nr < NT) P6_LOAD(nr, an, gn);
-#pragma unroll
-                for (int j = 0; j < 4; ++j) {
-                    const float ss = wave_sum(a[j][0] * a[j][0] + a[j][1] * a[j][1] + a[j][2] * a[j][2] + a[j][3] * a[j][3]);
-                    const float r = rsqrtf(ss * (1.f / RDV) + EPS);
-                    float o_[4];
-#pragma unroll
-                    for (int e = 0; e < 4; ++e) { const unsigned gw_ = e < 2 ? gz[j].x : gz[j].y; o_[e] = __builtin_bit_cast(float, (e & 1) ? (gw_ & 0xffff0000u) : (gw_ << 16)) * a[j][e] * r; }
-                    *(u32x2_t*)(CATb + (size_t)row * CATLD + 4 * lane + 256 * j) = (u32x2_t){cvtpk(o_[0], o_[1]), cvtpk(o_[2], o_[3])};
-                }
-#pragma unroll
-                for (int j = 0; j < 4; ++j) { a[j] = an[j]; gz[j] = gn[j]; }
+#pragma unroll 1
+            for (int row0 = gw; row0 < NT; row0 += 4 * NGW) {
+                u32x2_t oa[4][4], gz[4][4];
+#pragma unroll
+                for (int k = 0; k < 4; ++k) { const int r = row0 + k * NGW;
+                    if (r < NT) {
+#pragma unroll
+                        for (int j = 0; j < 4; ++j) { oa[k][j] = *(const u32x2_t*)(ORETb + (size_t)r * 1024 + 4 * lane + 256 * j); gz[k][j] = *(const u32x2_t*)(SRGb + (size_t)r * 1024 + 4 * lane + 256 * j); } } }
+#pragma unroll
+                for (int k = 0; k < 4; ++k) { const int r = row0 + k * NGW;
+                    if (r < NT) {
+#pragma unroll
+                        for (int j = 0; j < 4; ++j) { const f32x4 a = bf4_to_f32(oa[k][j].x, oa[k][j].y), g_ = bf4_to_f32(gz[k][j].x, gz[k][j].y);
+                            const float ss = wave_sum(a[0] * a[0] + a[1] * a[1] + a[2] * a[2] + a[3] * a[3]);
+                            const float rr = rsqrtf(ss * (1.f / RDV) + EPS);
+                            *(u32x2_t*)(CATb + (size_t)r * CATLD + 4 * lane + 256 * j) = (u32x2_t){cvtpk(g_[0] * a[0] * rr, g_[1] * a[1] * rr), cvtpk(g_[2] * a[2] * rr, g_[3] * a[3] * rr)}; } } }
             }
-#undef P6_LOAD
         }
     }
     SEAM(6);
@@ -1544,18 +1544,10 @@
         { pg8::Gemm g2{MIXb, WoT, NT, 1024, 256, 1024, 1024, 256}; pg8::SplitOrder SS{4, bid}; pg8::EpiPart E2{PART}; GEMM_SPLIT(ldsb, g2, SS, E2); } }
     SEAM(9);
     if (IN(10)) { PHASE_IDS
-        f32x4 gp[4], gf[4], a[4], b[4];
+        f32x4 gp[4], gf[4];
 #pragma unroll
         for (int j = 0; j < 4; ++j) { gp[j] = *(const f32x4*)(g_mix_post + 4 * lane + 256 * j); gf[j] = *(const f32x4*)(g_ffn_pre + 4 * lane + 256 * j); }
-#define P10_LOAD(r_, A_, B_) do { const float* xr_ = (r_) < NP ? x_prompt + (size_t)(r_) * DM : x_sample + (size_t)((r_) - NP) * DM; \
-        _Pragma("unroll") for (int j_ = 0; j_ < 4; ++j_) { B_[j_] = *(const f32x4*)(xr_ + 4 * lane + 256 * j_); \
-            if ((r_) < NP) { const u32x2_t h_ = *(const u32x2_t*)(HPb + (size_t)(r_) * DM + 4 * lane + 256 * j_); A_[j_] = bf4_to_f32(h_.x, h_.y); } \
-            else { const float* p_ = PART + (size_t)((r_) - NP) * DM + 4 * lane + 256 * j_; A_[j_] = (*(const f32x4*)p_ + *(const f32x4*)(p_ + 512 * 1024)) + (*(const f32x4*)(p_ + 2 * 512 * 1024) + *(const f32x4*)(p_ + 3 * 512 * 1024)); } } } while (0)
-        int row = gw;
-        if (row < NT) P10_LOAD(row, a, b);
-        for (; row < NT; row += NGW) {
-            f32x4 an[4], bn[4]; const int nr = row + NGW;
-            if (nr < NT) P10_LOAD(nr, an, bn);
+        auto finish_row = [&](const int row, f32x4 (&a)[4], const f32x4 (&b)[4]) __attribute__((always_inline)) {
             float ss = 0.f;
 #pragma unroll
             for (int j = 0; j < 4; ++j) ss += a[j][0] * a[j][0] + a[j][1] * a[j][1] + a[j][2] * a[j][2] + a[j][3] * a[j][3];
@@ -1566,10 +1558,28 @@
             r = rsqrtf(wave_sum(ss) * (1.f / DM) + EPS);
 #pragma unroll
             for (int j = 0; j < 4; ++j) { const f32x4 f_ = a[j] * r * gf[j]; *(u32x2_t*)(Fb + (size_t)row * DM + 4 * lane + 256 * j) = (u32x2_t){cvtpk(f_[0], f_[1]), cvtpk(f_[2], f_[3])}; }
-#pragma unroll
-            for (int j = 0; j < 4; ++j) { a[j] = an[j]; b[j] = bn[j]; }
-        }
-#undef P10_LOAD
+        };
+#pragma unroll 1
+        for (int row0 = gw; row0 < NP; row0 += 4 * NGW) {
+            u32x2_t hp[4][4]; f32x4 xb[4][4];
+#pragma unroll
+            for (int k = 0; k < 4; ++k) { const int r = row0 + k * NGW;
+                if (r < NP) {
+#pragma unroll
+                    for (int j = 0; j < 4; ++j) { hp[k][j] = *(const u32x2_t*)(HPb + (size_t)r * DM + 4 * lane + 256 * j); xb[k][j] = *(const f32x4*)(x_prompt + (size_t)r * DM + 4 * lane + 256 * j); } } }
+#pragma unroll
+            for (int k = 0; k < 4; ++k) { const int r = row0 + k * NGW;
+                if (r < NP) { f32x4 a[4];
+#pragma unroll
+                    for (int j = 0; j < 4; ++j) a[j] = bf4_to_f32(hp[k][j].x, hp[k][j].y);
+                    finish_row(r, a, xb[k]); } }
+        }
+        for (int r = NP + gw; r < NT; r += NGW) { f32x4 a[4], b[4];
+#pragma unroll
+            for (int j = 0; j < 4; ++j) { const float* p_ = PART + (size_t)(r - NP) * DM + 4 * lane + 256 * j;
+                a[j] = (*(const f32x4*)p_ + *(const f32x4*)(p_ + 512 * 1024)) + (*(const f32x4*)(p_ + 2 * 512 * 1024) + *(const f32x4*)(p_ + 3 * 512 * 1024));
+                b[j] = *(const f32x4*)(x_sample + (size_t)(r - NP) * DM + 4 * lane + 256 * j); }
+            finish_row(r, a, b); }
     }
     SEAM(10);
     if (IN(11)) {
@@ -1583,29 +1593,37 @@
         { pg8::Gemm g2{ACTb, WdT, NT, 1024, 256, DFF, DFF, 256}; pg8::SplitOrder SS{11, bid}; pg8::EpiPart E2{PART}; GEMM_SPLIT(ldsb, g2, SS, E2); } }
     SEAM(13);
     if (IN(14)) { PHASE_IDS
-        f32x4 gp[4], a[4], b[4];
+        f32x4 gp[4];
 #pragma unroll
         for (int j = 0; j < 4; ++j) gp[j] = *(const f32x4*)(g_ffn_post + 4 * lane + 256 * j);
-#define P14_LOAD(r_, A_, B_) do { _Pragma("unroll") for (int j_ = 0; j_ < 4; ++j_) { { const u32x2_t h_ = *(const u32x2_t*)(Hb + (size_t)(r_) * DM + 4 * lane + 256 * j_); B_[j_] = bf4_to_f32(h_.x, h_.y); } \
-            if ((r_) < NP) { const u32x2_t f_ = *(const u32x2_t*)(FOb + (size_t)(r_) * DM + 4 * lane + 256 * j_); A_[j_] = bf4_to_f32(f_.x, f_.y); } \
-            else { const float* p_ = PART + (size_t)((r_) - NP) * DM + 4 * lane + 256 * j_; f32x4 a_ = *(const f32x4*)p_; \
-                _Pragma("unroll") for (int k_ = 1; k_ < 11; ++k_) a_ += *(const f32x4*)(p_ + (size_t)k_ * 512 * 1024); A_[j_] = a_; } } } while (0)
-        int row = gw;
-        if (row < NT) P14_LOAD(row, a, b);
-        for (; row < NT; row += NGW) {
-            f32x4 an[4], bn[4]; const int nr = row + NGW;
-            if (nr < NT) P14_LOAD(nr, an, bn);
-            float ss = 0.f;
-#pragma unroll
-            for (int j = 0; j < 4; ++j) ss += a[j][0] * a[j][0] + a[j][1] * a[j][1] + a[j][2] * a[j][2] + a[j][3] * a[j][3];
-            const float r = rsqrtf(wave_sum(ss) * (1.f / DM) + EPS);
-            float* y = row < NP ? out + O_YP + (size_t)row * DM : out + O_YS + (size_t)(row - NP) * DM;
-#pragma unroll
-            for (int j = 0; j < 4; ++j) *(f32x4*)(y + 4 * lane + 256 * j) = b[j] + a[j] * r * gp[j];
-#pragma unroll
-            for (int j = 0; j < 4; ++j) { a[j] = an[j]; b[j] = bn[j]; }
-        }
-#undef P14_LOAD
+#pragma unroll 1
+        for (int row0 = gw; row0 < NP; row0 += 4 * NGW) {
+            u32x2_t fa[4][4], hb[4][4];
+#pragma unroll
+            for (int k = 0; k < 4; ++k) { const int r = row0 + k * NGW;
+                if (r < NP) {
+#pragma unroll
+                    for (int j = 0; j < 4; ++j) { fa[k][j] = *(const u32x2_t*)(FOb + (size_t)r * DM + 4 * lane + 256 * j); hb[k][j] = *(const u32x2_t*)(Hb + (size_t)r * DM + 4 * lane + 256 * j); } } }
+#pragma unroll
+            for (int k = 0; k < 4; ++k) { const int r = row0 + k * NGW;
+                if (r < NP) { f32x4 a[4]; float ss = 0.f;
+#pragma unroll
+                    for (int j = 0; j < 4; ++j) { a[j] = bf4_to_f32(fa[k][j].x, fa[k][j].y); ss += a[j][0] * a[j][0] + a[j][1] * a[j][1] + a[j][2] * a[j][2] + a[j][3] * a[j][3]; }
+                    const float rs = rsqrtf(wave_sum(ss) * (1.f / DM) + EPS);
+                    float* y = out + O_YP + (size_t)r * DM;
+#pragma unroll
+                    for (int j = 0; j < 4; ++j) *(f32x4*)(y + 4 * lane + 256 * j) = bf4_to_f32(hb[k][j].x, hb[k][j].y) + a[j] * rs * gp[j]; } }
+        }
+        for (int r = NP + gw; r < NT; r += NGW) { f32x4 a[4]; float ss = 0.f;
+#pragma unroll
+            for (int j = 0; j < 4; ++j) { const float* p_ = PART + (size_t)(r - NP) * DM + 4 * lane + 256 * j; f32x4 a_ = *(const f32x4*)p_;
+#pragma unroll
+                for (int k_ = 1; k_ < 11; ++k_) a_ += *(const f32x4*)(p_ + (size_t)k_ * 512 * 1024);
+                a[j] = a_; ss += a_[0] * a_[0] + a_[1] * a_[1] + a_[2] * a_[2] + a_[3] * a_[3]; }
+            const float rs = rsqrtf(wave_sum(ss) * (1.f / DM) + EPS);
+            float* y = out + O_YS + (size_t)(r - NP) * DM;
+#pragma unroll
+            for (int j = 0; j < 4; ++j) { const u32x2_t h_ = *(const u32x2_t*)(Hb + (size_t)r * DM + 4 * lane + 256 * j); *(f32x4*)(y + 4 * lane + 256 * j) = bf4_to_f32(h_.x, h_.y) + a[j] * rs * gp[j]; } }
     }
 #undef IN
 #undef SEAM
@@ -1739,7 +1757,7 @@
     hipLaunchKernelGGL(fwd_kernel, dim3(grid), dim3(NTHREADS), LDS_BYTES, stream, a);
 #if PROBE_DUP >= 0
     a.ph_lo = PROBE_DUP; a.ph_hi = PROBE_DUP + 1; a.sub = PROBE_SUB;
-    hipLaunchKernelGGL(fwd_kernel, dim3(grid), dim3(NTHREADS), LDS_BYTES, stream, a);
+    for (int r = 0; r < PROBE_REP; ++r) hipLaunchKernelGGL(fwd_kernel, dim3(grid), dim3(NTHREADS), LDS_BYTES, stream, a);
 #endif
 #else
     a.sub = 0xff; for (int p = 0; p < N_PHASES; ++p) { a.ph_lo = p; a.ph_hi = p + 1; hipLaunchKernelGGL(fwd_kernel, dim3(grid), dim3(NTHREADS), LDS_BYTES, stream, a); }
```

Result: faster. 1.387 ms (-3.9%).
